# Kernel optimization log

Hardware: AMD Instinct MI355X
Metric: run time of the kernel (lower is better)

The kernel has to match this reference:

```python
"""One inference step of a hybrid recurrent decoder trunk (DEPTH layers), prompt group and sample group sharing the same weights.

Layer (pre-norm, adaLN-conditioned on a per-sequence vector c):
  m   = silu(c) @ w_ada + b_ada -> shift1, scale1, gate1, shift2, scale2, gate2
  h   = RMSNorm(x) * (1 + scale1) + shift1
  p   = h @ w_in            single combined projection; columns = [RWKV-7 r,k,v,w-lora,a-lora,g-lora | GDN q,k,v,z,beta,alpha | merge gates A,B]
  yA  = RWKV-7 time mixing (token shift on its projected columns, data-dependent decay, vector-valued delta state update)
  yB  = gated DeltaNet (causal depthwise conv width 4 on q/k/v, per-head decay, chunked exact delta rule, gated RMSNorm)
  x   = x + gate1 * ((sigmoid(pA) * (yA @ w_out_a) + sigmoid(pB) * (yB @ w_out_b)) @ w_out)
  x   = x + gate2 * (relu(RMSNorm'(x) @ w_up)^2 @ w_down)     (with adaLN shift2/scale2)
final RMSNorm.

Inputs: x_prompt (BATCH, SEQ, D_MODEL); x_sample (DEC_BATCH, DEC_SEQ, D_MODEL);
  state_rwkv_wkv (DEPTH, DEC_BATCH, R_HEADS, R_HEAD, R_HEAD)  [value, key] matrix state
  state_rwkv_shift (DEPTH, DEC_BATCH, R_COLS)  projected RWKV columns of the last token
  state_gdn (DEPTH, DEC_BATCH, G_HEADS, G_HEAD, G_HEAD)  [key, value] matrix state
  state_gdn_conv (DEPTH, DEC_BATCH, G_CONV-1, 3*G_WIDTH)  last pre-conv q/k/v rows
  c_prompt (BATCH, D_MODEL); c_sample (DEC_BATCH, D_MODEL); then weights (leading DEPTH axis).
Output tuple:
  (y_prompt (BATCH, SEQ, D_MODEL), y_sample (DEC_BATCH, DEC_SEQ, D_MODEL),
   prompt_rwkv_wkv (DEPTH, BATCH, R_HEADS, R_HEAD, R_HEAD), prompt_rwkv_shift (DEPTH, BATCH, R_COLS),
   prompt_gdn (DEPTH, BATCH, G_HEADS, G_HEAD, G_HEAD), prompt_gdn_conv (DEPTH, BATCH, G_CONV-1, 3*G_WIDTH),
   sample_rwkv_wkv, sample_rwkv_shift, sample_gdn, sample_gdn_conv  (same layouts, leading DEC_BATCH))
"""
import jax, jax.numpy as jnp
from jax import lax

D_MODEL = 4096
BATCH = 4
SEQ = 2048
DEPTH = 1
DEC_BATCH = 128
DEC_SEQ = 4

R_WIDTH = D_MODEL // 2
R_HEAD = 64
R_HEADS = R_WIDTH // R_HEAD
R_DECAY_LORA = 64
R_AAA_LORA = 64
R_GATE_LORA = 256
R_COLS = 3 * R_WIDTH + R_DECAY_LORA + R_AAA_LORA + R_GATE_LORA
RWKV_GN_EPS = 64e-5
G_WIDTH = D_MODEL // 2
G_HEAD = 128
G_HEADS = G_WIDTH // G_HEAD
G_CONV = 4
G_CHUNK = 64
G_CONV_COLS = 3 * G_WIDTH
G_COLS = G_CONV_COLS + G_WIDTH + 2 * G_HEADS
MERGE_COLS = 2 * D_MODEL
IN_COLS = R_COLS + G_COLS + MERGE_COLS
D_FF = 4 * D_MODEL
NORM_EPS = 1e-6


R_SPLITS = (R_WIDTH, 2 * R_WIDTH, 3 * R_WIDTH, 3 * R_WIDTH + R_DECAY_LORA,
            3 * R_WIDTH + R_DECAY_LORA + R_AAA_LORA)
G_SPLITS = (G_CONV_COLS, G_CONV_COLS + G_WIDTH, G_CONV_COLS + G_WIDTH + G_HEADS)


def rms_norm(x, w, eps=NORM_EPS):
    xf = x.astype(jnp.float32)
    y = xf * lax.rsqrt(jnp.mean(xf * xf, axis=-1, keepdims=True) + eps)
    return (y * w.astype(jnp.float32)).astype(x.dtype)


def l2_normalize(x, eps=1e-6):
    xf = x.astype(jnp.float32)
    return xf * lax.rsqrt(jnp.sum(xf * xf, axis=-1, keepdims=True) + eps)


def adaln_params(c, w_ada, b_ada):
    m = jax.nn.silu(c) @ w_ada + b_ada
    return [t[:, None, :] for t in jnp.split(m, 6, axis=-1)]


def rwkv7_recurrence(r, w, k, v, kk, a, S0):
    def step(S, inp):
        r_t, w_t, k_t, v_t, kk_t, a_t = inp
        sa = jnp.einsum('bhvk,bhk->bhv', S, -kk_t)
        S = (S * w_t[:, :, None, :] + sa[..., None] * (kk_t * a_t)[:, :, None, :]
             + v_t[..., None] * k_t[:, :, None, :])
        return S, jnp.einsum('bhvk,bhk->bhv', S, r_t)
    xs = tuple(jnp.moveaxis(t, 1, 0) for t in (r, w, k, v, kk, a))
    S, o = lax.scan(step, S0.astype(jnp.float32), xs)
    return jnp.moveaxis(o, 0, 1), S


def rwkv7_branch(pr, shift_prev, S0, lw):
    B, T, _ = pr.shape
    f32 = jnp.float32
    prev = jnp.concatenate([shift_prev[:, None, :].astype(pr.dtype), pr[:, :-1]], axis=1)
    xs = pr + (prev - pr) * lw['r_mu']
    r, k, v, dw, da, dg = jnp.split(xs, R_SPLITS, axis=-1)
    log_w = -jax.nn.softplus(-(lw['r_w0'] + jnp.tanh(dw) @ lw['r_w_w2']).astype(f32)) - 0.5
    w = jnp.exp(-jnp.exp(log_w))
    a = jax.nn.sigmoid((lw['r_a0'] + da @ lw['r_w_a2']).astype(f32))
    g = (jax.nn.sigmoid(dg) @ lw['r_w_g2']).astype(f32)
    heads = lambda t: t.astype(f32).reshape(B, T, R_HEADS, R_HEAD)
    r, k, v, w, a = heads(r), heads(k), heads(v), heads(w), heads(a)
    kk = l2_normalize(k * lw['r_k_k'].reshape(R_HEADS, R_HEAD))
    k = k * (1.0 + (a - 1.0) * lw['r_k_a'].reshape(R_HEADS, R_HEAD))
    o, S = rwkv7_recurrence(r, w, k, v, kk, a, S0)
    mu = jnp.mean(o, axis=-1, keepdims=True)
    var = jnp.mean(jnp.square(o - mu), axis=-1, keepdims=True)
    o = ((o - mu) * lax.rsqrt(var + RWKV_GN_EPS)).reshape(B, T, R_WIDTH)
    o = o * lw['r_lnx_w'] + lw['r_lnx_b']
    bonus = jnp.sum(r * k * lw['r_r_k'], axis=-1, keepdims=True) * v
    o = (o + bonus.reshape(B, T, R_WIDTH)) * g
    return o.astype(pr.dtype), S, pr[:, -1]


def gated_delta_chunked(q, k, v, log_alpha, beta, S0):
    B, T, H, Dk = q.shape
    Dv = v.shape[-1]
    C = min(G_CHUNK, T)
    n = -(-T // C)
    pad = n * C - T

    def prep(t):
        t = jnp.pad(t, [(0, 0), (0, pad)] + [(0, 0)] * (t.ndim - 2))
        t = t.reshape((B, n, C) + t.shape[2:])
        return jnp.moveaxis(jnp.moveaxis(t, 3, 2), 1, 0)

    q, k, v, la, bt = prep(q), prep(k), prep(v), prep(log_alpha), prep(beta)
    g = jnp.cumsum(la, axis=-1)
    idx = jnp.arange(C)
    causal = idx[:, None] >= idx[None, :]
    strict = idx[:, None] > idx[None, :]
    decay = jnp.exp(jnp.where(causal, g[..., :, None] - g[..., None, :], -jnp.inf))
    kb = k * bt[..., None]
    L = jnp.where(strict, jnp.einsum('nbhcd,nbhsd->nbhcs', kb, k) * decay, 0.0)
    eye = jnp.eye(C, dtype=jnp.float32)
    Tm = lax.linalg.triangular_solve(eye + L, jnp.broadcast_to(eye, L.shape), left_side=True,
                                     lower=True, unit_diagonal=True)
    u = Tm @ (v * bt[..., None])
    wk = Tm @ (kb * jnp.exp(g)[..., None])
    attn = jnp.where(causal, jnp.einsum('nbhcd,nbhsd->nbhcs', q, k) * decay, 0.0)
    q_g = q * jnp.exp(g)[..., None]
    g_last = g[..., -1:]
    k_tail = k * jnp.exp(g_last - g)[..., None]
    chunk_decay = jnp.exp(g_last)[..., None]

    def step(S, inp):
        u_i, w_i, qg_i, at_i, kt_i, cd_i = inp
        v_new = u_i - w_i @ S
        o_i = qg_i @ S + at_i @ v_new
        S = S * cd_i + jnp.swapaxes(kt_i, -1, -2) @ v_new
        return S, o_i

    S, o = lax.scan(step, S0.astype(jnp.float32), (u, wk, q_g, attn, k_tail, chunk_decay))
    o = jnp.moveaxis(jnp.moveaxis(o, 0, 1), 2, 3).reshape(B, n * C, H, Dv)[:, :T]
    return o, S


def gdn_branch(pg, conv_prev, S0, lw):
    B, T, _ = pg.shape
    f32 = jnp.float32
    qkv, z, b_raw, a_raw = jnp.split(pg, G_SPLITS, axis=-1)
    full = jnp.concatenate([conv_prev.astype(qkv.dtype), qkv], axis=1)
    cw = lw['g_conv_w']
    conv = full[:, 0:T] * cw[0]
    for i in range(1, G_CONV):
        conv = conv + full[:, i:i + T] * cw[i]
    q, k, v = jnp.split(jax.nn.silu(conv), 3, axis=-1)
    heads = lambda t: t.reshape(B, T, G_HEADS, G_HEAD)
    q = l2_normalize(heads(q)) * (G_HEAD ** -0.5)
    k = l2_normalize(heads(k))
    v = heads(v).astype(f32)
    beta = jax.nn.sigmoid(b_raw.astype(f32))
    log_alpha = -jnp.exp(lw['g_a_log'].astype(f32)) * jax.nn.softplus(a_raw.astype(f32) + lw['g_dt_bias'])
    o, S = gated_delta_chunked(q, k, v, log_alpha, beta, S0)
    o = o * lax.rsqrt(jnp.mean(o * o, axis=-1, keepdims=True) + NORM_EPS) * lw['g_norm_w']
    o = o * jax.nn.silu(heads(z).astype(f32))
    return o.reshape(B, T, G_WIDTH).astype(pg.dtype), S, full[:, -(G_CONV - 1):]


def trunk_layer(x, c, wkv0, shift0, gdn0, conv0, lw):
    sh1, sc1, gt1, sh2, sc2, gt2 = adaln_params(c, lw['w_ada'], lw['b_ada'])
    h = rms_norm(x, lw['norm1_w']) * (1.0 + sc1) + sh1
    p = h @ lw['w_in']
    pr, pg, pm = jnp.split(p, (R_COLS, R_COLS + G_COLS), axis=-1)
    ya, wkv, shift = rwkv7_branch(pr, shift0, wkv0, lw)
    yb, gdn, conv = gdn_branch(pg, conv0, gdn0, lw)
    gate_a, gate_b = jnp.split(jax.nn.sigmoid(pm), 2, axis=-1)
    merged = gate_a * (ya @ lw['w_out_a']) + gate_b * (yb @ lw['w_out_b'])
    x = x + gt1 * (merged @ lw['w_out'])
    h2 = rms_norm(x, lw['norm2_w']) * (1.0 + sc2) + sh2
    x = x + gt2 * (jnp.square(jax.nn.relu(h2 @ lw['w_up'])) @ lw['w_down'])
    return x, (wkv, shift, gdn, conv)


def run_group(x, c, wkv0, shift0, gdn0, conv0, layers, final_norm_w):
    new = []
    for l in range(DEPTH):
        x, st = trunk_layer(x, c, wkv0[l], shift0[l], gdn0[l], conv0[l], layers[l])
        new.append(st)
    y = rms_norm(x, final_norm_w)
    return y, [jnp.stack([s[i] for s in new]) for i in range(4)]


def setup_inputs(seed: int = 0) -> dict:
    key = jax.random.key(seed)
    ks = list(jax.random.split(key, 48))
    f32 = jnp.float32
    nrm = lambda shape, s=1.0: s * jax.random.normal(ks.pop(), shape, f32)
    uni = lambda shape, lo, hi: jax.random.uniform(ks.pop(), shape, f32, lo, hi)
    L = DEPTH
    inp = {}
    inp['x_prompt'] = nrm((BATCH, SEQ, D_MODEL))
    inp['x_sample'] = nrm((DEC_BATCH, DEC_SEQ, D_MODEL))
    inp['state_rwkv_wkv'] = nrm((L, DEC_BATCH, R_HEADS, R_HEAD, R_HEAD), 0.5)
    inp['state_rwkv_shift'] = nrm((L, DEC_BATCH, R_COLS))
    inp['state_gdn'] = nrm((L, DEC_BATCH, G_HEADS, G_HEAD, G_HEAD), 0.5)
    inp['state_gdn_conv'] = nrm((L, DEC_BATCH, G_CONV - 1, G_CONV_COLS))
    inp['c_prompt'] = nrm((BATCH, D_MODEL))
    inp['c_sample'] = nrm((DEC_BATCH, D_MODEL))
    inp['norm1_w'] = 1.0 + nrm((L, D_MODEL), 0.01)
    inp['norm2_w'] = 1.0 + nrm((L, D_MODEL), 0.01)
    inp['w_ada'] = nrm((L, D_MODEL, 6 * D_MODEL), D_MODEL ** -0.5)
    inp['b_ada'] = nrm((L, 6 * D_MODEL), 0.01)
    inp['w_in'] = nrm((L, D_MODEL, IN_COLS), D_MODEL ** -0.5)
    inp['r_mu'] = uni((L, R_COLS), 0.0, 1.0)
    inp['r_w0'] = uni((L, R_WIDTH), -4.0, 1.0)
    inp['r_w_w2'] = nrm((L, R_DECAY_LORA, R_WIDTH), R_DECAY_LORA ** -0.5)
    inp['r_a0'] = nrm((L, R_WIDTH), 0.1)
    inp['r_w_a2'] = nrm((L, R_AAA_LORA, R_WIDTH), R_AAA_LORA ** -0.5)
    inp['r_w_g2'] = nrm((L, R_GATE_LORA, R_WIDTH), R_GATE_LORA ** -0.5)
    inp['r_k_k'] = 0.85 + nrm((L, R_WIDTH), 0.1)
    inp['r_k_a'] = 1.0 + nrm((L, R_WIDTH), 0.1)
    inp['r_r_k'] = nrm((L, R_HEADS, R_HEAD), 0.1)
    inp['r_lnx_w'] = 1.0 + nrm((L, R_WIDTH), 0.01)
    inp['r_lnx_b'] = nrm((L, R_WIDTH), 0.01)
    inp['g_conv_w'] = nrm((L, G_CONV, G_CONV_COLS), G_CONV ** -0.5)
    inp['g_a_log'] = jnp.log(uni((L, G_HEADS), 1.0, 16.0))
    inp['g_dt_bias'] = jnp.log(jnp.expm1(uni((L, G_HEADS), 0.001, 0.1)))
    inp['g_norm_w'] = 1.0 + nrm((L, G_HEAD), 0.01)
    inp['w_out_a'] = nrm((L, R_WIDTH, D_MODEL), R_WIDTH ** -0.5)
    inp['w_out_b'] = nrm((L, G_WIDTH, D_MODEL), G_WIDTH ** -0.5)
    inp['w_out'] = nrm((L, D_MODEL, D_MODEL), D_MODEL ** -0.5)
    inp['w_up'] = nrm((L, D_MODEL, D_FF), D_MODEL ** -0.5)
    inp['w_down'] = nrm((L, D_FF, D_MODEL), D_FF ** -0.5)
    inp['final_norm_w'] = 1.0 + nrm((D_MODEL,), 0.01)
    return inp


def reference(x_prompt, x_sample, state_rwkv_wkv, state_rwkv_shift, state_gdn, state_gdn_conv,
              c_prompt, c_sample, norm1_w, norm2_w, w_ada, b_ada, w_in, r_mu, r_w0, r_w_w2, r_a0,
              r_w_a2, r_w_g2, r_k_k, r_k_a, r_r_k, r_lnx_w, r_lnx_b, g_conv_w, g_a_log, g_dt_bias,
              g_norm_w, w_out_a, w_out_b, w_out, w_up, w_down, final_norm_w):
    layers = [dict(norm1_w=norm1_w[l], norm2_w=norm2_w[l], w_ada=w_ada[l], b_ada=b_ada[l],
                   w_in=w_in[l], r_mu=r_mu[l], r_w0=r_w0[l], r_w_w2=r_w_w2[l], r_a0=r_a0[l],
                   r_w_a2=r_w_a2[l], r_w_g2=r_w_g2[l], r_k_k=r_k_k[l], r_k_a=r_k_a[l],
                   r_r_k=r_r_k[l], r_lnx_w=r_lnx_w[l], r_lnx_b=r_lnx_b[l], g_conv_w=g_conv_w[l],
                   g_a_log=g_a_log[l], g_dt_bias=g_dt_bias[l], g_norm_w=g_norm_w[l],
                   w_out_a=w_out_a[l], w_out_b=w_out_b[l], w_out=w_out[l], w_up=w_up[l],
                   w_down=w_down[l]) for l in range(DEPTH)]
    bp = x_prompt.shape[0]
    y_prompt, (p_wkv, p_shift, p_gdn, p_conv) = run_group(
        x_prompt, c_prompt,
        jnp.zeros((DEPTH, bp, R_HEADS, R_HEAD, R_HEAD), jnp.float32),
        jnp.zeros((DEPTH, bp, R_COLS), x_prompt.dtype),
        jnp.zeros((DEPTH, bp, G_HEADS, G_HEAD, G_HEAD), jnp.float32),
        jnp.zeros((DEPTH, bp, G_CONV - 1, G_CONV_COLS), x_prompt.dtype),
        layers, final_norm_w)
    y_sample, (s_wkv, s_shift, s_gdn, s_conv) = run_group(
        x_sample, c_sample, state_rwkv_wkv, state_rwkv_shift, state_gdn, state_gdn_conv,
        layers, final_norm_w)
    return (y_prompt, y_sample, p_wkv, p_shift, p_gdn, p_conv, s_wkv, s_shift, s_gdn, s_conv)
```

## Files before the change

### kernel.hip

```cpp
#include <hip/hip_runtime.h>
#include <cstdio>
#include <cstdint>

#ifndef MK_PER_PHASE
#define MK_PER_PHASE 0
#endif

#define GAS __attribute__((address_space(1)))
#define LAS __attribute__((address_space(3)))
typedef unsigned short bf16_t;
typedef short bf16x8 __attribute__((ext_vector_type(8)));
typedef float f32x4 __attribute__((ext_vector_type(4)));
typedef float f32x2 __attribute__((ext_vector_type(2)));
typedef unsigned u32x4 __attribute__((ext_vector_type(4)));
typedef unsigned u32x2 __attribute__((ext_vector_type(2)));

constexpr int D = 4096, NPROMPT = 8192, NSAMP = 512, MTOK = NPROMPT + NSAMP;
constexpr int TP = 2048, TS = 4, BP = 4, BS = 128, NSEQ = BP + BS;
constexpr int RW = 2048, RH = 64, RHEADS = 32, RCOLS = 6528;
constexpr int GW = 2048, GH = 128, GHEADS = 16, GCONV = 6144;
constexpr int INCOLS = 22944, LDP = 23040;
constexpr int PC_G = 6528, PC_Z = 6528 + 6144, PC_BETA = 14720, PC_ALPHA = 14736, PC_GA = 14848, PC_GB = 14848 + 4096;
constexpr int DFF = 16384, NMOD = 6 * D;
constexpr int LORA_K = 384, LORA_N = 6144;
constexpr int RREC = 384, GREC = 400, GRB = 784;
constexpr size_t O_Y = 0, O_PWKV = 35651584, O_PSHIFT = 36175872, O_PGDN = 36201984, O_PCONV = 37250560, O_SWKV = 37324288, O_SSHIFT = 54101504, O_SGDN = 54937088, O_SCONV = 88491520, O_END = 90850816;

constexpr size_t MiB = 1u << 20;
constexpr size_t WS_CTL = 0, CTL_ZERO_BYTES = 1 * MiB;
constexpr size_t WS_WOAB = 2 * MiB, WS_WOUT = 34 * MiB, WS_WUP = 66 * MiB, WS_WDOWN = 194 * MiB, WS_MOD = 322 * MiB, WS_WLORA = 346 * MiB, WS_ALORA = 351 * MiB;
constexpr size_t WS_H = 358 * MiB, WS_P = 426 * MiB, WS_X = 809 * MiB;
constexpr size_t WS_WADA = WS_X, WS_AADA = WS_X + 192 * MiB, WS_WIN = WS_X + 194 * MiB;
constexpr size_t WS_LWAG = WS_X, WS_RSCAN = WS_X + 204 * MiB, WS_GSCAN = WS_X + 612 * MiB, WS_OA = WS_X + 825 * MiB, WS_OB = WS_H;
constexpr size_t WS_BON = WS_X + 893 * MiB;
constexpr size_t WS_YAB = WS_GSCAN, WS_MERGED = WS_GSCAN + 68 * MiB, WS_X1 = WS_X, WS_U = WS_RSCAN, WS_X2 = WS_RSCAN + 272 * MiB;
constexpr size_t WS_END = 1728 * MiB;
static_assert(WS_OA + (size_t)MTOK * 2048 * 4 <= WS_END && WS_GSCAN + (size_t)MTOK * 16 * GREC * 4 <= WS_OA && WS_RSCAN + (size_t)MTOK * 32 * RREC * 4 <= WS_GSCAN && WS_LWAG + (size_t)MTOK * LORA_N * 4 <= WS_RSCAN, "ws map A");
static_assert(WS_WIN + (size_t)LDP * D * 2 <= WS_END && WS_P + (size_t)MTOK * LDP * 2 <= WS_X && WS_H + (size_t)MTOK * D * 2 <= WS_P && WS_X2 + (size_t)MTOK * D * 4 <= WS_GSCAN && WS_U + (size_t)MTOK * DFF * 2 <= WS_X2, "ws map B");

constexpr int RING_BYTES = 131072, MISC_OFF = RING_BYTES + 320, LDS_BYTES = 147456;
constexpr int NWAVES = 8, NTHREADS = 512;

__device__ __forceinline__ unsigned f2bf(float f) { unsigned u = __builtin_bit_cast(unsigned, f); return (u + 0x7fffu + ((u >> 16) & 1u)) >> 16; }
__device__ __forceinline__ float bf2f(unsigned short b) { return __builtin_bit_cast(float, ((unsigned)b) << 16); }
__device__ __forceinline__ unsigned pk2(float lo, float hi) { return f2bf(lo) | (f2bf(hi) << 16); }
__device__ __forceinline__ float bflo(unsigned w) { return __builtin_bit_cast(float, w << 16); }
__device__ __forceinline__ float bfhi(unsigned w) { return __builtin_bit_cast(float, w & 0xffff0000u); }
__device__ __forceinline__ unsigned cvt2(float lo, float hi);
__device__ __forceinline__ f32x4 cvt4(u32x2 w) { return (f32x4){bflo(w.x), bfhi(w.x), bflo(w.y), bfhi(w.y)}; }
__device__ __forceinline__ float wave_sum(float v) {
#pragma unroll
    for (int o = 1; o < 64; o <<= 1) v += __shfl_xor(v, o);
    return v;
}
template <int CTRL> __device__ __forceinline__ float dppf(float x) { return __builtin_bit_cast(float, __builtin_amdgcn_mov_dpp(__builtin_bit_cast(int, x), CTRL, 0xf, 0xf, true)); }
__device__ __forceinline__ float row16_sum(float x) { x += dppf<0x128>(x); x += dppf<0x124>(x); x += dppf<0x122>(x); x += dppf<0x121>(x); return x; }
__device__ __forceinline__ float sigmoidf_(float x) { return 1.0f / (1.0f + __expf(-x)); }
__device__ __forceinline__ float fsig(float x) { return __builtin_amdgcn_rcpf(1.0f + __builtin_amdgcn_exp2f(x * -1.4426950408889634f)); }
__device__ __forceinline__ float softplusf_(float y) { return fmaxf(y, 0.f) + log1pf(__expf(-fabsf(y))); }
__device__ __forceinline__ int seq_of_row(int m) { return m < NPROMPT ? (m >> 11) : 4 + ((m - NPROMPT) >> 2); }

namespace pg8 {
constexpr int BM = 256, BK = 64, HALF = 128, HTB = HALF * BK * 2, STAGE_BYTES = 8 * HTB, NXCD = 8, WGM = 8;
__host__ __device__ __forceinline__ int lds_byte(int r, int c) { const int st = r >> 3, rr = r & 7, ch = c >> 3; return st * 1024 + rr * 128 + ((ch ^ ((rr >> 1) << 1)) << 4) + (c & 7) * 2; }
__host__ __device__ __forceinline__ void stage_rc(int b, int& R, int& C) { const int st = b / 1024, sb = b % 1024, rr = sb / 128, chs = (sb % 128) / 16, ch = chs ^ ((rr >> 1) << 1); R = st * 8 + rr; C = ch * 8 + (sb % 16) / 2; }
__host__ __device__ __forceinline__ int perm32(int rho) { const int n = rho >> 4, i = rho & 15; return 8 * (i >> 2) + 4 * n + (i & 3); }

struct Unit { int pm, pn, koff, nt, fin; };
struct Gemm { const bf16_t* A; const bf16_t* Bt; int lda, ldb; };

__device__ __forceinline__ void tile_of(int L, int nM, int nN, int& pm, int& pn) {
    const int nwg = nM * nN; int wgid = L; { const int q = nwg / NXCD, r = nwg % NXCD, xcd = wgid % NXCD, off = wgid / NXCD; wgid = (xcd < r ? xcd * (q + 1) : r * (q + 1) + (xcd - r) * q) + off; }
    const int nig = WGM * nN, gid = wgid / nig, fm = gid * WGM, gsz = (nM - fm) < WGM ? (nM - fm) : WGM;
    pm = fm + ((wgid % nig) % gsz); pn = (wgid % nig) / gsz;
}
template <int SPLIT> struct TileOrder {
    int nM, nN, lim, G, c, nt; bool chain = false;
    __device__ void init(int nM_, int nN_, int G_, int c_, int nt_, int lim_ = 0) { nM = nM_; nN = nN_; lim = lim_ ? lim_ : nM * nN; G = G_; c = c_; nt = nt_; }
    __device__ bool next(int i, Unit& u) const {
        const int ti = i / SPLIT, hf = i % SPLIT;
        const long L = (long)ti * G + c; if (L >= lim) return false;
        tile_of((int)L, nM, nN, u.pm, u.pn); u.nt = nt; u.koff = hf * nt * BK * 2; u.fin = chain ? (hf == SPLIT - 1) : 1; return true;
    }
};
struct OneUnit { Unit u; __device__ bool next(int i, Unit& o) const { if (i) return false; o = u; return true; } };

__device__ __forceinline__ unsigned cvt_pk_bf16(float lo, float hi) { unsigned r; asm volatile("v_cvt_pk_bf16_f32 %0, %1, %2" : "=v"(r) : "v"(lo), "v"(hi)); return r; }

#define ACC_T f32x4 (&acc)[2][2][4][2]
#define FOR_AIM _Pragma("unroll") for (int ai = 0; ai < 2; ++ai) _Pragma("unroll") for (int m = 0; m < 4; ++m)
#define FOR_BJN _Pragma("unroll") for (int bj = 0; bj < 2; ++bj) _Pragma("unroll") for (int n = 0; n < 2; ++n)

struct EpiF32Bias {
    static constexpr bool PERM = false, HAS_MID = false;
    float* C; int ldc; const float* bias;
    __device__ __forceinline__ void mid(ACC_T, const Unit&, int, int, int, int) const {}
    __device__ __forceinline__ void operator()(ACC_T, const Unit& u, int wr, int wc, int fr, int fq) const {
        const int row0 = u.pm * BM + wr * 64 + fr, col0 = u.pn * BM + wc * 32 + 4 * fq;
        f32x4 bv[2][2];
        FOR_BJN bv[bj][n] = *(const f32x4*)(bias + col0 + bj * HALF + n * 16);
        FOR_AIM { float* rowp = C + (size_t)(row0 + ai * HALF + m * 16) * ldc + col0;
            FOR_BJN *(f32x4*)(rowp + bj * HALF + n * 16) = acc[ai][bj][m][n] + bv[bj][n]; }
    }
};
template <int ACT  > struct EpiBf16 {
    static constexpr bool PERM = true, HAS_MID = false;
    bf16_t* O; int ldc;
    __device__ __forceinline__ void mid(ACC_T, const Unit&, int, int, int, int) const {}
    __device__ __forceinline__ void operator()(ACC_T, const Unit& u, int wr, int wc, int fr, int fq) const {
        const int row0 = u.pm * BM + wr * 64 + fr, col0 = u.pn * BM + wc * 32 + 8 * fq;
        FOR_AIM { bf16_t* rowp = O + (size_t)(row0 + ai * HALF + m * 16) * ldc + col0;
#pragma unroll
            for (int bj = 0; bj < 2; ++bj) { f32x4 v0 = acc[ai][bj][m][0], v1 = acc[ai][bj][m][1];
                if (ACT == 1) {
#pragma unroll
                    for (int j = 0; j < 4; ++j) { const float a = fmaxf(v0[j], 0.f), b = fmaxf(v1[j], 0.f); v0[j] = a * a; v1[j] = b * b; } }
                u32x4 w; w.x = cvt_pk_bf16(v0[0], v0[1]); w.y = cvt_pk_bf16(v0[2], v0[3]); w.z = cvt_pk_bf16(v1[0], v1[1]); w.w = cvt_pk_bf16(v1[2], v1[3]);
                *(u32x4*)(rowp + bj * HALF) = w; } }
    }
};
struct EpiLora {
    static constexpr bool PERM = true, HAS_MID = false;
    bf16_t* C; const float* w0; const float* a0;
    __device__ __forceinline__ void mid(ACC_T, const Unit&, int, int, int, int) const {}
    __device__ __forceinline__ void operator()(ACC_T, const Unit& u, int wr, int wc, int fr, int fq) const {
        const int row0 = u.pm * BM + wr * 64 + fr, col0 = u.pn * BM + wc * 32 + 8 * fq, seg = u.pn >> 3, cs0 = col0 - seg * 2048;
        f32x4 bv[2][2];
        FOR_BJN bv[bj][n] = seg == 0 ? *(const f32x4*)(w0 + cs0 + bj * HALF + n * 4) : seg == 1 ? *(const f32x4*)(a0 + cs0 + bj * HALF + n * 4) : (f32x4){0.f, 0.f, 0.f, 0.f};
        FOR_AIM { bf16_t* rowp = C + (size_t)(row0 + ai * HALF + m * 16) * LORA_N + col0;
#pragma unroll
            for (int bj = 0; bj < 2; ++bj) { f32x4 vv[2];
#pragma unroll
                for (int n = 0; n < 2; ++n) { f32x4 v = acc[ai][bj][m][n] + bv[bj][n];
                    if (seg == 0) {
#pragma unroll
                        for (int j = 0; j < 4; ++j) { const float y = -v[j]; const float sp = fmaxf(y, 0.f) + 0.6931471805599453f * __builtin_amdgcn_logf(1.0f + __builtin_amdgcn_exp2f(-1.4426950408889634f * fabsf(y)));
                            v[j] = -__builtin_amdgcn_exp2f(1.4426950408889634f * (-sp - 0.5f)); } }
                    else if (seg == 1) {
#pragma unroll
                        for (int j = 0; j < 4; ++j) v[j] = fsig(v[j]); }
                    vv[n] = v; }
                u32x4 w; w.x = cvt_pk_bf16(vv[0][0], vv[0][1]); w.y = cvt_pk_bf16(vv[0][2], vv[0][3]); w.z = cvt_pk_bf16(vv[1][0], vv[1][1]); w.w = cvt_pk_bf16(vv[1][2], vv[1][3]);
                *(u32x4*)(rowp + bj * HALF) = w; } }
    }
};
struct EpiMerge {
    static constexpr bool PERM = true, HAS_MID = false;
    bf16_t* O; const bf16_t* P; float* T;
    __device__ __forceinline__ void mid(ACC_T, const Unit&, int, int, int, int) const {}
    __device__ __forceinline__ void operator()(ACC_T, const Unit& u, int wr, int wc, int fr, int fq) const {
        const int row0 = u.pm * BM + wr * 64 + fr, col0 = u.pn * BM + wc * 32 + 8 * fq; const bool second = u.koff != 0;
        FOR_AIM { const int row = row0 + ai * HALF + m * 16; bf16_t* rowp = O + (size_t)row * D + col0; float* trow = T + (size_t)row * D + col0; const bf16_t* grow = P + (size_t)row * LDP + (second ? PC_GB : PC_GA) + col0;
#pragma unroll
            for (int bj = 0; bj < 2; ++bj) { const u32x4 gw = *(const u32x4*)(grow + bj * HALF);
                f32x4 v0 = acc[ai][bj][m][0], v1 = acc[ai][bj][m][1];
                v0[0] *= fsig(bflo(gw.x)); v0[1] *= fsig(bfhi(gw.x)); v0[2] *= fsig(bflo(gw.y)); v0[3] *= fsig(bfhi(gw.y));
                v1[0] *= fsig(bflo(gw.z)); v1[1] *= fsig(bfhi(gw.z)); v1[2] *= fsig(bflo(gw.w)); v1[3] *= fsig(bfhi(gw.w));
                if (!second) { *(f32x4*)(trow + bj * HALF) = v0; *(f32x4*)(trow + bj * HALF + 4) = v1; }
                else { v0 += *(const f32x4*)(trow + bj * HALF); v1 += *(const f32x4*)(trow + bj * HALF + 4);
                    u32x4 w; w.x = cvt_pk_bf16(v0[0], v0[1]); w.y = cvt_pk_bf16(v0[2], v0[3]); w.z = cvt_pk_bf16(v1[0], v1[1]); w.w = cvt_pk_bf16(v1[2], v1[3]);
                    *(u32x4*)(rowp + bj * HALF) = w; } }
            asm volatile("" ::: "memory"); }
    }
};
struct EpiMergeChain {
    static constexpr bool PERM = true, HAS_MID = false, CHAIN = true;
    bf16_t* O; const bf16_t* P;
    __device__ __forceinline__ static float em(float x) { return __builtin_amdgcn_exp2f(fminf(x * -1.4426950408889634f, 115.f)); }
    __device__ __forceinline__ void mid(ACC_T, const Unit&, int, int, int, int) const {}
    __device__ __forceinline__ void operator()(ACC_T, const Unit&, int, int, int, int) const {}
    __device__ __forceinline__ void chain(ACC_T, const Unit& u, int wr, int wc, int fr, int fq) const {
        const int row0 = u.pm * BM + wr * 64 + fr, col0 = u.pn * BM + wc * 32 + 8 * fq; const bool fin = u.fin != 0; const float keep = fin ? 0.f : 1.f;
#pragma unroll
        for (int ai = 0; ai < 2; ++ai) {
            int rb = row0; asm volatile("" : "+v"(rb));
            u32x4 ga[4][2], gb[4][2];
#pragma unroll
            for (int m = 0; m < 4; ++m) { const bf16_t* grow = P + (size_t)(rb + ai * HALF + m * 16) * LDP + col0;
#pragma unroll
                for (int bj = 0; bj < 2; ++bj) { ga[m][bj] = (u32x4){0u, 0u, 0u, 0u}; if (!fin) ga[m][bj] = *(const u32x4*)(grow + PC_GA + bj * HALF);
                    gb[m][bj] = *(const u32x4*)(grow + PC_GB + bj * HALF); } }
            __builtin_amdgcn_sched_barrier(0);
#pragma unroll
            for (int m = 0; m < 4; ++m) { bf16_t* rowp = O + (size_t)(rb + ai * HALF + m * 16) * D + col0;
#pragma unroll
                for (int bj = 0; bj < 2; ++bj) { const u32x4 a = ga[m][bj], b = gb[m][bj];
                    const float av[8] = {bflo(a.x), bfhi(a.x), bflo(a.y), bfhi(a.y), bflo(a.z), bfhi(a.z), bflo(a.w), bfhi(a.w)}, bv[8] = {bflo(b.x), bfhi(b.x), bflo(b.y), bfhi(b.y), bflo(b.z), bfhi(b.z), bflo(b.w), bfhi(b.w)};
                    float v[8];
#pragma unroll
                    for (int e = 0; e < 8; ++e) { const float eb = 1.0f + em(bv[e]), ea = 1.0f + em(av[e]); v[e] = acc[ai][bj][m][e >> 2][e & 3] * ((fin ? 1.0f : eb) * __builtin_amdgcn_rcpf(fin ? eb : ea)); }
                    if (fin) { u32x4 w; w.x = cvt_pk_bf16(v[0], v[1]); w.y = cvt_pk_bf16(v[2], v[3]); w.z = cvt_pk_bf16(v[4], v[5]); w.w = cvt_pk_bf16(v[6], v[7]); *(u32x4*)(rowp + bj * HALF) = w; }
#pragma unroll
                    for (int e = 0; e < 8; ++e) acc[ai][bj][m][e >> 2][e & 3] = v[e] * keep;
                    asm volatile("" : "+v"(acc[ai][bj][m][0]), "+v"(acc[ai][bj][m][1])); } }
            asm volatile("" ::: "memory"); }
    }
};
template <bool BASE_BF16> struct EpiResGate {
    static constexpr bool PERM = true, HAS_MID = false;
    const float* bp; const float* bs; const float* gate; bf16_t* out;
    __device__ __forceinline__ void mid(ACC_T, const Unit&, int, int, int, int) const {}
    __device__ __forceinline__ void operator()(ACC_T, const Unit& u, int wr, int wc, int fr, int fq) const {
        const int row0 = u.pm * BM + wr * 64 + fr, col0 = u.pn * BM + wc * 32 + 8 * fq;
        FOR_AIM { const int row = row0 + ai * HALF + m * 16; const int s = seq_of_row(row);
            const float* grow = gate + (size_t)s * NMOD + col0; bf16_t* orow = out + (size_t)row * D + col0;
#pragma unroll
            for (int bj = 0; bj < 2; ++bj) { f32x4 b0, b1;
                if (BASE_BF16) { const u32x4 bw = *(const u32x4*)((const bf16_t*)bp + (size_t)row * D + col0 + bj * HALF);
                    b0 = (f32x4){bflo(bw.x), bfhi(bw.x), bflo(bw.y), bfhi(bw.y)}; b1 = (f32x4){bflo(bw.z), bfhi(bw.z), bflo(bw.w), bfhi(bw.w)}; }
                else { const float* brow = (row < NPROMPT ? bp + (size_t)row * D : bs + (size_t)(row - NPROMPT) * D) + col0 + bj * HALF; b0 = *(const f32x4*)brow; b1 = *(const f32x4*)(brow + 4); }
                const f32x4 v0 = b0 + *(const f32x4*)(grow + bj * HALF) * acc[ai][bj][m][0], v1 = b1 + *(const f32x4*)(grow + bj * HALF + 4) * acc[ai][bj][m][1];
                u32x4 w; w.x = cvt_pk_bf16(v0[0], v0[1]); w.y = cvt_pk_bf16(v0[2], v0[3]); w.z = cvt_pk_bf16(v1[0], v1[1]); w.w = cvt_pk_bf16(v1[2], v1[3]);
                *(u32x4*)(orow + bj * HALF) = w; } }
    }
};

template <class T, class = void> struct epi_chain { static constexpr bool value = false; };
template <class T> struct epi_chain<T, decltype((void)T::CHAIN)> { static constexpr bool value = T::CHAIN; };
template <class Epi, class Sched>
__device__ __forceinline__ void gemm_phase(LAS unsigned char* lds, const Gemm g, const Sched& S, const Epi& E) {
    const int tid = threadIdx.x, wid = __builtin_amdgcn_readfirstlane(tid >> 6), lane = tid & 63, wr = wid >> 2, wc = wid & 3, fr = lane & 15, fq = lane >> 4;
    unsigned voffA[2], voffB[2];
#pragma unroll
    for (int i = 0; i < 2; ++i) { int R, C; stage_rc(tid * 16 + i * 8192, R, C); const int Rb = Epi::PERM ? ((R & ~31) + perm32(R & 31)) : R;
        voffA[i] = (unsigned)(R * g.lda + C) * 2u; voffB[i] = (unsigned)(Rb * g.ldb + C) * 2u; }
    const size_t kstep = (size_t)(BK * 2);
    const size_t hstepA = (size_t)HALF * g.lda * 2, hstepB = (size_t)HALF * g.ldb * 2, tstepA = 2 * hstepA, tstepB = 2 * hstepB;
    const unsigned ldsw = (unsigned)wid * 1024u;
    const int aoff0 = lds_byte(wr * 64 + fr, fq * 8), aoff1 = lds_byte(wr * 64 + fr, 32 + fq * 8), boff0 = lds_byte(wc * 32 + fr, fq * 8), boff1 = lds_byte(wc * 32 + fr, 32 + fq * 8);
#define PG8_SA(b, h) (((b) * 2 + (h)) * HTB)
#define PG8_SB(b, h) ((4 + (b) * 2 + (h)) * HTB)
#define PG8_STAGE(bufoff, gbase, voff) do { _Pragma("unroll") for (int _i = 0; _i < 2; ++_i) \
        __builtin_amdgcn_global_load_lds((const unsigned*)((const char*)(gbase) + (voff)[_i]), (LAS unsigned*)(lds + (bufoff) + ldsw + _i * 8192), 16, 0, 0); } while (0)
#define PG8_LDA(dst, b, h) do { _Pragma("unroll") for (int m = 0; m < 4; ++m) _Pragma("unroll") for (int k = 0; k < 2; ++k) dst[m][k] = *(const LAS bf16x8*)(lds + PG8_SA(b, h) + (k ? aoff1 : aoff0) + m * 2048); } while (0)
#define PG8_LDB(dst, b, h) do { _Pragma("unroll") for (int n = 0; n < 2; ++n) _Pragma("unroll") for (int k = 0; k < 2; ++k) dst[n][k] = *(const LAS bf16x8*)(lds + PG8_SB(b, h) + (k ? boff1 : boff0) + n * 2048); } while (0)
#define PG8_MMA(ai, bj, At, Bt) do { __builtin_amdgcn_s_setprio(1); _Pragma("unroll") for (int m = 0; m < 4; ++m) _Pragma("unroll") for (int n = 0; n < 2; ++n) _Pragma("unroll") for (int k = 0; k < 2; ++k) \
        acc[ai][bj][m][n] = __builtin_amdgcn_mfma_f32_16x16x32_bf16(Bt[n][k], At[m][k], acc[ai][bj][m][n], 0, 0, 0); __builtin_amdgcn_s_setprio(0); } while (0)
#define PG8_WAIT_V(n) asm volatile("s_waitcnt vmcnt(" #n ")" ::: "memory")
#define PG8_WAIT_L(n) asm volatile("s_waitcnt lgkmcnt(" #n ")" ::: "memory")
#define PG8_BAR __builtin_amdgcn_s_barrier()
#define PG8_SCHED __builtin_amdgcn_sched_barrier(0)
    Unit cur, nxt; int ui = 0;
    if (!S.next(0, cur)) return;
    f32x4 acc[2][2][4][2];
#pragma unroll
    for (int a = 0; a < 2; ++a)
#pragma unroll
        for (int b = 0; b < 2; ++b)
#pragma unroll
            for (int m = 0; m < 4; ++m)
#pragma unroll
                for (int n = 0; n < 2; ++n) acc[a][b][m][n] = (f32x4){0.f, 0.f, 0.f, 0.f};
    bf16x8 At[4][2], B0[2][2], B1[2][2];
    const char* cA = (const char*)g.A + (size_t)cur.pm * tstepA + cur.koff; const char* cB = (const char*)g.Bt + (size_t)cur.pn * tstepB + cur.koff;
    PG8_STAGE(PG8_SB(0, 0), cB, voffB); PG8_STAGE(PG8_SB(0, 1), cB + hstepB, voffB); PG8_STAGE(PG8_SA(0, 0), cA, voffA); PG8_STAGE(PG8_SA(0, 1), cA + hstepA, voffA);
    if (wr == 1) PG8_BAR;
    PG8_WAIT_V(2); PG8_BAR;
    PG8_STAGE(PG8_SB(1, 0), cB + kstep, voffB); PG8_STAGE(PG8_SA(1, 0), cA + kstep, voffA); PG8_STAGE(PG8_SB(1, 1), cB + hstepB + kstep, voffB);
    PG8_WAIT_V(6); PG8_BAR;
    for (;;) {
        const bool has_next = S.next(ui + 1, nxt);
        const char* nA = has_next ? (const char*)g.A + (size_t)nxt.pm * tstepA + nxt.koff : cA; const char* nB = has_next ? (const char*)g.Bt + (size_t)nxt.pn * tstepB + nxt.koff : cB;
        const int nt = cur.nt;
        for (int t = 0; t < nt; t += 2) {
            const bool last = (t == nt - 2);
            const char* a1 = cA + (size_t)(t + 1) * kstep;
            const char* a2 = last ? nA : cA + (size_t)(t + 2) * kstep; const char* b2 = last ? nB : cB + (size_t)(t + 2) * kstep;
            const char* a3 = a2 + kstep; const char* b3 = b2 + kstep;
            PG8_LDB(B0, 0, 0); PG8_LDB(B1, 0, 1); PG8_SCHED; PG8_LDA(At, 0, 0); PG8_STAGE(PG8_SA(1, 1), a1 + hstepA, voffA);
            PG8_WAIT_V(8); PG8_WAIT_L(0); PG8_BAR; PG8_MMA(0, 0, At, B0); PG8_MMA(0, 1, At, B1); PG8_BAR; PG8_SCHED;
            PG8_LDA(At, 0, 1); PG8_STAGE(PG8_SB(0, 0), b2, voffB); PG8_STAGE(PG8_SB(0, 1), b2 + hstepB, voffB); PG8_STAGE(PG8_SA(0, 0), a2, voffA);
            PG8_WAIT_V(8); PG8_WAIT_L(0); PG8_BAR; PG8_MMA(1, 0, At, B0); PG8_MMA(1, 1, At, B1); PG8_BAR; PG8_SCHED;
            PG8_LDB(B0, 1, 0); PG8_LDB(B1, 1, 1); PG8_SCHED; PG8_LDA(At, 1, 0); PG8_STAGE(PG8_SA(0, 1), a2 + hstepA, voffA);
            PG8_WAIT_V(8); PG8_WAIT_L(0); PG8_BAR; PG8_MMA(0, 0, At, B0); PG8_MMA(0, 1, At, B1); PG8_BAR; PG8_SCHED;
            PG8_LDA(At, 1, 1); PG8_STAGE(PG8_SB(1, 0), b3, voffB); PG8_STAGE(PG8_SB(1, 1), b3 + hstepB, voffB); PG8_STAGE(PG8_SA(1, 0), a3, voffA);
            PG8_WAIT_V(8); PG8_WAIT_L(0); PG8_BAR; PG8_MMA(1, 0, At, B0); PG8_MMA(1, 1, At, B1); PG8_BAR; PG8_SCHED;
        }
        if (wr == 0) PG8_BAR;
        if constexpr (epi_chain<Epi>::value) { E.chain(acc, cur, wr, wc, fr, fq); }
        else if (cur.fin) {
            E(acc, cur, wr, wc, fr, fq);
            if (has_next) {
#pragma unroll
                for (int a = 0; a < 2; ++a)
#pragma unroll
                    for (int b = 0; b < 2; ++b)
#pragma unroll
                        for (int m = 0; m < 4; ++m)
#pragma unroll
                            for (int n = 0; n < 2; ++n) acc[a][b][m][n] = (f32x4){0.f, 0.f, 0.f, 0.f};
            }
        } else { if constexpr (Epi::HAS_MID) E.mid(acc, cur, wr, wc, fr, fq); }
        if (!has_next) break;
        cur = nxt; cA = nA; cB = nB; ++ui;
        if (wr == 1) PG8_BAR;
    }
    PG8_WAIT_V(0);
    PG8_BAR;
#undef PG8_SA
#undef PG8_SB
#undef PG8_STAGE
#undef PG8_LDA
#undef PG8_LDB
#undef PG8_MMA
#undef PG8_WAIT_V
#undef PG8_WAIT_L
#undef PG8_BAR
#undef PG8_SCHED
}
__device__ __forceinline__ void st_sc1(float* p, f32x4 v) { asm volatile("global_store_dwordx4 %0, %1, off sc1\n\ts_nop 1" :: "v"(p), "v"(v) : "memory"); }
struct EpiSlab {
    static constexpr bool PERM = false, HAS_MID = false;
    float* C;
    __device__ __forceinline__ void mid(ACC_T, const Unit&, int, int, int, int) const {}
    __device__ __forceinline__ void operator()(ACC_T, const Unit&, int wr, int wc, int fr, int fq) const {
        FOR_AIM { float* rowp = C + (size_t)(wr * 64 + fr + ai * HALF + m * 16) * 256 + wc * 32 + 4 * fq;
            FOR_BJN st_sc1(rowp + bj * HALF + n * 16, acc[ai][bj][m][n]); }
    }
};
struct TailArgs { float* slabs; unsigned* flags; const float* bp; const float* bs; const float* gate; float* outf; bf16_t* outb; int ldo; const bf16_t* P; };
template <int S, int MODE>
__device__ __forceinline__ void gemm_tail(LAS unsigned char* lds, const Gemm g, int nM, int nN, int G, int c, int R, int nt_slice, const TailArgs& a) {
    const int ntail = nM * nN - R * G, tileIdx = c % ntail, slice = c / ntail, tid = threadIdx.x;
    if (ntail * S != G) return;
    OneUnit S1; tile_of(R * G + tileIdx, nM, nN, S1.u.pm, S1.u.pn); S1.u.koff = slice * nt_slice * BK * 2; S1.u.nt = nt_slice; S1.u.fin = 1;
    float* tslab = a.slabs + (size_t)tileIdx * S * 65536;
    EpiSlab E{tslab + (size_t)slice * 65536};
    gemm_phase(lds, g, S1, E);
    unsigned* flag = a.flags + tileIdx * 64;
    if (tid == 0) { __hip_atomic_fetch_add(flag, 1u, __ATOMIC_RELAXED, __HIP_MEMORY_SCOPE_AGENT); unsigned sp = 0;
        while (__hip_atomic_load(flag, __ATOMIC_RELAXED, __HIP_MEMORY_SCOPE_AGENT) < (unsigned)S) { __builtin_amdgcn_s_sleep(1); if (++sp > (1u << 22)) break; }
        __builtin_amdgcn_fence(__ATOMIC_ACQUIRE, "agent"); asm volatile("s_waitcnt vmcnt(0)" ::: "memory"); }
    __syncthreads();
    constexpr int RPS = 256 / S;
#pragma unroll
    for (int j = 0; j < RPS / 8; ++j) { const int idx = j * 512 + tid, r = slice * RPS + (idx >> 6), c4 = (idx & 63) * 4;
        f32x4 s0 = (f32x4){0.f, 0.f, 0.f, 0.f}, s1 = s0;
#pragma unroll
        for (int q = 0; q < S; ++q) { const f32x4 v = *(const f32x4*)(tslab + (size_t)q * 65536 + r * 256 + c4); if (MODE == 2 && q >= S / 2) s1 += v; else s0 += v; }
        const int row = S1.u.pm * 256 + r, col = S1.u.pn * 256 + c4;
        if (MODE == 0 || MODE == 3) { const f32x4 gv = *(const f32x4*)(a.gate + (size_t)seq_of_row(row) * NMOD + col); f32x4 bv;
            if (MODE == 0) bv = *(const f32x4*)((row < NPROMPT ? a.bp + (size_t)row * D : a.bs + (size_t)(row - NPROMPT) * D) + col);
            else { const u32x2 bw = *(const u32x2*)((const bf16_t*)a.bp + (size_t)row * D + col); bv = (f32x4){bflo(bw.x), bfhi(bw.x), bflo(bw.y), bfhi(bw.y)}; }
            const f32x4 v = bv + gv * s0; u32x2 w; w.x = cvt_pk_bf16(v[0], v[1]); w.y = cvt_pk_bf16(v[2], v[3]); *(u32x2*)(a.outb + (size_t)row * a.ldo + col) = w; }
        else if (MODE == 1) { f32x4 v = s0;
#pragma unroll
            for (int e = 0; e < 4; ++e) { const float x = fmaxf(v[e], 0.f); v[e] = x * x; }
            u32x2 w; w.x = cvt_pk_bf16(v[0], v[1]); w.y = cvt_pk_bf16(v[2], v[3]); *(u32x2*)(a.outb + (size_t)row * a.ldo + col) = w; }
        else { const u32x2 ga = *(const u32x2*)(a.P + (size_t)row * LDP + PC_GA + col), gb = *(const u32x2*)(a.P + (size_t)row * LDP + PC_GB + col);
            const float o0 = fsig(bflo(ga.x)) * s0[0] + fsig(bflo(gb.x)) * s1[0], o1 = fsig(bfhi(ga.x)) * s0[1] + fsig(bfhi(gb.x)) * s1[1], o2 = fsig(bflo(ga.y)) * s0[2] + fsig(bflo(gb.y)) * s1[2], o3 = fsig(bfhi(ga.y)) * s0[3] + fsig(bfhi(gb.y)) * s1[3];
            u32x2 w; w.x = cvt_pk_bf16(o0, o1); w.y = cvt_pk_bf16(o2, o3); *(u32x2*)(a.outb + (size_t)row * a.ldo + col) = w; }
    }
}
}

#define XB_TMO      128
#define XB_XCNT(j)  (256  + 64 * (j))
#define XB_XSUB(j)  (1280 + 64 * (j))
#define XB_XGEN(j)  (2304 + 64 * (j))
#define XB_TOP      3328
#define XB_TOPGEN   3392
#define XCD_BAR_WORDS 3456
#define XB_SPIN_CAP (1u << 18)
__device__ __forceinline__ unsigned xb_ld(unsigned* p)              { return __hip_atomic_load(p, __ATOMIC_RELAXED, __HIP_MEMORY_SCOPE_AGENT); }
__device__ __forceinline__ unsigned xb_add(unsigned* p, unsigned v) { return __hip_atomic_fetch_add(p, v, __ATOMIC_RELAXED, __HIP_MEMORY_SCOPE_AGENT); }
__device__ __forceinline__ unsigned xb_xcc_id() { return (unsigned)__builtin_amdgcn_s_getreg((3 << 11) | 20) & 0xFu; }
#define XB_SPIN(cond, bar) do { unsigned _sp = 0; while (cond) { __builtin_amdgcn_s_sleep(1); \
    if ((++_sp & 255u) == 0u) { if (xb_ld(&(bar)[XB_TMO])) break; if (_sp > XB_SPIN_CAP) { atomicAdd(&(bar)[XB_TMO], 1u); break; } } } } while (0)
struct XcdBarrier { unsigned* bar; unsigned x; volatile LAS unsigned* st; };
__device__ __forceinline__ XcdBarrier xcd_barrier_post(unsigned* bar, volatile LAS unsigned* st) {
    XcdBarrier b; b.bar = bar; b.x = xb_xcc_id(); b.st = st;
    if (threadIdx.x == 0) (void)xb_add(&bar[XB_XCNT(b.x)], 1u);
    return b;
}
__device__ __forceinline__ void xcd_barrier_complete(unsigned* bar, unsigned x, unsigned& nloc, unsigned& nx) {
    const unsigned G = gridDim.x * gridDim.y * gridDim.z;
    unsigned sum, cnt, mine, sp = 0u;
    for (;;) {
        sum = 0u; cnt = 0u; mine = 0u;
#pragma unroll
        for (unsigned j = 0; j < 16; ++j) { const unsigned c = xb_ld(&bar[XB_XCNT(j)]); sum += c; cnt += (c > 0u) ? 1u : 0u; mine = (j == x) ? c : mine; }
        if (sum == G) break;
        __builtin_amdgcn_s_sleep(1);
        if ((++sp & 255u) == 0u) { if (xb_ld(&bar[XB_TMO])) break; if (sp > XB_SPIN_CAP) { atomicAdd(&bar[XB_TMO], 1u); break; } }
    }
    nloc = mine > 0u ? mine : 1u; nx = cnt > 0u ? cnt : 1u;
}
__device__ __forceinline__ void xcd_barrier(const XcdBarrier& b) {
    asm volatile("s_waitcnt vmcnt(0)" ::: "memory");
    __syncthreads();
    if (threadIdx.x == 0) {
        unsigned* bar = b.bar;
        __builtin_amdgcn_s_waitcnt(0);
        unsigned nloc = b.st[0], nx = b.st[1];
        if (nloc == 0u) { xcd_barrier_complete(bar, b.x, nloc, nx); b.st[0] = nloc; b.st[1] = nx; }
        const unsigned old = xb_add(&bar[XB_XSUB(b.x)], 1u);
        const unsigned gen = old / nloc;
        if (old + 1u == (gen + 1u) * nloc) {
            __builtin_amdgcn_fence(__ATOMIC_RELEASE, "agent");
            asm volatile("s_waitcnt vmcnt(0)" ::: "memory");
            const unsigned og = xb_add(&bar[XB_TOP], 1u);
            const unsigned tg = og / nx;
            if (og + 1u == (tg + 1u) * nx) xb_add(&bar[XB_TOPGEN], 1u);
            else XB_SPIN(xb_ld(&bar[XB_TOPGEN]) == tg, bar);
            __builtin_amdgcn_fence(__ATOMIC_ACQUIRE, "agent");
            xb_add(&bar[XB_XGEN(b.x)], 1u);
            asm volatile("s_waitcnt vmcnt(0)" ::: "memory");
        } else {
            XB_SPIN(xb_ld(&bar[XB_XGEN(b.x)]) == gen, bar);
            __builtin_amdgcn_fence(__ATOMIC_ACQUIRE, "agent");
            asm volatile("s_waitcnt vmcnt(0)" ::: "memory");
        }
    }
    __syncthreads();
}

constexpr int CW_BAR = 4096, CW_TAIL = 16384;
struct Args { const float* in[34]; float* out; unsigned char* ws; int ph_lo, ph_hi, sub; };
enum { I_XP = 0, I_XS, I_SWKV, I_SSHIFT, I_SGDN, I_SCONV, I_CP, I_CS, I_N1W, I_N2W, I_WADA, I_BADA, I_WIN, I_RMU, I_RW0, I_RWW2, I_RA0, I_RWA2, I_RWG2, I_RKK, I_RKA, I_RRK, I_LNXW, I_LNXB, I_CONVW, I_ALOG, I_DTB, I_GNW, I_WOA, I_WOB, I_WOUT, I_WUP, I_WDOWN, I_FNW };
constexpr int NPHASE = 16;

__device__ __forceinline__ void transpose_item(const float* W, int N, int k0, int n0, bf16_t* WT, size_t dst_row0, int dst_ld, int dst_k0, LAS float* scr, int lane) {
    float xv[32];
#pragma unroll
    for (int i = 0; i < 32; ++i) { const int kk = 2 * i + (lane >> 5); xv[i] = W[(size_t)(k0 + kk) * N + n0 + (lane & 31)]; }
    __builtin_amdgcn_sched_barrier(0);
#pragma unroll
    for (int i = 0; i < 32; ++i) { const int kk = 2 * i + (lane >> 5); scr[kk * 33 + (lane & 31)] = xv[i]; }
    asm volatile("s_waitcnt lgkmcnt(0)" ::: "memory");
    const int c = lane & 7;
#pragma unroll
    for (int j = 0; j < 4; ++j) { const int n = (lane >> 3) + 8 * j; const LAS float* s = scr + (8 * c) * 33 + n;
        u32x4 o; o.x = pk2(s[0 * 33], s[1 * 33]); o.y = pk2(s[2 * 33], s[3 * 33]); o.z = pk2(s[4 * 33], s[5 * 33]); o.w = pk2(s[6 * 33], s[7 * 33]);
        *(u32x4*)(WT + (dst_row0 + n) * (size_t)dst_ld + dst_k0 + k0 + 8 * c) = o; }
    asm volatile("s_waitcnt lgkmcnt(0)" ::: "memory");
}

template <int MODE, bool IN_BF16>
__device__ __forceinline__ void norm_rows(const float* xp, const float* xs_, const float* nw, const float* mod, int sh_off, int sc_off, bf16_t* ob, float* of, int gw, int NGW, int lane) {
    constexpr int NR = IN_BF16 ? 8 : 16;
    f32x4 rc[NR], rn[NR];
#define NR_LOAD(R, mm) do { if (IN_BF16) { const bf16_t* xr_ = (const bf16_t*)xp + (size_t)(mm) * D; _Pragma("unroll") for (int j = 0; j < NR; ++j) R[j] = *(const f32x4*)(xr_ + (j * 64 + lane) * 8); } \
        else { const float* xr_ = ((mm) < NPROMPT ? xp + (size_t)(mm) * D : xs_ + (size_t)((mm) - NPROMPT) * D); _Pragma("unroll") for (int j = 0; j < NR; ++j) R[j] = *(const f32x4*)(xr_ + (j * 64 + lane) * 4); } } while (0)
    if (gw < MTOK) NR_LOAD(rc, gw);
    for (int m = gw; m < MTOK; m += NGW) {
        { const int mn = m + NGW < MTOK ? m + NGW : m; NR_LOAD(rn, mn); }
        f32x4 v[16]; float ss = 0.f;
        if (IN_BF16) {
#pragma unroll
            for (int j = 0; j < 8; ++j) { const u32x4 w = __builtin_bit_cast(u32x4, rc[j]); v[2 * j] = (f32x4){bflo(w.x), bfhi(w.x), bflo(w.y), bfhi(w.y)}; v[2 * j + 1] = (f32x4){bflo(w.z), bfhi(w.z), bflo(w.w), bfhi(w.w)}; }
        } else {
#pragma unroll
            for (int j = 0; j < 16; ++j) v[j] = rc[j < NR ? j : 0]; }
#pragma unroll
        for (int j = 0; j < 16; ++j) ss += (v[j].x * v[j].x + v[j].y * v[j].y) + (v[j].z * v[j].z + v[j].w * v[j].w);
        const float rstd = 1.0f / sqrtf(wave_sum(ss) * (1.0f / D) + 1e-6f);
        if (MODE == 0) {
            const int s = seq_of_row(m); const float* mr = mod + (size_t)s * NMOD;
#pragma unroll
            for (int j = 0; j < 16; ++j) { const int c = IN_BF16 ? ((j >> 1) * 64 + lane) * 8 + (j & 1) * 4 : (j * 64 + lane) * 4; const f32x4 w = *(const f32x4*)(nw + c), sc = *(const f32x4*)(mr + sc_off + c), sh = *(const f32x4*)(mr + sh_off + c);
                const f32x4 y = v[j] * rstd * w * (sc + 1.0f) + sh; u32x2 o; o.x = pk2(y.x, y.y); o.y = pk2(y.z, y.w); *(u32x2*)(ob + (size_t)m * D + c) = o; }
        } else {
#pragma unroll
            for (int j = 0; j < 16; ++j) { const int c = IN_BF16 ? ((j >> 1) * 64 + lane) * 8 + (j & 1) * 4 : (j * 64 + lane) * 4; const f32x4 w = *(const f32x4*)(nw + c); *(f32x4*)(of + (size_t)m * D + c) = v[j] * rstd * w; }
        }
#pragma unroll
        for (int j = 0; j < NR; ++j) rc[j] = rn[j];
    }
#undef NR_LOAD
}

#define RWKV_STEP(S, w4, kk4, b4, kp4, r4, vv, oo) do { \
    float sa_ = S.x * kk4.x + S.y * kk4.y + S.z * kk4.z + S.w * kk4.w; sa_ = -row16_sum(sa_); \
    S.x = S.x * w4.x + sa_ * b4.x + vv * kp4.x; S.y = S.y * w4.y + sa_ * b4.y + vv * kp4.y; S.z = S.z * w4.z + sa_ * b4.z + vv * kp4.z; S.w = S.w * w4.w + sa_ * b4.w + vv * kp4.w; \
    float o_ = S.x * r4.x + S.y * r4.y + S.z * r4.z + S.w * r4.w; oo = row16_sum(o_); } while (0)

struct RwStep { f32x4 w4, kk4, b4, kp4, r4; float vv; };
#define RW_LD(d, bk, bv, off) do { \
    asm volatile("ds_read_b128 %0, %1 offset:%2" : "=v"(d.w4) : "v"(bk), "n"((off))); asm volatile("ds_read_b128 %0, %1 offset:%2" : "=v"(d.kk4) : "v"(bk), "n"((off) + 256)); \
    asm volatile("ds_read_b128 %0, %1 offset:%2" : "=v"(d.b4) : "v"(bk), "n"((off) + 512)); asm volatile("ds_read_b128 %0, %1 offset:%2" : "=v"(d.kp4) : "v"(bk), "n"((off) + 768)); \
    asm volatile("ds_read_b128 %0, %1 offset:%2" : "=v"(d.r4) : "v"(bk), "n"((off) + 1024)); asm volatile("ds_read_b32 %0, %1 offset:%2" : "=v"(d.vv) : "v"(bv), "n"((off))); } while (0)
#define RW_WAIT(d, n) do { asm volatile("s_waitcnt lgkmcnt(" #n ")" : "+v"(d.w4), "+v"(d.kk4), "+v"(d.b4), "+v"(d.kp4), "+v"(d.r4), "+v"(d.vv)); __builtin_amdgcn_sched_barrier(0); } while (0)
#define RW_STEP(d, opart) do { \
    f32x2 p_ = S01 * (f32x2){d.kk4.x, d.kk4.y}; p_ = S23 * (f32x2){d.kk4.z, d.kk4.w} + p_; const float nsa_ = -row16_sum(p_.x + p_.y); \
    f32x2 t0_ = (f32x2){d.b4.x, d.b4.y} * nsa_, t1_ = (f32x2){d.b4.z, d.b4.w} * nsa_; \
    t0_ = S01 * (f32x2){d.w4.x, d.w4.y} + t0_; t1_ = S23 * (f32x2){d.w4.z, d.w4.w} + t1_; \
    S01 = (f32x2){d.kp4.x, d.kp4.y} * d.vv + t0_; S23 = (f32x2){d.kp4.z, d.kp4.w} * d.vv + t1_; \
    f32x2 q_ = S01 * (f32x2){d.r4.x, d.r4.y}; q_ = S23 * (f32x2){d.r4.z, d.r4.w} + q_; opart = q_.x + q_.y; } while (0)
__device__ __forceinline__ float swz_xor4(float x) { return __builtin_bit_cast(float, __builtin_amdgcn_ds_swizzle(__builtin_bit_cast(int, x), 0x101F)); }
__device__ __forceinline__ float swz_xor8(float x) { return __builtin_bit_cast(float, __builtin_amdgcn_ds_swizzle(__builtin_bit_cast(int, x), 0x201F)); }
__device__ __forceinline__ float transpose_reduce16(const float (&op)[16], int kq) {
    const bool b0 = kq & 1, b1 = kq & 2, b2 = kq & 4, b3 = kq & 8; float r1[8], r2[4], r3[2];
#pragma unroll
    for (int i = 0; i < 8; ++i) { const float a = op[2 * i], b = op[2 * i + 1]; r1[i] = (b0 ? b : a) + dppf<0xB1>(b0 ? a : b); }
#pragma unroll
    for (int i = 0; i < 4; ++i) { const float a = r1[2 * i], b = r1[2 * i + 1]; r2[i] = (b1 ? b : a) + dppf<0x4E>(b1 ? a : b); }
#pragma unroll
    for (int i = 0; i < 2; ++i) { const float a = r2[2 * i], b = r2[2 * i + 1]; r3[i] = (b2 ? b : a) + swz_xor4(b2 ? a : b); }
    return (b3 ? r3[1] : r3[0]) + swz_xor8(b3 ? r3[0] : r3[1]);
}
__device__ __forceinline__ void rwkv_prompt_item(LAS unsigned char* lds, const float* RS, float* OA, float* outS, int item, int w, int lane) {
    constexpr int CH = 16, CHB = CH * RREC * 4, NB = 5, NCH = TP / CH, RB = RREC * 4;
    const int bh = item >> 1, half = item & 1, b = bh >> 5, h = bh & 31, rg = lane >> 4, kq = lane & 15, row = half * 32 + w * 4 + rg;
    const char* src = (const char*)(RS + (size_t)bh * TP * RREC);
#define RW_ISSUE(ci) do { const int cs_ = (ci) < NCH ? (ci) : NCH - 1; const int sl_ = (ci) % NB; _Pragma("unroll") for (int i_ = 0; i_ < 3; ++i_) { const int pc_ = w * 3 + i_; \
        __builtin_amdgcn_global_load_lds((const unsigned*)(src + (size_t)cs_ * CHB + pc_ * 1024 + lane * 16), (LAS unsigned*)(lds + sl_ * CHB + pc_ * 1024), 16, 0, 0); } } while (0)
    f32x2 S01 = (f32x2){0.f, 0.f}, S23 = (f32x2){0.f, 0.f};
#pragma unroll
    for (int ci = 0; ci < NB - 1; ++ci) RW_ISSUE(ci);
    asm volatile("s_waitcnt vmcnt(9)" ::: "memory"); __builtin_amdgcn_s_barrier(); asm volatile("" ::: "memory");
    const unsigned lbase = (unsigned)(size_t)lds;
    RwStep A, B; { const unsigned bk = lbase + kq * 16, bv = lbase + 1280 + row * 4; RW_LD(A, bk, bv, 0); }
    for (int ci = 0; ci < NCH; ++ci) {
        asm volatile("s_waitcnt vmcnt(6)" ::: "memory"); __builtin_amdgcn_s_barrier(); asm volatile("" ::: "memory");
        RW_ISSUE(ci + NB - 1);
        const unsigned sl = lbase + (ci % NB) * CHB, nsl = lbase + ((ci + 1) % NB) * CHB;
        const unsigned bk = sl + kq * 16, bv = sl + 1280 + row * 4, nbk = nsl + kq * 16, nbv = nsl + 1280 + row * 4;
        float op[16];
#define RW_PAIR(st) do { RW_LD(B, bk, bv, ((st) + 1) * RB); RW_WAIT(A, 6); RW_STEP(A, op[st]); RW_LD(A, bk, bv, ((st) + 2) * RB); RW_WAIT(B, 6); RW_STEP(B, op[(st) + 1]); } while (0)
        RW_PAIR(0); RW_PAIR(2); RW_PAIR(4); RW_PAIR(6); RW_PAIR(8); RW_PAIR(10); RW_PAIR(12);
        RW_LD(B, bk, bv, 15 * RB); RW_WAIT(A, 6); RW_STEP(A, op[14]); RW_LD(A, nbk, nbv, 0); RW_WAIT(B, 6); RW_STEP(B, op[15]);
#undef RW_PAIR
        OA[(size_t)(b * TP + ci * CH + kq) * RW + h * RH + row] = transpose_reduce16(op, kq);
    }
    *(f32x4*)(outS + ((size_t)bh * RH + row) * RH + 4 * kq) = (f32x4){S01.x, S01.y, S23.x, S23.y};
    asm volatile("s_waitcnt vmcnt(0) lgkmcnt(0)" ::: "memory"); __builtin_amdgcn_s_barrier(); asm volatile("" ::: "memory");
#undef RW_ISSUE
}
__device__ __forceinline__ void rwkv_sample_item(const float* RS, const float* S0, bf16_t* OA, float* outS, int item, int lane) {
    const int bh = item >> 2, q4 = item & 3, b = bh >> 5, h = bh & 31, rg = lane >> 4, kq = lane & 15;
    const float* rec = RS + ((size_t)BP * RHEADS * TP + (size_t)bh * TS) * RREC;
    f32x4 w4[4], kk4[4], b4[4], kp4[4], r4[4];
#pragma unroll
    for (int t = 0; t < 4; ++t) { const float* r = rec + t * RREC + 4 * kq; w4[t] = *(const f32x4*)(r); kk4[t] = *(const f32x4*)(r + 64); b4[t] = *(const f32x4*)(r + 128); kp4[t] = *(const f32x4*)(r + 192); r4[t] = *(const f32x4*)(r + 256); }
    f32x4 S[4]; float vv[4][4];
#pragma unroll
    for (int sub = 0; sub < 4; ++sub) { const int row = q4 * 16 + sub * 4 + rg; S[sub] = *(const f32x4*)(S0 + ((size_t)bh * RH + row) * RH + 4 * kq);
#pragma unroll
        for (int t = 0; t < 4; ++t) vv[sub][t] = rec[t * RREC + 320 + row]; }
#pragma unroll
    for (int sub = 0; sub < 4; ++sub) { const int row = q4 * 16 + sub * 4 + rg; float okeep = 0.f;
#pragma unroll
        for (int t = 0; t < 4; ++t) { float oo; RWKV_STEP(S[sub], w4[t], kk4[t], b4[t], kp4[t], r4[t], vv[sub][t], oo); okeep = (kq == t) ? oo : okeep; }
        if (kq < 4) OA[(size_t)(NPROMPT + b * TS + kq) * RW + h * RH + row] = (bf16_t)cvt2(okeep, 0.f);
        *(f32x4*)(outS + ((size_t)bh * RH + row) * RH + 4 * kq) = S[sub]; }
}
struct GdStep { f32x4 q0, q1, k0, k1, sc; float vv; };
#define GD_LD(d, bk, bv, bs, off) do { \
    asm volatile("ds_read_b128 %0, %1 offset:%2" : "=v"(d.q0) : "v"(bk), "n"((off))); asm volatile("ds_read_b128 %0, %1 offset:%2" : "=v"(d.q1) : "v"(bk), "n"((off) + 16)); \
    asm volatile("ds_read_b128 %0, %1 offset:%2" : "=v"(d.k0) : "v"(bk), "n"((off) + 512)); asm volatile("ds_read_b128 %0, %1 offset:%2" : "=v"(d.k1) : "v"(bk), "n"((off) + 528)); \
    asm volatile("ds_read_b128 %0, %1 offset:%2" : "=v"(d.sc) : "v"(bs), "n"((off) + 1536)); asm volatile("ds_read_b32 %0, %1 offset:%2" : "=v"(d.vv) : "v"(bv), "n"((off))); } while (0)
#define GD_WAIT(d, n) do { asm volatile("s_waitcnt lgkmcnt(" #n ")" : "+v"(d.q0), "+v"(d.q1), "+v"(d.k0), "+v"(d.k1), "+v"(d.sc), "+v"(d.vv)); __builtin_amdgcn_sched_barrier(0); } while (0)
#define GD_STEP(d, opart) do { \
    f32x2 p_ = S0 * (f32x2){d.k0.x, d.k0.y}; p_ = S1 * (f32x2){d.k0.z, d.k0.w} + p_; p_ = S2 * (f32x2){d.k1.x, d.k1.y} + p_; p_ = S3 * (f32x2){d.k1.z, d.k1.w} + p_; \
    f32x2 q_ = S0 * (f32x2){d.q0.x, d.q0.y}; q_ = S1 * (f32x2){d.q0.z, d.q0.w} + q_; q_ = S2 * (f32x2){d.q1.x, d.q1.y} + q_; q_ = S3 * (f32x2){d.q1.z, d.q1.w} + q_; \
    const float ks_ = row16_sum(p_.x + p_.y); const float u_ = d.sc.y * (d.vv - d.sc.x * ks_); opart = d.sc.x * (q_.x + q_.y) + d.sc.w * u_; \
    S0 = S0 * d.sc.x + (f32x2){d.k0.x, d.k0.y} * u_; S1 = S1 * d.sc.x + (f32x2){d.k0.z, d.k0.w} * u_; S2 = S2 * d.sc.x + (f32x2){d.k1.x, d.k1.y} * u_; S3 = S3 * d.sc.x + (f32x2){d.k1.z, d.k1.w} * u_; } while (0)
__device__ __forceinline__ void gdn_prompt_item(LAS unsigned char* lds, const float* GS, float* OB, float* outS, int item, int w, int lane) {
    constexpr int CH = 16, CHB = CH * GREC * 4, NB = 5, NCH = TP / CH, NPIECE = CHB / 1024, GB = GREC * 4;
    const int bh = item >> 2, qd = item & 3, b = bh >> 4, h = bh & 15, cc = lane >> 4, dq = lane & 15, col = qd * 32 + w * 4 + cc;
    const char* src = (const char*)(GS + (size_t)bh * TP * GREC);
#define GD_ISSUE(ci) do { const int cs_ = (ci) < NCH ? (ci) : NCH - 1; const int sl_ = (ci) % NB; _Pragma("unroll") for (int i_ = 0; i_ < 4; ++i_) { int pc_ = w * 4 + i_; pc_ = pc_ < NPIECE ? pc_ : NPIECE - 1; \
        __builtin_amdgcn_global_load_lds((const unsigned*)(src + (size_t)cs_ * CHB + pc_ * 1024 + lane * 16), (LAS unsigned*)(lds + sl_ * CHB + pc_ * 1024), 16, 0, 0); } } while (0)
    f32x2 S0 = (f32x2){0.f, 0.f}, S1 = S0, S2 = S0, S3 = S0;
#pragma unroll
    for (int ci = 0; ci < NB - 1; ++ci) GD_ISSUE(ci);
    asm volatile("s_waitcnt vmcnt(12)" ::: "memory"); __builtin_amdgcn_s_barrier(); asm volatile("" ::: "memory");
    const unsigned lbase = (unsigned)(size_t)lds;
    GdStep A, B; { const unsigned bk = lbase + dq * 32, bv = lbase + 1024 + col * 4; GD_LD(A, bk, bv, lbase, 0); }
    for (int ci = 0; ci < NCH; ++ci) {
        asm volatile("s_waitcnt vmcnt(8)" ::: "memory"); __builtin_amdgcn_s_barrier(); asm volatile("" ::: "memory");
        GD_ISSUE(ci + NB - 1);
        const unsigned sl = lbase + (ci % NB) * CHB, nsl = lbase + ((ci + 1) % NB) * CHB;
        const unsigned bk = sl + dq * 32, bv = sl + 1024 + col * 4, nbk = nsl + dq * 32, nbv = nsl + 1024 + col * 4;
        float op[16];
#define GD_PAIR(st) do { GD_LD(B, bk, bv, sl, ((st) + 1) * GB); GD_WAIT(A, 6); GD_STEP(A, op[st]); GD_LD(A, bk, bv, sl, ((st) + 2) * GB); GD_WAIT(B, 6); GD_STEP(B, op[(st) + 1]); } while (0)
        GD_PAIR(0); GD_PAIR(2); GD_PAIR(4); GD_PAIR(6); GD_PAIR(8); GD_PAIR(10); GD_PAIR(12);
        GD_LD(B, bk, bv, sl, 15 * GB); GD_WAIT(A, 6); GD_STEP(A, op[14]); GD_LD(A, nbk, nbv, nsl, 0); GD_WAIT(B, 6); GD_STEP(B, op[15]);
#undef GD_PAIR
        OB[(size_t)(b * TP + ci * CH + dq) * GW + h * GH + col] = transpose_reduce16(op, dq);
    }
    { const float Sv[8] = {S0.x, S0.y, S1.x, S1.y, S2.x, S2.y, S3.x, S3.y};
#pragma unroll
      for (int j = 0; j < 8; ++j) outS[((size_t)bh * GH + dq * 8 + j) * GH + col] = Sv[j]; }
    asm volatile("s_waitcnt vmcnt(0) lgkmcnt(0)" ::: "memory"); __builtin_amdgcn_s_barrier(); asm volatile("" ::: "memory");
#undef GD_ISSUE
}
struct Rw8 { f32x4 w0, w1, k0, k1, b0, b1, p0, p1, r0, r1; float vv; };
#define RW8_LD(d, bk, bv, off) do { \
    asm volatile("ds_read_b128 %0, %1 offset:%2" : "=v"(d.w0) : "v"(bk), "n"((off))); asm volatile("ds_read_b128 %0, %1 offset:%2" : "=v"(d.w1) : "v"(bk), "n"((off) + 16)); \
    asm volatile("ds_read_b128 %0, %1 offset:%2" : "=v"(d.k0) : "v"(bk), "n"((off) + 256)); asm volatile("ds_read_b128 %0, %1 offset:%2" : "=v"(d.k1) : "v"(bk), "n"((off) + 272)); \
    asm volatile("ds_read_b128 %0, %1 offset:%2" : "=v"(d.b0) : "v"(bk), "n"((off) + 512)); asm volatile("ds_read_b128 %0, %1 offset:%2" : "=v"(d.b1) : "v"(bk), "n"((off) + 528)); \
    asm volatile("ds_read_b128 %0, %1 offset:%2" : "=v"(d.p0) : "v"(bk), "n"((off) + 768)); asm volatile("ds_read_b128 %0, %1 offset:%2" : "=v"(d.p1) : "v"(bk), "n"((off) + 784)); \
    asm volatile("ds_read_b128 %0, %1 offset:%2" : "=v"(d.r0) : "v"(bk), "n"((off) + 1024)); asm volatile("ds_read_b128 %0, %1 offset:%2" : "=v"(d.r1) : "v"(bk), "n"((off) + 1040)); \
    asm volatile("ds_read_b32 %0, %1 offset:%2" : "=v"(d.vv) : "v"(bv), "n"((off))); } while (0)
#define RW8_WAIT(d) do { asm volatile("s_waitcnt lgkmcnt(11)" : "+v"(d.w0), "+v"(d.w1), "+v"(d.k0), "+v"(d.k1), "+v"(d.b0), "+v"(d.b1), "+v"(d.p0), "+v"(d.p1), "+v"(d.r0), "+v"(d.r1), "+v"(d.vv)); __builtin_amdgcn_sched_barrier(0); } while (0)
__device__ __forceinline__ float oct_sum(float x) { x += dppf<0xB1>(x); x += dppf<0x4E>(x); x += dppf<0x141>(x); return x; }
#define LO2(v) ((f32x2){(v).x, (v).y})
#define HI2(v) ((f32x2){(v).z, (v).w})
#define RW8_STEP(d, opart) do { \
    f32x2 p_ = R0 * LO2(d.k0); p_ = R1 * HI2(d.k0) + p_; p_ = R2 * LO2(d.k1) + p_; p_ = R3 * HI2(d.k1) + p_; const float nsa_ = -oct_sum(p_.x + p_.y); \
    f32x2 t0_ = LO2(d.b0) * nsa_, t1_ = HI2(d.b0) * nsa_, t2_ = LO2(d.b1) * nsa_, t3_ = HI2(d.b1) * nsa_; \
    t0_ = R0 * LO2(d.w0) + t0_; t1_ = R1 * HI2(d.w0) + t1_; t2_ = R2 * LO2(d.w1) + t2_; t3_ = R3 * HI2(d.w1) + t3_; \
    R0 = LO2(d.p0) * d.vv + t0_; R1 = HI2(d.p0) * d.vv + t1_; R2 = LO2(d.p1) * d.vv + t2_; R3 = HI2(d.p1) * d.vv + t3_; \
    f32x2 q_ = R0 * LO2(d.r0); q_ = R1 * HI2(d.r0) + q_; q_ = R2 * LO2(d.r1) + q_; q_ = R3 * HI2(d.r1) + q_; opart = q_.x + q_.y; } while (0)
struct Gd8 { f32x4 q0, q1, q2, q3, k0, k1, k2, k3, sc; float vv; };
#define GD8_LD(d, bk, bv, bs, off) do { \
    asm volatile("ds_read_b128 %0, %1 offset:%2" : "=v"(d.q0) : "v"(bk), "n"((off))); asm volatile("ds_read_b128 %0, %1 offset:%2" : "=v"(d.q1) : "v"(bk), "n"((off) + 16)); \
    asm volatile("ds_read_b128 %0, %1 offset:%2" : "=v"(d.q2) : "v"(bk), "n"((off) + 32)); asm volatile("ds_read_b128 %0, %1 offset:%2" : "=v"(d.q3) : "v"(bk), "n"((off) + 48)); \
    asm volatile("ds_read_b128 %0, %1 offset:%2" : "=v"(d.k0) : "v"(bk), "n"((off) + 512)); asm volatile("ds_read_b128 %0, %1 offset:%2" : "=v"(d.k1) : "v"(bk), "n"((off) + 528)); \
    asm volatile("ds_read_b128 %0, %1 offset:%2" : "=v"(d.k2) : "v"(bk), "n"((off) + 544)); asm volatile("ds_read_b128 %0, %1 offset:%2" : "=v"(d.k3) : "v"(bk), "n"((off) + 560)); \
    asm volatile("ds_read_b128 %0, %1 offset:%2" : "=v"(d.sc) : "v"(bs), "n"((off) + 1536)); asm volatile("ds_read_b32 %0, %1 offset:%2" : "=v"(d.vv) : "v"(bv), "n"((off))); } while (0)
#define GD8_WAIT(d) do { asm volatile("s_waitcnt lgkmcnt(10)" : "+v"(d.q0), "+v"(d.q1), "+v"(d.q2), "+v"(d.q3), "+v"(d.k0), "+v"(d.k1), "+v"(d.k2), "+v"(d.k3), "+v"(d.sc), "+v"(d.vv)); __builtin_amdgcn_sched_barrier(0); } while (0)
#define GD8_STEP(d, opart) do { \
    f32x2 p_ = G0 * LO2(d.k0); p_ = G1 * HI2(d.k0) + p_; p_ = G2 * LO2(d.k1) + p_; p_ = G3 * HI2(d.k1) + p_; p_ = G4 * LO2(d.k2) + p_; p_ = G5 * HI2(d.k2) + p_; p_ = G6 * LO2(d.k3) + p_; p_ = G7 * HI2(d.k3) + p_; \
    f32x2 q_ = G0 * LO2(d.q0); q_ = G1 * HI2(d.q0) + q_; q_ = G2 * LO2(d.q1) + q_; q_ = G3 * HI2(d.q1) + q_; q_ = G4 * LO2(d.q2) + q_; q_ = G5 * HI2(d.q2) + q_; q_ = G6 * LO2(d.q3) + q_; q_ = G7 * HI2(d.q3) + q_; \
    const float ks_ = oct_sum(p_.x + p_.y); const float u_ = d.sc.y * (d.vv - d.sc.x * ks_); opart = d.sc.x * (q_.x + q_.y) + d.sc.w * u_; \
    G0 = G0 * d.sc.x + LO2(d.k0) * u_; G1 = G1 * d.sc.x + HI2(d.k0) * u_; G2 = G2 * d.sc.x + LO2(d.k1) * u_; G3 = G3 * d.sc.x + HI2(d.k1) * u_; \
    G4 = G4 * d.sc.x + LO2(d.k2) * u_; G5 = G5 * d.sc.x + HI2(d.k2) * u_; G6 = G6 * d.sc.x + LO2(d.k3) * u_; G7 = G7 * d.sc.x + HI2(d.k3) * u_; } while (0)
__device__ __forceinline__ float transpose_reduce8(const float (&op)[8], int k8) {
    const bool b0 = k8 & 1, b1 = k8 & 2, b2 = k8 & 4; float r1[4], r2[2];
#pragma unroll
    for (int i = 0; i < 4; ++i) { const float a = op[2 * i], b = op[2 * i + 1]; r1[i] = (b0 ? b : a) + dppf<0xB1>(b0 ? a : b); }
#pragma unroll
    for (int i = 0; i < 2; ++i) { const float a = r1[2 * i], b = r1[2 * i + 1]; r2[i] = (b1 ? b : a) + dppf<0x4E>(b1 ? a : b); }
    return (b2 ? r2[1] : r2[0]) + swz_xor4(b2 ? r2[0] : r2[1]);
}
__device__ __forceinline__ void scan_prompt_split(LAS unsigned char* lds, const float* RS, const float* GS, float* OA, float* OB, float* outSR, float* outSG, int item, int w, int lane) {
    constexpr int CH = 8, RCB = CH * RREC * 4  , GCB = CH * GREC * 4  , GSL = 13312, SLB = RCB + GSL  , NB = 5, NCH = TP / CH, RB = RREC * 4, GB = GREC * 4;
    const int rbh = item >> 1, half = item & 1, gbh = item >> 2, qd = item & 3, g8 = lane >> 3, l8 = lane & 7;
    const char* rsrc = (const char*)(RS + (size_t)rbh * TP * RREC); const char* gsrc = (const char*)(GS + (size_t)gbh * TP * GREC);
#define SP_ISSUE(ci) do { const int cs_ = (ci) < NCH ? (ci) : NCH - 1; const int sl_ = (ci) % NB; _Pragma("unroll") for (int i_ = 0; i_ < 4; ++i_) { int pc_ = w * 4 + i_; pc_ = pc_ < 25 ? pc_ : 24; \
        const char* g_ = pc_ < 12 ? rsrc + (size_t)cs_ * RCB + pc_ * 1024 : gsrc + (size_t)cs_ * GCB + (pc_ - 12) * 1024; \
        __builtin_amdgcn_global_load_lds((const unsigned*)(g_ + lane * 16), (LAS unsigned*)(lds + sl_ * SLB + pc_ * 1024), 16, 0, 0); } } while (0)
#define SP_TOP() do { asm volatile("s_waitcnt vmcnt(8)" ::: "memory"); __builtin_amdgcn_s_barrier(); asm volatile("" ::: "memory"); SP_ISSUE(ci + NB - 1); } while (0)
#pragma unroll
    for (int ci = 0; ci < NB - 1; ++ci) SP_ISSUE(ci);
    asm volatile("s_waitcnt vmcnt(12)" ::: "memory"); __builtin_amdgcn_s_barrier(); asm volatile("" ::: "memory");
    const unsigned lbase = (unsigned)(size_t)lds;
    if (w < 4) {
        const int rb = rbh >> 5, rh = rbh & 31, row = half * 32 + w * 8 + g8;
        f32x2 R0 = (f32x2){0.f, 0.f}, R1 = R0, R2 = R0, R3 = R0;
        Rw8 A, B; RW8_LD(A, lbase + l8 * 32, lbase + 1280 + row * 4, 0);
        for (int ci = 0; ci < NCH; ++ci) {
            SP_TOP();
            const unsigned sl = lbase + (ci % NB) * SLB, nsl = lbase + ((ci + 1) % NB) * SLB, bk = sl + l8 * 32, bv = sl + 1280 + row * 4, nbk = nsl + l8 * 32, nbv = nsl + 1280 + row * 4;
            float op[8];
            RW8_LD(B, bk, bv, 1 * RB); RW8_WAIT(A); RW8_STEP(A, op[0]); RW8_LD(A, bk, bv, 2 * RB); RW8_WAIT(B); RW8_STEP(B, op[1]);
            RW8_LD(B, bk, bv, 3 * RB); RW8_WAIT(A); RW8_STEP(A, op[2]); RW8_LD(A, bk, bv, 4 * RB); RW8_WAIT(B); RW8_STEP(B, op[3]);
            RW8_LD(B, bk, bv, 5 * RB); RW8_WAIT(A); RW8_STEP(A, op[4]); RW8_LD(A, bk, bv, 6 * RB); RW8_WAIT(B); RW8_STEP(B, op[5]);
            RW8_LD(B, bk, bv, 7 * RB); RW8_WAIT(A); RW8_STEP(A, op[6]); RW8_LD(A, nbk, nbv, 0); RW8_WAIT(B); RW8_STEP(B, op[7]);
            OA[(size_t)(rb * TP + ci * CH + l8) * RW + rh * RH + row] = transpose_reduce8(op, l8);
        }
        float* so = outSR + ((size_t)rbh * RH + row) * RH + 8 * l8;
        *(f32x4*)so = (f32x4){R0.x, R0.y, R1.x, R1.y}; *(f32x4*)(so + 4) = (f32x4){R2.x, R2.y, R3.x, R3.y};
    } else {
        const int gb = gbh >> 4, gh = gbh & 15, col = qd * 32 + (w - 4) * 8 + g8;
        f32x2 G0 = (f32x2){0.f, 0.f}, G1 = G0, G2 = G0, G3 = G0, G4 = G0, G5 = G0, G6 = G0, G7 = G0;
        Gd8 A, B; { const unsigned gs0 = lbase + RCB; GD8_LD(A, gs0 + l8 * 64, gs0 + 1024 + col * 4, gs0, 0); }
        for (int ci = 0; ci < NCH; ++ci) {
            SP_TOP();
            const unsigned gs = lbase + (ci % NB) * SLB + RCB, ngs = lbase + ((ci + 1) % NB) * SLB + RCB, bk = gs + l8 * 64, bv = gs + 1024 + col * 4, nbk = ngs + l8 * 64, nbv = ngs + 1024 + col * 4;
            float op[8];
            GD8_LD(B, bk, bv, gs, 1 * GB); GD8_WAIT(A); GD8_STEP(A, op[0]); GD8_LD(A, bk, bv, gs, 2 * GB); GD8_WAIT(B); GD8_STEP(B, op[1]);
            GD8_LD(B, bk, bv, gs, 3 * GB); GD8_WAIT(A); GD8_STEP(A, op[2]); GD8_LD(A, bk, bv, gs, 4 * GB); GD8_WAIT(B); GD8_STEP(B, op[3]);
            GD8_LD(B, bk, bv, gs, 5 * GB); GD8_WAIT(A); GD8_STEP(A, op[4]); GD8_LD(A, bk, bv, gs, 6 * GB); GD8_WAIT(B); GD8_STEP(B, op[5]);
            GD8_LD(B, bk, bv, gs, 7 * GB); GD8_WAIT(A); GD8_STEP(A, op[6]); GD8_LD(A, nbk, nbv, ngs, 0); GD8_WAIT(B); GD8_STEP(B, op[7]);
            OB[(size_t)(gb * TP + ci * CH + l8) * GW + gh * GH + col] = transpose_reduce8(op, l8);
        }
        const float Sv[16] = {G0.x, G0.y, G1.x, G1.y, G2.x, G2.y, G3.x, G3.y, G4.x, G4.y, G5.x, G5.y, G6.x, G6.y, G7.x, G7.y};
#pragma unroll
        for (int j = 0; j < 16; ++j) outSG[((size_t)gbh * GH + l8 * 16 + j) * GH + col] = Sv[j];
    }
    asm volatile("s_waitcnt vmcnt(0) lgkmcnt(0)" ::: "memory"); __builtin_amdgcn_s_barrier(); asm volatile("" ::: "memory");
#undef SP_ISSUE
#undef SP_TOP
}
__device__ __forceinline__ void gdn_sample_item(LAS float* scr, const float* GS, const float* S0, bf16_t* OB, float* outS, int item, int lane) {
    const int bh = item >> 2, qd = item & 3, b = bh >> 4, h = bh & 15, hf = lane >> 5, col = qd * 32 + (lane & 31);
    const float* rec = GS + ((size_t)BP * GHEADS * TP + (size_t)bh * TS) * GREC;
#pragma unroll
    for (int i = 0; i < 25; ++i) scr[i * 64 + lane] = rec[i * 64 + lane];
    float S[64];
    const float* s0 = S0 + ((size_t)bh * GH + hf * 64) * GH + col;
#pragma unroll
    for (int j = 0; j < 64; ++j) S[j] = s0[(size_t)j * GH];
    asm volatile("s_waitcnt lgkmcnt(0)" ::: "memory");
#pragma unroll
    for (int t = 0; t < 4; ++t) { const LAS float* r = scr + t * GREC;
        float ks = 0.f, qs = 0.f;
#pragma unroll
        for (int j4 = 0; j4 < 16; ++j4) { const f32x4 q4 = *(const LAS f32x4*)(r + hf * 64 + j4 * 4), k4 = *(const LAS f32x4*)(r + 128 + hf * 64 + j4 * 4);
            ks += S[j4 * 4] * k4.x + S[j4 * 4 + 1] * k4.y + S[j4 * 4 + 2] * k4.z + S[j4 * 4 + 3] * k4.w; qs += S[j4 * 4] * q4.x + S[j4 * 4 + 1] * q4.y + S[j4 * 4 + 2] * q4.z + S[j4 * 4 + 3] * q4.w; }
        ks += __shfl_xor(ks, 32); qs += __shfl_xor(qs, 32);
        const float vv = r[256 + col]; const f32x4 sc = *(const LAS f32x4*)(r + 384);
        const float u = sc.y * (vv - sc.x * ks), oo = sc.x * qs + sc.z * u;
#pragma unroll
        for (int j4 = 0; j4 < 16; ++j4) { const f32x4 k4 = *(const LAS f32x4*)(r + 128 + hf * 64 + j4 * 4);
            S[j4 * 4] = sc.x * S[j4 * 4] + k4.x * u; S[j4 * 4 + 1] = sc.x * S[j4 * 4 + 1] + k4.y * u; S[j4 * 4 + 2] = sc.x * S[j4 * 4 + 2] + k4.z * u; S[j4 * 4 + 3] = sc.x * S[j4 * 4 + 3] + k4.w * u; }
        if (hf == 0) OB[(size_t)(NPROMPT + b * TS + t) * GW + h * GH + col] = (bf16_t)cvt2(oo, 0.f); }
    float* so = outS + ((size_t)bh * GH + hf * 64) * GH + col;
#pragma unroll
    for (int j = 0; j < 64; ++j) so[(size_t)j * GH] = S[j];
    asm volatile("s_waitcnt lgkmcnt(0)" ::: "memory");
}

typedef float f32x16 __attribute__((ext_vector_type(16)));
__device__ __forceinline__ int rowperm(int reg, int h) { return (reg & 3) + 8 * (reg >> 2) + 4 * h; }
typedef __bf16 bf16x2n __attribute__((ext_vector_type(2)));
__device__ __forceinline__ unsigned cvt2(float lo, float hi) { const f32x2 v = (f32x2){lo, hi}; return __builtin_bit_cast(unsigned, __builtin_convertvector(v, bf16x2n)); }
__device__ __forceinline__ bf16x8 pack8(f32x4 a, f32x4 b) { u32x4 w; w.x = cvt2(a.x, a.y); w.y = cvt2(a.z, a.w); w.z = cvt2(b.x, b.y); w.w = cvt2(b.z, b.w); return __builtin_bit_cast(bf16x8, w); }
#define MFMA32(a, b, c) __builtin_amdgcn_mfma_f32_32x32x16_bf16(a, b, c, 0, 0, 0)
constexpr int CK_WK = 0, CK_QG = 8192, CK_KT = 16384, CK_ATT = 24576, CK_FR = 26624, CK_UB = 8192, NCHUNK = BP * GHEADS * (TP / 32);
static_assert((size_t)NCHUNK * (CK_FR + CK_UB) <= (size_t)MTOK * D * 4, "chunk data fits the y region of d_out");
__device__ __forceinline__ void gdn_chunk_prep(LAS unsigned char* wl, const unsigned char* chunk, unsigned char* fr, unsigned char* ub, float* cdp, int lane) {
    const int r = lane & 31, h = lane >> 5;
    LAS bf16_t* kL = (LAS bf16_t*)wl; LAS float* Lm = (LAS float*)(wl + 8192); LAS float* gL = (LAS float*)(wl + 12288);
    const unsigned char* rec = chunk + r * GRB;
    const f32x4 scv = *(const f32x4*)(rec + 768); const float beta_r = scv.y, la_r = scv.w;
    float g = la_r;
#pragma unroll
    for (int d = 1; d < 32; d <<= 1) { const float t = __shfl_up(g, d, 32); if (r >= d) g += t; }
    const float glast = __shfl(g, 31, 32), e_r = __expf(g);
    if (h == 0) { gL[r] = g; gL[32 + r] = beta_r; gL[64 + r] = e_r * beta_r; gL[96 + r] = __expf(glast - g); }
    if (lane == 0) *cdp = __expf(glast);
    f32x16 d1;
#pragma unroll
    for (int i = 0; i < 16; ++i) d1[i] = 0.f;
#pragma unroll
    for (int blk = 0; blk < 8; ++blk) {
        const u32x2 ka = *(const u32x2*)(rec + 256 + 2 * (16 * blk + 4 * h)), kb4 = *(const u32x2*)(rec + 256 + 2 * (16 * blk + 8 + 4 * h));
        const bf16x8 kf = __builtin_bit_cast(bf16x8, (u32x4){ka.x, ka.y, kb4.x, kb4.y});
        *(LAS u32x2*)(kL + r * 128 + 16 * blk + 4 * h) = ka; *(LAS u32x2*)(kL + r * 128 + 16 * blk + 8 + 4 * h) = kb4;
        d1 = MFMA32(kf, kf, d1);
        if (blk & 1) asm volatile("" ::: "memory"); }
#pragma unroll
    for (int reg = 0; reg < 16; ++reg) { const int i = rowperm(reg, h); const float ex = (i > r) ? gL[i] - g : -1e30f; Lm[i * 32 + r] = d1[reg] * gL[32 + i] * __expf(ex); }
    for (int i = 0; i < 32; ++i) { float acc = (i == r) ? 1.f : 0.f;
        const int n4 = (i + 3) >> 2;
#pragma unroll 8
        for (int m4 = 0; m4 < n4; ++m4) { const f32x4 l4 = *(const LAS f32x4*)(Lm + i * 32 + 4 * m4);
            acc -= l4.x * Lm[(4 * m4) * 32 + r] + l4.y * Lm[(4 * m4 + 1) * 32 + r] + l4.z * Lm[(4 * m4 + 2) * 32 + r] + l4.w * Lm[(4 * m4 + 3) * 32 + r]; }
        Lm[i * 32 + r] = acc; }
    bf16x8 tmf[2];
#pragma unroll
    for (int s = 0; s < 2; ++s) tmf[s] = pack8(*(const LAS f32x4*)(Lm + r * 32 + 16 * s + 8 * h), *(const LAS f32x4*)(Lm + r * 32 + 16 * s + 8 * h + 4));
    { bf16x8 vf[4][2];
      const unsigned char* vb = chunk + (size_t)(8 * h) * GRB + 512 + 2 * r; const LAS float* bl = gL + 32 + 8 * h;
#pragma unroll
      for (int s = 0; s < 2; ++s) { float x[4][8];
#pragma unroll
          for (int jj = 0; jj < 8; ++jj) { const unsigned char* vp = vb + (16 * s + jj) * GRB; const float bt = bl[16 * s + jj];
#pragma unroll
              for (int sl = 0; sl < 4; ++sl) x[sl][jj] = bf2f(*(const unsigned short*)(vp + 64 * sl)) * bt; }
#pragma unroll
          for (int sl = 0; sl < 4; ++sl) vf[sl][s] = pack8((f32x4){x[sl][0], x[sl][1], x[sl][2], x[sl][3]}, (f32x4){x[sl][4], x[sl][5], x[sl][6], x[sl][7]});
          asm volatile("" ::: "memory"); }
#pragma unroll
      for (int sl = 0; sl < 4; ++sl) { f32x16 u;
#pragma unroll
          for (int i = 0; i < 16; ++i) u[i] = 0.f;
          u = MFMA32(tmf[0], vf[sl][0], u); u = MFMA32(tmf[1], vf[sl][1], u);
          ((bf16x8*)ub)[(sl * 64 + lane) * 2] = pack8((f32x4){u[0], u[1], u[2], u[3]}, (f32x4){u[4], u[5], u[6], u[7]});
          ((bf16x8*)ub)[(sl * 64 + lane) * 2 + 1] = pack8((f32x4){u[8], u[9], u[10], u[11]}, (f32x4){u[12], u[13], u[14], u[15]}); }
      asm volatile("" ::: "memory"); }
    f32x16 d2;
#pragma unroll
    for (int i = 0; i < 16; ++i) d2[i] = 0.f;
#pragma unroll
    for (int blk = 0; blk < 8; ++blk) {
        const u32x2 qaw = *(const u32x2*)(rec + 2 * (16 * blk + 4 * h)), qbw = *(const u32x2*)(rec + 2 * (16 * blk + 8 + 4 * h));
        const u32x2 k0 = *(const LAS u32x2*)(kL + r * 128 + 16 * blk + 4 * h), k1 = *(const LAS u32x2*)(kL + r * 128 + 16 * blk + 8 + 4 * h);
        d2 = MFMA32(__builtin_bit_cast(bf16x8, (u32x4){k0.x, k0.y, k1.x, k1.y}), __builtin_bit_cast(bf16x8, (u32x4){qaw.x, qaw.y, qbw.x, qbw.y}), d2);
        const f32x4 qa = (f32x4){bflo(qaw.x), bfhi(qaw.x), bflo(qaw.y), bfhi(qaw.y)}, qb = (f32x4){bflo(qbw.x), bfhi(qbw.x), bflo(qbw.y), bfhi(qbw.y)};
        ((bf16x8*)(fr + CK_QG))[blk * 64 + lane] = pack8(qa * e_r, qb * e_r);
        if (blk & 1) asm volatile("" ::: "memory"); }
#pragma unroll
    for (int s = 0; s < 2; ++s) { float x[8];
#pragma unroll
        for (int jj = 0; jj < 8; ++jj) { const int j = rowperm(8 * s + jj, h); const float ex = (r >= j) ? g - gL[j] : -1e30f; x[jj] = d2[8 * s + jj] * __expf(ex); }
        ((bf16x8*)(fr + CK_ATT))[s * 64 + lane] = pack8((f32x4){x[0], x[1], x[2], x[3]}, (f32x4){x[4], x[5], x[6], x[7]}); }
    asm volatile("" ::: "memory");
#pragma unroll
    for (int kb = 0; kb < 4; ++kb) { f32x16 wv;
#pragma unroll
        for (int i = 0; i < 16; ++i) wv[i] = 0.f;
#pragma unroll
        for (int s = 0; s < 2; ++s) { float x[8];
#pragma unroll
            for (int jj = 0; jj < 8; ++jj) { const int tok = 16 * s + 8 * h + jj; x[jj] = bf2f(kL[tok * 128 + 32 * kb + r]) * gL[64 + tok]; }
            wv = MFMA32(pack8((f32x4){x[0], x[1], x[2], x[3]}, (f32x4){x[4], x[5], x[6], x[7]}), tmf[s], wv); }
#pragma unroll
        for (int s = 0; s < 2; ++s) { ((bf16x8*)(fr + CK_WK))[(kb * 2 + s) * 64 + lane] = pack8((f32x4){-wv[8 * s], -wv[8 * s + 1], -wv[8 * s + 2], -wv[8 * s + 3]}, (f32x4){-wv[8 * s + 4], -wv[8 * s + 5], -wv[8 * s + 6], -wv[8 * s + 7]});
            float x[8];
#pragma unroll
            for (int jj = 0; jj < 8; ++jj) { const int tok = rowperm(8 * s + jj, h); x[jj] = bf2f(kL[tok * 128 + 32 * kb + r]) * gL[96 + tok]; }
            ((bf16x8*)(fr + CK_KT))[(kb * 2 + s) * 64 + lane] = pack8((f32x4){x[0], x[1], x[2], x[3]}, (f32x4){x[4], x[5], x[6], x[7]}); }
        asm volatile("" ::: "memory"); }
    asm volatile("s_waitcnt lgkmcnt(0)" ::: "memory");
}
__device__ __forceinline__ void gdn_mfma_wave(const unsigned char* FR, const unsigned char* UB, const float* CD, bf16_t* OB, float* outS, int witem, int lane) {
    const int bh = witem >> 2, sl = witem & 3, b = bh >> 4, hh = bh & 15, r = lane & 31, h = lane >> 5;
    f32x16 S[4];
#pragma unroll
    for (int kb = 0; kb < 4; ++kb)
#pragma unroll
        for (int i = 0; i < 16; ++i) S[kb][i] = 0.f;
    for (int cc = 0; cc < TP / 32; ++cc) {
        const int ch = bh * (TP / 32) + cc;
        const unsigned char* ck = FR + (size_t)ch * CK_FR;
        const float cd = CD[ch];
        f32x16 vn, o;
        { const u32x4 u0 = ((const u32x4*)(UB + (size_t)ch * CK_UB))[(sl * 64 + lane) * 2], u1 = ((const u32x4*)(UB + (size_t)ch * CK_UB))[(sl * 64 + lane) * 2 + 1];
          vn[0] = bflo(u0.x); vn[1] = bfhi(u0.x); vn[2] = bflo(u0.y); vn[3] = bfhi(u0.y); vn[4] = bflo(u0.z); vn[5] = bfhi(u0.z); vn[6] = bflo(u0.w); vn[7] = bfhi(u0.w);
          vn[8] = bflo(u1.x); vn[9] = bfhi(u1.x); vn[10] = bflo(u1.y); vn[11] = bfhi(u1.y); vn[12] = bflo(u1.z); vn[13] = bfhi(u1.z); vn[14] = bflo(u1.w); vn[15] = bfhi(u1.w); }
#pragma unroll
        for (int reg = 0; reg < 16; ++reg) o[reg] = 0.f;
#pragma unroll
        for (int kb = 0; kb < 4; ++kb)
#pragma unroll
            for (int s = 0; s < 2; ++s) { const bf16x8 sf = pack8((f32x4){S[kb][8 * s], S[kb][8 * s + 1], S[kb][8 * s + 2], S[kb][8 * s + 3]}, (f32x4){S[kb][8 * s + 4], S[kb][8 * s + 5], S[kb][8 * s + 6], S[kb][8 * s + 7]});
                vn = MFMA32(((const bf16x8*)(ck + CK_WK))[(kb * 2 + s) * 64 + lane], sf, vn); o = MFMA32(((const bf16x8*)(ck + CK_QG))[(kb * 2 + s) * 64 + lane], sf, o); }
        bf16x8 vf[2];
#pragma unroll
        for (int s = 0; s < 2; ++s) { vf[s] = pack8((f32x4){vn[8 * s], vn[8 * s + 1], vn[8 * s + 2], vn[8 * s + 3]}, (f32x4){vn[8 * s + 4], vn[8 * s + 5], vn[8 * s + 6], vn[8 * s + 7]});
            o = MFMA32(((const bf16x8*)(ck + CK_ATT))[s * 64 + lane], vf[s], o); }
#pragma unroll
        for (int kb = 0; kb < 4; ++kb) { S[kb] = S[kb] * cd;
#pragma unroll
            for (int s = 0; s < 2; ++s) S[kb] = MFMA32(((const bf16x8*)(ck + CK_KT))[(kb * 2 + s) * 64 + lane], vf[s], S[kb]); }
#pragma unroll
        for (int reg = 0; reg < 16; ++reg) OB[(size_t)(b * TP + cc * 32 + rowperm(reg, h)) * GW + hh * GH + sl * 32 + r] = (bf16_t)cvt2(o[reg], 0.f);
    }
#pragma unroll
    for (int kb = 0; kb < 4; ++kb)
#pragma unroll
        for (int reg = 0; reg < 16; ++reg) outS[((size_t)bh * GH + 32 * kb + rowperm(reg, h)) * GH + sl * 32 + r] = S[kb][reg];
}
constexpr int RK_WC = 0, RK_RG = 4096, RK_ARB = 8192, RK_BT = 10240, RK_ARK = 14336, RK_KPT = 16384, RK_UC = 20480, RK_BYTES = 24576, NRCHUNK = BP * RHEADS * (TP / 32);
static_assert(68 * MiB + (size_t)NRCHUNK * RK_BYTES <= (size_t)BP * RHEADS * TP * RREC * 4 && (size_t)BP * RHEADS * TP * RH * 4 <= 68 * MiB, "VCH and the RWKV chunk data fit the prompt part of the RSCAN region");
__device__ __forceinline__ bf16x8 words8(unsigned a, unsigned b, unsigned c, unsigned d) { return __builtin_bit_cast(bf16x8, (u32x4){a, b, c, d}); }
struct RwPrepIn { const bf16_t* P; const bf16_t* LWAG; const float* mu; const float* kkw; const float* kaw; const float* rkw; float* BON; unsigned char* VF; };
__device__ __forceinline__ f32x4 mix4(u32x2 c, u32x2 p, f32x4 m) { const f32x4 cv = (f32x4){bflo(c.x), bfhi(c.x), bflo(c.y), bfhi(c.y)}, pv = (f32x4){bflo(p.x), bfhi(p.x), bflo(p.y), bfhi(p.y)}; return cv + (pv - cv) * m; }
__device__ __forceinline__ void rwkv_chunk_prep(LAS unsigned char* wl, const RwPrepIn& I, int bh, int cc, unsigned char* rk, float* gc, int lane) {
    int r = lane & 31, h = lane >> 5;
    asm volatile("" : "+v"(r), "+v"(h));
    LAS bf16_t* KKgL = (LAS bf16_t*)wl; LAS bf16_t* BTL = (LAS bf16_t*)(wl + 4096); LAS bf16_t* KpTL = (LAS bf16_t*)(wl + 8192); LAS float* Lm = (LAS float*)(wl + 12288);
    const int b = bh >> 5, hh = bh & 31, t = cc * 32 + r, m = b * TP + t, cb = hh * RH; const bool hp = t > 0;
    const bf16_t* cur = I.P + (size_t)m * LDP + cb; const bf16_t* lw = I.LWAG + (size_t)m * LORA_N + cb; const bf16_t* prv = hp ? cur - LDP : cur; const unsigned pm_ = hp ? 0xffffffffu : 0u;
    float ss = 0.f;
#pragma unroll
    for (int blk = 0; blk < 4; ++blk) {
#pragma unroll
        for (int q = 0; q < 2; ++q) { const int c = 16 * blk + 4 * h + 8 * q;
            const u32x2 kc = *(const u32x2*)(cur + RW + c), kp = *(const u32x2*)(prv + RW + c) & pm_;
            const f32x4 kr = mix4(kc, kp, *(const f32x4*)(I.mu + RW + cb + c)) * *(const f32x4*)(I.kkw + cb + c); ss += kr.x * kr.x + kr.y * kr.y + kr.z * kr.z + kr.w * kr.w; } }
    asm volatile("" ::: "memory");
    ss += __shfl_xor(ss, 32);
    const float rinv = __builtin_amdgcn_rsqf(ss + 1e-6f); float bon = 0.f;
    f32x16 g1, g2, g3, g4;
#pragma unroll
    for (int i = 0; i < 16; ++i) { g1[i] = 0.f; g2[i] = 0.f; g3[i] = 0.f; g4[i] = 0.f; }
    u32x2 nw0, nw1, na0, na1, nrc0, nrp0, nrc1, nrp1, nkc0, nkp0, nkc1, nkp1;
#define RWP_LOAD(bq) do { const int c0_ = 16 * (bq) + 4 * h, c1_ = c0_ + 8; \
        nw0 = *(const u32x2*)(lw + c0_); nw1 = *(const u32x2*)(lw + c1_); na0 = *(const u32x2*)(lw + RW + c0_); na1 = *(const u32x2*)(lw + RW + c1_); \
        nrc0 = *(const u32x2*)(cur + c0_); nrp0 = *(const u32x2*)(prv + c0_) & pm_; nrc1 = *(const u32x2*)(cur + c1_); nrp1 = *(const u32x2*)(prv + c1_) & pm_; \
        nkc0 = *(const u32x2*)(cur + RW + c0_); nkp0 = *(const u32x2*)(prv + RW + c0_) & pm_; nkc1 = *(const u32x2*)(cur + RW + c1_); nkp1 = *(const u32x2*)(prv + RW + c1_) & pm_; } while (0)
    RWP_LOAD(0);
#pragma unroll 1
    for (int blk = 0; blk < 4; ++blk) {
        const int c0 = 16 * blk + 4 * h, c1 = c0 + 8;
        const u32x2 qw0 = nw0, qw1 = nw1, qa0 = na0, qa1 = na1, qrc0 = nrc0, qrp0 = nrp0, qrc1 = nrc1, qrp1 = nrp1, qkc0 = nkc0, qkp0 = nkp0, qkc1 = nkc1, qkp1 = nkp1;
        { const int bn = blk < 3 ? blk + 1 : 3; RWP_LOAD(bn); }
        const f32x4 w0 = cvt4(qw0), w1 = cvt4(qw1);
        const float wv8[8] = {w0.x, w0.y, w0.z, w0.w, w1.x, w1.y, w1.z, w1.w};
        float ep[8], en[8], eg[8], el[8], eG[8];
#pragma unroll
        for (int e = 0; e < 8; ++e) { float x = wv8[e];
            x += dppf<0x111>(x); x += dppf<0x112>(x); x += dppf<0x114>(x); x += dppf<0x118>(x);
            x += __builtin_bit_cast(float, __builtin_amdgcn_update_dpp(0, __builtin_bit_cast(int, x), 0x142, 0xa, 0xf, false));
            eg[e] = __expf(x); en[e] = __builtin_amdgcn_rcpf(eg[e]); ep[e] = eg[e] * __expf(-wv8[e]);
            eG[e] = __shfl(eg[e], 31, 32); el[e] = eG[e] * en[e]; }
        const f32x4 a0 = cvt4(qa0), a1 = cvt4(qa1);
        const f32x4 r0 = mix4(qrc0, qrp0, *(const f32x4*)(I.mu + cb + c0));
        const f32x4 r1 = mix4(qrc1, qrp1, *(const f32x4*)(I.mu + cb + c1));
        const f32x4 kx0 = mix4(qkc0, qkp0, *(const f32x4*)(I.mu + RW + cb + c0));
        const f32x4 kx1 = mix4(qkc1, qkp1, *(const f32x4*)(I.mu + RW + cb + c1));
        const f32x4 k0 = kx0 * *(const f32x4*)(I.kkw + cb + c0) * rinv, k1 = kx1 * *(const f32x4*)(I.kkw + cb + c1) * rinv;
        const f32x4 p0 = kx0 * ((a0 - 1.0f) * *(const f32x4*)(I.kaw + cb + c0) + 1.0f), p1 = kx1 * ((a1 - 1.0f) * *(const f32x4*)(I.kaw + cb + c1) + 1.0f);
        const f32x4 b0 = k0 * a0, b1 = k1 * a1;
        { const f32x4 q0 = r0 * p0 * *(const f32x4*)(I.rkw + cb + c0), q1 = r1 * p1 * *(const f32x4*)(I.rkw + cb + c1); bon += (q0.x + q0.y + q0.z + q0.w) + (q1.x + q1.y + q1.z + q1.w); }
        const bf16x8 kkg_ = pack8((f32x4){k0.x * ep[0], k0.y * ep[1], k0.z * ep[2], k0.w * ep[3]}, (f32x4){k1.x * ep[4], k1.y * ep[5], k1.z * ep[6], k1.w * ep[7]});
        const bf16x8 bi_ = pack8((f32x4){b0.x * en[0], b0.y * en[1], b0.z * en[2], b0.w * en[3]}, (f32x4){b1.x * en[4], b1.y * en[5], b1.z * en[6], b1.w * en[7]});
        const bf16x8 kpi_ = pack8((f32x4){p0.x * en[0], p0.y * en[1], p0.z * en[2], p0.w * en[3]}, (f32x4){p1.x * en[4], p1.y * en[5], p1.z * en[6], p1.w * en[7]});
        const bf16x8 rg_ = pack8((f32x4){r0.x * eg[0], r0.y * eg[1], r0.z * eg[2], r0.w * eg[3]}, (f32x4){r1.x * eg[4], r1.y * eg[5], r1.z * eg[6], r1.w * eg[7]});
        const bf16x8 btf = pack8((f32x4){-b0.x * el[0], -b0.y * el[1], -b0.z * el[2], -b0.w * el[3]}, (f32x4){-b1.x * el[4], -b1.y * el[5], -b1.z * el[6], -b1.w * el[7]});
        const bf16x8 ktf = pack8((f32x4){p0.x * el[0], p0.y * el[1], p0.z * el[2], p0.w * el[3]}, (f32x4){p1.x * el[4], p1.y * el[5], p1.z * el[6], p1.w * el[7]});
        const u32x4 kw = __builtin_bit_cast(u32x4, kkg_), bw = __builtin_bit_cast(u32x4, btf), pw = __builtin_bit_cast(u32x4, ktf);
        *(LAS u32x2*)(KKgL + r * 64 + c0) = (u32x2){kw.x, kw.y}; *(LAS u32x2*)(KKgL + r * 64 + c1) = (u32x2){kw.z, kw.w};
        *(LAS u32x2*)(BTL + r * 64 + c0) = (u32x2){bw.x, bw.y}; *(LAS u32x2*)(BTL + r * 64 + c1) = (u32x2){bw.z, bw.w};
        *(LAS u32x2*)(KpTL + r * 64 + c0) = (u32x2){pw.x, pw.y}; *(LAS u32x2*)(KpTL + r * 64 + c1) = (u32x2){pw.z, pw.w};
        ((bf16x8*)(rk + RK_RG))[blk * 64 + lane] = rg_;
        g1 = MFMA32(kkg_, bi_, g1); g2 = MFMA32(kpi_, kkg_, g2); g3 = MFMA32(bi_, rg_, g3); g4 = MFMA32(kpi_, rg_, g4);
        if (r == 31) { *(f32x4*)(gc + c0) = (f32x4){eG[0], eG[1], eG[2], eG[3]}; *(f32x4*)(gc + c1) = (f32x4){eG[4], eG[5], eG[6], eG[7]}; }
        asm volatile("" ::: "memory"); }
    bon += __shfl_xor(bon, 32);
    if (h == 0) I.BON[(size_t)m * RHEADS + hh] = bon;
#pragma unroll
    for (int reg = 0; reg < 16; ++reg) { const int t = rowperm(reg, h); Lm[t * 32 + r] = (t > r) ? g1[reg] : 0.f; }
    bf16x8 akkT[2];
#pragma unroll
    for (int s = 0; s < 2; ++s) { float x[8], y[8], z[8];
#pragma unroll
        for (int jj = 0; jj < 8; ++jj) { const int i = rowperm(8 * s + jj, h); x[jj] = (i < r) ? g2[8 * s + jj] : 0.f; y[jj] = (i <= r) ? -g3[8 * s + jj] : 0.f; z[jj] = (i <= r) ? g4[8 * s + jj] : 0.f; }
        akkT[s] = pack8((f32x4){x[0], x[1], x[2], x[3]}, (f32x4){x[4], x[5], x[6], x[7]});
        ((bf16x8*)(rk + RK_ARB))[s * 64 + lane] = pack8((f32x4){y[0], y[1], y[2], y[3]}, (f32x4){y[4], y[5], y[6], y[7]});
        ((bf16x8*)(rk + RK_ARK))[s * 64 + lane] = pack8((f32x4){z[0], z[1], z[2], z[3]}, (f32x4){z[4], z[5], z[6], z[7]}); }
    for (int i = 0; i < 32; ++i) { float acc = (i == r) ? 1.f : 0.f;
        const int n4 = (i + 3) >> 2;
#pragma unroll 8
        for (int m4 = 0; m4 < n4; ++m4) { const f32x4 l4 = *(const LAS f32x4*)(Lm + i * 32 + 4 * m4);
            acc -= l4.x * Lm[(4 * m4) * 32 + r] + l4.y * Lm[(4 * m4 + 1) * 32 + r] + l4.z * Lm[(4 * m4 + 2) * 32 + r] + l4.w * Lm[(4 * m4 + 3) * 32 + r]; }
        Lm[i * 32 + r] = acc; }
    bf16x8 tn[2], tp[2];
#pragma unroll
    for (int s = 0; s < 2; ++s) { tn[s] = pack8(*(const LAS f32x4*)(Lm + r * 32 + 16 * s + 8 * h), *(const LAS f32x4*)(Lm + r * 32 + 16 * s + 8 * h + 4));
        tp[s] = pack8(*(const LAS f32x4*)(Lm + r * 32 + 16 * s + 4 * h), *(const LAS f32x4*)(Lm + r * 32 + 16 * s + 8 + 4 * h)); }
#pragma unroll
    for (int kb = 0; kb < 2; ++kb) { f32x16 wv;
#pragma unroll
        for (int i = 0; i < 16; ++i) wv[i] = 0.f;
#pragma unroll
        for (int s = 0; s < 2; ++s) { unsigned wds[4];
#pragma unroll
            for (int j2 = 0; j2 < 4; ++j2) { const int t0 = 16 * s + 8 * h + 2 * j2; wds[j2] = (unsigned)KKgL[t0 * 64 + 32 * kb + r] | ((unsigned)KKgL[(t0 + 1) * 64 + 32 * kb + r] << 16); }
            wv = MFMA32(words8(wds[0], wds[1], wds[2], wds[3]), tn[s], wv); }
#pragma unroll
        for (int s = 0; s < 2; ++s) { ((bf16x8*)(rk + RK_WC))[(kb * 2 + s) * 64 + lane] = pack8((f32x4){wv[8 * s], wv[8 * s + 1], wv[8 * s + 2], wv[8 * s + 3]}, (f32x4){wv[8 * s + 4], wv[8 * s + 5], wv[8 * s + 6], wv[8 * s + 7]});
            unsigned bwd[4], pwd[4];
#pragma unroll
            for (int j2 = 0; j2 < 4; ++j2) { const int ta = rowperm(8 * s + 2 * j2, h), tb = rowperm(8 * s + 2 * j2 + 1, h);
                bwd[j2] = (unsigned)BTL[ta * 64 + 32 * kb + r] | ((unsigned)BTL[tb * 64 + 32 * kb + r] << 16); pwd[j2] = (unsigned)KpTL[ta * 64 + 32 * kb + r] | ((unsigned)KpTL[tb * 64 + 32 * kb + r] << 16); }
            ((bf16x8*)(rk + RK_BT))[(kb * 2 + s) * 64 + lane] = words8(bwd[0], bwd[1], bwd[2], bwd[3]);
            ((bf16x8*)(rk + RK_KPT))[(kb * 2 + s) * 64 + lane] = words8(pwd[0], pwd[1], pwd[2], pwd[3]); }
        asm volatile("" ::: "memory"); }
    { const bf16_t* vcol = I.P + (size_t)(b * TP + cc * 32 + 4 * h) * LDP + 2 * RW + cb + r; unsigned char* vfp = I.VF + ((size_t)bh * (TP / 32) + cc) * 4096;
#pragma unroll
      for (int sl = 0; sl < 2; ++sl) { f32x16 av; const float muv = I.mu[2 * RW + cb + 32 * sl + r];
#pragma unroll
          for (int i = 0; i < 16; ++i) av[i] = 0.f;
#pragma unroll
          for (int s = 0; s < 2; ++s) { float x[8];
#pragma unroll
              for (int g4 = 0; g4 < 2; ++g4) { const int tk = 8 * g4 + 16 * s;
                  float pv = (cc > 0 || 4 * h + tk > 0) ? bf2f(vcol[(ptrdiff_t)(tk - 1) * LDP + 32 * sl]) : 0.f;
#pragma unroll
                  for (int j = 0; j < 4; ++j) { const float cv = bf2f(vcol[(size_t)(tk + j) * LDP + 32 * sl]); x[4 * g4 + j] = cv + (pv - cv) * muv; pv = cv; } }
              const bf16x8 vf_ = pack8((f32x4){x[0], x[1], x[2], x[3]}, (f32x4){x[4], x[5], x[6], x[7]});
              ((bf16x8*)vfp)[(sl * 2 + s) * 64 + lane] = vf_;
              av = MFMA32(akkT[s], vf_, av); }
          f32x16 uc;
#pragma unroll
          for (int i = 0; i < 16; ++i) uc[i] = 0.f;
#pragma unroll
          for (int s = 0; s < 2; ++s) uc = MFMA32(tp[s], pack8((f32x4){av[8 * s], av[8 * s + 1], av[8 * s + 2], av[8 * s + 3]}, (f32x4){av[8 * s + 4], av[8 * s + 5], av[8 * s + 6], av[8 * s + 7]}), uc);
          ((bf16x8*)(rk + RK_UC))[(sl * 64 + lane) * 2] = pack8((f32x4){uc[0], uc[1], uc[2], uc[3]}, (f32x4){uc[4], uc[5], uc[6], uc[7]});
          ((bf16x8*)(rk + RK_UC))[(sl * 64 + lane) * 2 + 1] = pack8((f32x4){uc[8], uc[9], uc[10], uc[11]}, (f32x4){uc[12], uc[13], uc[14], uc[15]});
          asm volatile("" ::: "memory"); } }
    asm volatile("s_waitcnt lgkmcnt(0)" ::: "memory");
}
__device__ __forceinline__ void rwkv_mfma_wave(const unsigned char* RKD, const float* GC, const unsigned char* VF, bf16_t* OA, float* outSR, int witem, int lane) {
    const int bh = witem >> 1, vs = witem & 1, b = bh >> 5, hh = bh & 31, r = lane & 31, h = lane >> 5;
    f32x16 Z[2];
#pragma unroll
    for (int kb = 0; kb < 2; ++kb)
#pragma unroll
        for (int i = 0; i < 16; ++i) Z[kb][i] = 0.f;
    for (int cc = 0; cc < TP / 32; ++cc) {
        const int ch = bh * (TP / 32) + cc;
        const unsigned char* rk = RKD + (size_t)ch * RK_BYTES;
        const float* gcp = GC + (size_t)ch * 64 + 4 * h;
        f32x16 c, o;
        { const u32x4 u0 = ((const u32x4*)(rk + RK_UC))[(vs * 64 + lane) * 2], u1 = ((const u32x4*)(rk + RK_UC))[(vs * 64 + lane) * 2 + 1];
          c[0] = bflo(u0.x); c[1] = bfhi(u0.x); c[2] = bflo(u0.y); c[3] = bfhi(u0.y); c[4] = bflo(u0.z); c[5] = bfhi(u0.z); c[6] = bflo(u0.w); c[7] = bfhi(u0.w);
          c[8] = bflo(u1.x); c[9] = bfhi(u1.x); c[10] = bflo(u1.y); c[11] = bfhi(u1.y); c[12] = bflo(u1.z); c[13] = bfhi(u1.z); c[14] = bflo(u1.w); c[15] = bfhi(u1.w); }
#pragma unroll
        for (int i = 0; i < 16; ++i) o[i] = 0.f;
        bf16x8 vf[2];
#pragma unroll
        for (int s = 0; s < 2; ++s) vf[s] = ((const bf16x8*)(VF + (size_t)ch * 4096))[(vs * 2 + s) * 64 + lane];
#pragma unroll
        for (int kb = 0; kb < 2; ++kb)
#pragma unroll
            for (int s = 0; s < 2; ++s) { const bf16x8 zf = pack8((f32x4){Z[kb][8 * s], Z[kb][8 * s + 1], Z[kb][8 * s + 2], Z[kb][8 * s + 3]}, (f32x4){Z[kb][8 * s + 4], Z[kb][8 * s + 5], Z[kb][8 * s + 6], Z[kb][8 * s + 7]});
                c = MFMA32(((const bf16x8*)(rk + RK_WC))[(kb * 2 + s) * 64 + lane], zf, c); o = MFMA32(((const bf16x8*)(rk + RK_RG))[(kb * 2 + s) * 64 + lane], zf, o); }
        bf16x8 cf[2];
#pragma unroll
        for (int s = 0; s < 2; ++s) { cf[s] = pack8((f32x4){c[8 * s], c[8 * s + 1], c[8 * s + 2], c[8 * s + 3]}, (f32x4){c[8 * s + 4], c[8 * s + 5], c[8 * s + 6], c[8 * s + 7]});
            o = MFMA32(((const bf16x8*)(rk + RK_ARK))[s * 64 + lane], vf[s], o); o = MFMA32(((const bf16x8*)(rk + RK_ARB))[s * 64 + lane], cf[s], o); }
#pragma unroll
        for (int kb = 0; kb < 2; ++kb) {
#pragma unroll
            for (int reg = 0; reg < 16; ++reg) Z[kb][reg] *= gcp[32 * kb + (reg & 3) + 8 * (reg >> 2)];
#pragma unroll
            for (int s = 0; s < 2; ++s) { Z[kb] = MFMA32(((const bf16x8*)(rk + RK_KPT))[(kb * 2 + s) * 64 + lane], vf[s], Z[kb]); Z[kb] = MFMA32(((const bf16x8*)(rk + RK_BT))[(kb * 2 + s) * 64 + lane], cf[s], Z[kb]); } }
#pragma unroll
        for (int reg = 0; reg < 16; ++reg) OA[(size_t)(b * TP + cc * 32 + rowperm(reg, h)) * RW + hh * RH + vs * 32 + r] = (bf16_t)cvt2(o[reg], 0.f);
    }
#pragma unroll
    for (int kb = 0; kb < 2; ++kb)
#pragma unroll
        for (int reg = 0; reg < 16; ++reg) outSR[((size_t)bh * RH + vs * 32 + r) * RH + 32 * kb + rowperm(reg, h)] = Z[kb][reg];
}

__device__ __forceinline__ void spin_ge4(volatile LAS unsigned* p, unsigned need) {
    for (unsigned sp = 0;; ++sp) { const unsigned a = p[0], b = p[1], c = p[2], d = p[3]; if ((a >= need && b >= need && c >= need && d >= need) || sp > (1u << 24)) break; __builtin_amdgcn_s_sleep(1); }
}
struct Rw2 { f32x4 w4, kk4, b4, kp4, r4; float va, vb; };
#define RW2_LD(d, bk, bv, off) do { \
    asm volatile("ds_read_b128 %0, %1 offset:%2" : "=v"(d.w4) : "v"(bk), "n"((off))); asm volatile("ds_read_b128 %0, %1 offset:%2" : "=v"(d.kk4) : "v"(bk), "n"((off) + 256)); \
    asm volatile("ds_read_b128 %0, %1 offset:%2" : "=v"(d.b4) : "v"(bk), "n"((off) + 512)); asm volatile("ds_read_b128 %0, %1 offset:%2" : "=v"(d.kp4) : "v"(bk), "n"((off) + 768)); \
    asm volatile("ds_read_b128 %0, %1 offset:%2" : "=v"(d.r4) : "v"(bk), "n"((off) + 1024)); \
    asm volatile("ds_read_b32 %0, %1 offset:%2" : "=v"(d.va) : "v"(bv), "n"((off))); asm volatile("ds_read_b32 %0, %1 offset:%2" : "=v"(d.vb) : "v"(bv), "n"((off) + 16)); } while (0)
#define RW2_WAIT(d) do { asm volatile("s_waitcnt lgkmcnt(7)" : "+v"(d.w4), "+v"(d.kk4), "+v"(d.b4), "+v"(d.kp4), "+v"(d.r4), "+v"(d.va), "+v"(d.vb)); __builtin_amdgcn_sched_barrier(0); } while (0)
#define RW2_STEP(d, opa, opb) do { \
    f32x2 pa_ = A01 * LO2(d.kk4); pa_ = A23 * HI2(d.kk4) + pa_; f32x2 pb_ = B01 * LO2(d.kk4); pb_ = B23 * HI2(d.kk4) + pb_; \
    f32x2 ea0_ = LO2(d.kp4) * d.va, ea1_ = HI2(d.kp4) * d.va, eb0_ = LO2(d.kp4) * d.vb, eb1_ = HI2(d.kp4) * d.vb; \
    ea0_ = A01 * LO2(d.w4) + ea0_; ea1_ = A23 * HI2(d.w4) + ea1_; eb0_ = B01 * LO2(d.w4) + eb0_; eb1_ = B23 * HI2(d.w4) + eb1_; \
    const float nsa_ = -row16_sum(pa_.x + pa_.y), nsb_ = -row16_sum(pb_.x + pb_.y); \
    A01 = LO2(d.b4) * nsa_ + ea0_; A23 = HI2(d.b4) * nsa_ + ea1_; B01 = LO2(d.b4) * nsb_ + eb0_; B23 = HI2(d.b4) * nsb_ + eb1_; \
    f32x2 qa_ = A01 * LO2(d.r4); qa_ = A23 * HI2(d.r4) + qa_; f32x2 qb_ = B01 * LO2(d.r4); qb_ = B23 * HI2(d.r4) + qb_; opa = qa_.x + qa_.y; opb = qb_.x + qb_.y; } while (0)
__device__ __forceinline__ void rwkv_prompt_ring4(LAS unsigned char* ring, volatile LAS unsigned* cnt, const float* RS, float* OA, float* outSR, int item, int w, int lane) {
    constexpr int CH = 16, CHB = CH * RREC * 4  , NB = 4, NCH = TP / CH, RB = RREC * 4;
    const int rbh = item >> 1, half = item & 1, rb = rbh >> 5, rh = rbh & 31, rg = lane >> 4, kq = lane & 15, rowA = half * 32 + w * 8 + rg;
    const char* src = (const char*)(RS + (size_t)rbh * TP * RREC);
#define R4_ISSUE(ci) do { const int cs_ = (ci) < NCH ? (ci) : NCH - 1; const int sl_ = (ci) % NB; _Pragma("unroll") for (int i_ = 0; i_ < 6; ++i_) { const int pc_ = w * 6 + i_; \
        __builtin_amdgcn_global_load_lds((const unsigned*)(src + (size_t)cs_ * CHB + pc_ * 1024 + lane * 16), (LAS unsigned*)(ring + sl_ * CHB + pc_ * 1024), 16, 0, 0); } } while (0)
#pragma unroll
    for (int ci = 0; ci < NB - 1; ++ci) R4_ISSUE(ci);
    asm volatile("s_waitcnt vmcnt(12)" ::: "memory"); if (lane == 0) cnt[w] = 1u; spin_ge4(cnt, 1u);
    const unsigned lbase = (unsigned)(size_t)ring;
    f32x2 A01 = (f32x2){0.f, 0.f}, A23 = A01, B01 = A01, B23 = A01;
    Rw2 X, Y; RW2_LD(X, lbase + kq * 16, lbase + 1280 + rowA * 4, 0);
    for (int ci = 0; ci < NCH; ++ci) {
        asm volatile("s_waitcnt vmcnt(6)" ::: "memory"); if (lane == 0) cnt[w] = (unsigned)ci + 2u; spin_ge4(cnt, (unsigned)ci + 2u);
        spin_ge4(cnt + 4, (unsigned)ci);
        R4_ISSUE(ci + NB - 1);
        const unsigned sl = lbase + (ci % NB) * CHB, nsl = lbase + ((ci + 1) % NB) * CHB, bk = sl + kq * 16, bv = sl + 1280 + rowA * 4, nbk = nsl + kq * 16, nbv = nsl + 1280 + rowA * 4;
        float opa[16], opb[16];
#define R4_PAIR(st) do { RW2_LD(Y, bk, bv, ((st) + 1) * RB); RW2_WAIT(X); RW2_STEP(X, opa[st], opb[st]); RW2_LD(X, bk, bv, ((st) + 2) * RB); RW2_WAIT(Y); RW2_STEP(Y, opa[(st) + 1], opb[(st) + 1]); } while (0)
        R4_PAIR(0); R4_PAIR(2); R4_PAIR(4); R4_PAIR(6); R4_PAIR(8); R4_PAIR(10); R4_PAIR(12);
        RW2_LD(Y, bk, bv, 15 * RB); RW2_WAIT(X); RW2_STEP(X, opa[14], opb[14]); RW2_LD(X, nbk, nbv, 0); RW2_WAIT(Y); RW2_STEP(Y, opa[15], opb[15]);
#undef R4_PAIR
        float* orow = OA + (size_t)(rb * TP + ci * CH + kq) * RW + rh * RH + rowA;
        orow[0] = transpose_reduce16(opa, kq); orow[4] = transpose_reduce16(opb, kq);
        if (lane == 0) cnt[4 + w] = (unsigned)ci + 1u;
    }
    *(f32x4*)(outSR + ((size_t)rbh * RH + rowA) * RH + 4 * kq) = (f32x4){A01.x, A01.y, A23.x, A23.y};
    *(f32x4*)(outSR + ((size_t)rbh * RH + rowA + 4) * RH + 4 * kq) = (f32x4){B01.x, B01.y, B23.x, B23.y};
    asm volatile("s_waitcnt vmcnt(0) lgkmcnt(0)" ::: "memory");
#undef R4_ISSUE
}

__device__ __forceinline__ void adaln_skinny(LAS unsigned char* lds, const float* W, const bf16_t* A, const float* bias, float* MOD, int c, int w, int lane, int tid) {
    const int r = lane & 31, h = lane >> 5;
    LAS float* part = (LAS float*)lds;
    constexpr int NG = (D / 2) / 32, SLB = 160 * 80;
#define AD_BAR() do { asm volatile("s_waitcnt lgkmcnt(0)" ::: "memory"); __builtin_amdgcn_s_barrier(); asm volatile("" ::: "memory"); } while (0)
    if (w < 6) {
        const int j = w >> 1, kh = w & 1, n0 = (c * 3 + j) * 32, kb = kh * (D / 2);
        f32x16 acc[5];
#pragma unroll
        for (int sb = 0; sb < 5; ++sb)
#pragma unroll
            for (int i = 0; i < 16; ++i) acc[sb][i] = 0.f;
        const float* wp = W + (size_t)(kb + 8 * h) * NMOD + n0 + r;
        const LAS unsigned char* sl = lds + kh * 2 * SLB + r * 80 + h * 16;
        float x0[16], x1[16], x2[16], x3[16];
#define AD_LOADW(x, g) do { const float* p_ = wp + (size_t)(32 * (g)) * NMOD; _Pragma("unroll") for (int j_ = 0; j_ < 16; ++j_) x[j_] = p_[(size_t)((j_ >> 3) * 16 + (j_ & 7)) * NMOD]; } while (0)
#define AD_COMP(x, g) do { const LAS unsigned char* b_ = sl + ((g) & 1) * SLB; _Pragma("unroll") for (int q_ = 0; q_ < 2; ++q_) { \
        const bf16x8 wf_ = pack8((f32x4){x[q_ * 8], x[q_ * 8 + 1], x[q_ * 8 + 2], x[q_ * 8 + 3]}, (f32x4){x[q_ * 8 + 4], x[q_ * 8 + 5], x[q_ * 8 + 6], x[q_ * 8 + 7]}); \
        _Pragma("unroll") for (int sb_ = 0; sb_ < 5; ++sb_) acc[sb_] = MFMA32(wf_, *(const LAS bf16x8*)(b_ + sb_ * 32 * 80 + q_ * 32), acc[sb_]); } } while (0)
#define AD_SCHED() __builtin_amdgcn_sched_barrier(0)
        AD_LOADW(x0, 0); AD_LOADW(x1, 1); AD_LOADW(x2, 2);
        AD_BAR();
        for (int g = 0; g < NG; g += 4) {
            AD_LOADW(x3, g + 3); AD_SCHED(); AD_COMP(x0, g); AD_BAR(); AD_SCHED();
            { const int g2 = g + 4 < NG ? g + 4 : NG - 1; AD_LOADW(x0, g2); } AD_SCHED(); AD_COMP(x1, g + 1); AD_BAR(); AD_SCHED();
            { const int g2 = g + 5 < NG ? g + 5 : NG - 1; AD_LOADW(x1, g2); } AD_SCHED(); AD_COMP(x2, g + 2); AD_BAR(); AD_SCHED();
            { const int g2 = g + 6 < NG ? g + 6 : NG - 1; AD_LOADW(x2, g2); } AD_SCHED(); AD_COMP(x3, g + 3); AD_BAR(); AD_SCHED();
        }
#undef AD_LOADW
#undef AD_COMP
#pragma unroll
        for (int sb = 0; sb < 5; ++sb)
#pragma unroll
            for (int reg = 0; reg < 16; ++reg) part[(w * 160 + 32 * sb + r) * 33 + rowperm(reg, h)] = acc[sb][reg];
    } else {
        const int kh = w - 6;
        const bf16_t* ap = A + (size_t)(lane >> 2) * D + kh * (D / 2) + (lane & 3) * 8;
        LAS unsigned char* dst = lds + kh * 2 * SLB + (lane >> 2) * 80 + (lane & 3) * 16;
        u32x4 ra[10], rb[10];
#define AD_LOADA(rr, g) do { _Pragma("unroll") for (int i_ = 0; i_ < 10; ++i_) rr[i_] = *(const u32x4*)(ap + (size_t)(16 * i_) * D + 32 * (g)); } while (0)
#define AD_WRITEA(rr, g) do { _Pragma("unroll") for (int i_ = 0; i_ < 10; ++i_) *(LAS u32x4*)(dst + ((g) & 1) * SLB + i_ * 16 * 80) = rr[i_]; } while (0)
        AD_LOADA(ra, 0); AD_WRITEA(ra, 0); AD_LOADA(rb, 1);
        AD_BAR();
        for (int g = 0; g < NG; g += 2) {
            AD_WRITEA(rb, g + 1); { const int g2 = g + 2 < NG ? g + 2 : NG - 1; AD_LOADA(ra, g2); } AD_BAR();
            AD_WRITEA(ra, g + 2); { const int g2 = g + 3 < NG ? g + 3 : NG - 1; AD_LOADA(rb, g2); } AD_BAR();
        }
#undef AD_LOADA
#undef AD_WRITEA
    }
#undef AD_BAR
    __syncthreads();
    for (int i = tid; i < 3 * NSEQ * 32; i += NTHREADS) { const int j = i / (NSEQ * 32), q = i - j * (NSEQ * 32), sq = q >> 5, n = q & 31, col = (c * 3 + j) * 32 + n;
        MOD[(size_t)sq * NMOD + col] = part[((2 * j) * 160 + sq) * 33 + n] + part[((2 * j + 1) * 160 + sq) * 33 + n] + bias[col]; }
    __syncthreads();
}

__global__ void __launch_bounds__(NTHREADS, 2) fwd_kernel(Args args) {
    extern __shared__ __attribute__((aligned(16))) unsigned char lds_raw[];
    LAS unsigned char* lds = (LAS unsigned char*)lds_raw;
    volatile LAS unsigned* MISC = (volatile LAS unsigned*)(lds + MISC_OFF);
    const int tid = threadIdx.x, lane = tid & 63, wave = __builtin_amdgcn_readfirstlane(tid >> 6);
    const int G = gridDim.x, bx = blockIdx.x;
    const int vcu = (G % 8 == 0) ? (bx % 8) * (G / 8) + bx / 8 : bx;
    const int gw = vcu * NWAVES + wave, NGW = G * NWAVES;
    unsigned char* ws = args.ws;
    unsigned* ctl = (unsigned*)(ws + WS_CTL);
    for (int u = tid; u < (LDS_BYTES - RING_BYTES) / 4; u += NTHREADS) ((LAS unsigned*)(lds + RING_BYTES))[u] = 0u;
    __syncthreads();
    XcdBarrier bar; bar.bar = ctl + CW_BAR; bar.x = 0; bar.st = nullptr;
    if (!MK_PER_PHASE) bar = xcd_barrier_post(ctl + CW_BAR, MISC + 8);
#define GRID_BAR() do { if (!MK_PER_PHASE) xcd_barrier(bar); } while (0)
    const int lo = args.ph_lo, hi = args.ph_hi;
#ifndef PHASE_MASK
#define PHASE_MASK 0xffff
#endif
#define IN(k) (((PHASE_MASK >> (k)) & 1) && lo <= (k) && (k) < hi)
#define BOTH(k) (IN(k) && IN((k) + 1))
#ifndef PROBE_REP
#define PROBE_REP 0
#endif
#define REPS(k) (1 + ((PROBE_REP >> (k)) & 1))
    const float* const* in = args.in; float* out = args.out;
    bf16_t* WT_ADA = (bf16_t*)(ws + WS_WADA); bf16_t* A_ADA = (bf16_t*)(ws + WS_AADA); bf16_t* WT_IN = (bf16_t*)(ws + WS_WIN); bf16_t* WT_OAB = (bf16_t*)(ws + WS_WOAB); bf16_t* WT_OUT = (bf16_t*)(ws + WS_WOUT);
    bf16_t* WT_UP = (bf16_t*)(ws + WS_WUP); bf16_t* WT_DOWN = (bf16_t*)(ws + WS_WDOWN); bf16_t* WT_LORA = (bf16_t*)(ws + WS_WLORA); bf16_t* ALORA = (bf16_t*)(ws + WS_ALORA);
    float* MOD = (float*)(ws + WS_MOD); bf16_t* H = (bf16_t*)(ws + WS_H); bf16_t* P = (bf16_t*)(ws + WS_P); bf16_t* LWAG = (bf16_t*)(ws + WS_LWAG); float* RSCAN = (float*)(ws + WS_RSCAN); float* GSCAN = (float*)(ws + WS_GSCAN);
    float* BON = (float*)(ws + WS_BON); bf16_t* OA = (bf16_t*)(ws + WS_OA); bf16_t* OB = (bf16_t*)(ws + WS_OB); bf16_t* YAB = (bf16_t*)(ws + WS_YAB); bf16_t* MERGED = (bf16_t*)(ws + WS_MERGED); bf16_t* X1 = (bf16_t*)(ws + WS_X1); bf16_t* U = (bf16_t*)(ws + WS_U); bf16_t* X2 = (bf16_t*)(ws + WS_X2);

    if (IN(0)) for (int rep = 0; rep < REPS(0); ++rep) {
        LAS float* scr = (LAS float*)(lds + wave * 16384);
        constexpr int I0 = (D / 64) * (NMOD / 32), I1 = (D / 64) * (INCOLS / 32), I2 = (RW / 64) * (D / 32), I3 = I2, I4 = (D / 64) * (D / 32), I5 = (D / 64) * (DFF / 32), I6 = (DFF / 64) * (D / 32),
                      I7 = 1 * (RW / 32), I8 = I7, I9 = 4 * (RW / 32), NITEMS = I1 + I2 + I3 + I4 + I7 + I8 + I9;
        for (int it = gw; it < NITEMS; it += NGW) {
            int r = it;
            if (r < I1) { const int nb = INCOLS / 32; const int n0 = 32 * (r % nb); transpose_item(in[I_WIN], INCOLS, 64 * (r / nb), n0, WT_IN, n0 < 14752 ? n0 : n0 + 96, D, 0, scr, lane); continue; } r -= I1;
            if (r < I2) { const int nb = D / 32; transpose_item(in[I_WOA], D, 64 * (r / nb), 32 * (r % nb), WT_OAB, 32 * (r % nb), D, 0, scr, lane); continue; } r -= I2;
            if (r < I3) { const int nb = D / 32; transpose_item(in[I_WOB], D, 64 * (r / nb), 32 * (r % nb), WT_OAB, 32 * (r % nb), D, RW, scr, lane); continue; } r -= I3;
            if (r < I4) { const int nb = D / 32; transpose_item(in[I_WOUT], D, 64 * (r / nb), 32 * (r % nb), WT_OUT, 32 * (r % nb), D, 0, scr, lane); continue; } r -= I4;
            if (r < I7) { const int nb = RW / 32; transpose_item(in[I_RWW2], RW, 64 * (r / nb), 32 * (r % nb), WT_LORA, 32 * (r % nb), LORA_K, 0, scr, lane); continue; } r -= I7;
            if (r < I8) { const int nb = RW / 32; transpose_item(in[I_RWA2], RW, 64 * (r / nb), 32 * (r % nb), WT_LORA, 2048 + 32 * (r % nb), LORA_K, 64, scr, lane); continue; } r -= I8;
            { const int nb = RW / 32; transpose_item(in[I_RWG2], RW, 64 * (r / nb), 32 * (r % nb), WT_LORA, 4096 + 32 * (r % nb), LORA_K, 128, scr, lane); }
        }
        for (int i = gw * 64 + lane; i < LORA_N * 48; i += NGW * 64) { const int n = i / 48, ch = i % 48, k = ch * 8, seg = n >> 11;
            const bool diag = seg == 0 ? (k < 64) : seg == 1 ? (k >= 64 && k < 128) : (k >= 128);
            if (!diag) *(u32x4*)(WT_LORA + (size_t)n * LORA_K + k) = (u32x4){0u, 0u, 0u, 0u}; }
        for (int i = gw * 64 + lane; i < 256 * (D / 4); i += NGW * 64) { const int s = i / (D / 4), c4 = (i % (D / 4)) * 4; u32x2 o = (u32x2){0u, 0u};
            if (s < NSEQ) { const f32x4 c = *(const f32x4*)((s < BP ? in[I_CP] + (size_t)s * D : in[I_CS] + (size_t)(s - BP) * D) + c4);
                o.x = pk2(c.x * sigmoidf_(c.x), c.y * sigmoidf_(c.y)); o.y = pk2(c.z * sigmoidf_(c.z), c.w * sigmoidf_(c.w)); }
            *(u32x2*)(A_ADA + (size_t)s * D + c4) = o; }
        if (BOTH(0) || rep + 1 < REPS(0)) GRID_BAR();
    }
    if (IN(1)) for (int rep = 0; rep < REPS(1); ++rep) {
        adaln_skinny(lds, in[I_WADA], A_ADA, in[I_BADA], MOD, bx, wave, lane, tid);
        if (BOTH(1) || rep + 1 < REPS(1)) GRID_BAR();
    }
    if (IN(2)) for (int rep = 0; rep < REPS(2); ++rep) {
        norm_rows<0, false>(in[I_XP], in[I_XS], in[I_N1W], MOD, 0, D, H, nullptr, gw, NGW, lane);
        if (BOTH(2) || rep + 1 < REPS(2)) GRID_BAR();
    }
    if (IN(3)) for (int rep = 0; rep < REPS(3); ++rep) {
        pg8::Gemm g{H, WT_IN, D, D}; pg8::TileOrder<1> S; S.init(MTOK / 256, LDP / 256, G, bx, D / 64);
        pg8::EpiBf16<0> E{P, LDP};
        pg8::gemm_phase(lds, g, S, E);
        if (BOTH(3) || rep + 1 < REPS(3)) GRID_BAR();
    }
    if (IN(4)) for (int rep = 0; rep < REPS(4); ++rep) {
        const float* mu = in[I_RMU];
        for (int m = gw; m < MTOK; m += NGW) {
            const bool pr = m < NPROMPT; const int ms = m - NPROMPT; const int b = pr ? (m >> 11) : (ms >> 2), t = pr ? (m & 2047) : (ms & 3), T = pr ? TP : TS;
            const bf16_t* cur = P + (size_t)m * LDP;
#pragma unroll
            for (int i = 0; i < 6; ++i) { const int j = lane + 64 * i, col = 6144 + j; const float c = bf2f(cur[col]);
                const float p = t > 0 ? bf2f(cur[col - LDP]) : (pr ? 0.f : in[I_SSHIFT][(size_t)b * RCOLS + col]);
                const float xs = c + (p - c) * mu[col];
                const float val = j < 64 ? tanhf(xs) : j < 128 ? xs : sigmoidf_(xs);
                ALORA[(size_t)m * LORA_K + j] = (bf16_t)f2bf(val); }
            if (t == T - 1) { float* so = out + (pr ? O_PSHIFT : O_SSHIFT) + (size_t)b * RCOLS; for (int col = lane; col < RCOLS; col += 64) so[col] = bf2f(cur[col]); }
            if (t >= T - 3) { float* co = out + (pr ? O_PCONV : O_SCONV) + ((size_t)b * 3 + (t - (T - 3))) * GCONV; for (int col = lane; col < GCONV; col += 64) co[col] = bf2f(cur[PC_G + col]); }
        }
        { const int hh = lane >> 4, cq = lane & 15;
        for (int item = gw; item < BP * 4 * (TP / 16); item += NGW) {
            const int b = item >> 9, hg = (item >> 7) & 3, t0 = (item & 127) * 16, h = 4 * hg + hh, c = h * GH + 8 * cq;
            const bf16_t* base = P + (size_t)(b * TP) * LDP + PC_G + c;
            f32x4 cw[3][4][2];
#pragma unroll
            for (int q = 0; q < 3; ++q)
#pragma unroll
                for (int j = 0; j < 4; ++j) { const float* cwp = in[I_CONVW] + (size_t)(3 - j) * GCONV + q * GW + c; cw[q][j][0] = *(const f32x4*)cwp; cw[q][j][1] = *(const f32x4*)(cwp + 4); }
            u32x4 win[3][3], cu[3], nx[3], n2[3];
#pragma unroll
            for (int q = 0; q < 3; ++q) {
#pragma unroll
                for (int j = 1; j < 4; ++j) win[q][j - 1] = (t0 - j >= 0) ? *(const u32x4*)(base + (ptrdiff_t)(t0 - j) * LDP + q * GW) : (u32x4){0u, 0u, 0u, 0u};
                cu[q] = *(const u32x4*)(base + (size_t)t0 * LDP + q * GW); nx[q] = *(const u32x4*)(base + (size_t)(t0 + 1) * LDP + q * GW); }
            const float nalog = -__expf(in[I_ALOG][h]), dtb = in[I_DTB][h];
            unsigned short bt_n = 0, al_n = 0, bt_2 = 0, al_2 = 0;
            if (cq == 0) { const bf16_t* rp0 = P + (size_t)(b * TP + t0) * LDP; bt_n = rp0[PC_BETA + h]; al_n = rp0[PC_ALPHA + h]; }
#pragma unroll 1
            for (int tt = 0; tt < 16; ++tt) { const int t = t0 + tt, tn = tt < 14 ? t + 2 : t0 + 15; const bf16_t* rowp = P + (size_t)(b * TP + t) * LDP;
#pragma unroll
                for (int q = 0; q < 3; ++q) n2[q] = *(const u32x4*)(base + (size_t)tn * LDP + q * GW);
                if (cq == 0) { const bf16_t* rp1 = rowp + (tt < 15 ? LDP : 0); bt_2 = rp1[PC_BETA + h]; al_2 = rp1[PC_ALPHA + h]; }
                const float bt_raw = bf2f(bt_n), al_raw = bf2f(al_n);
                float y[3][8];
#pragma unroll
                for (int q = 0; q < 3; ++q) { float a8[8];
#pragma unroll
                    for (int e = 0; e < 8; ++e) a8[e] = 0.f;
#pragma unroll
                    for (int j = 0; j < 4; ++j) { const u32x4 w = j == 0 ? cu[q] : win[q][j - 1]; const f32x4 c0 = cw[q][j][0], c1 = cw[q][j][1];
                        a8[0] += c0.x * bflo(w.x); a8[1] += c0.y * bfhi(w.x); a8[2] += c0.z * bflo(w.y); a8[3] += c0.w * bfhi(w.y); a8[4] += c1.x * bflo(w.z); a8[5] += c1.y * bfhi(w.z); a8[6] += c1.z * bflo(w.w); a8[7] += c1.w * bfhi(w.w); }
#pragma unroll
                    for (int e = 0; e < 8; ++e) y[q][e] = a8[e] * fsig(a8[e]); }
                float sq = 0.f, sk = 0.f;
#pragma unroll
                for (int e = 0; e < 8; ++e) { sq += y[0][e] * y[0][e]; sk += y[1][e] * y[1][e]; }
                const float qn = __builtin_amdgcn_rsqf(row16_sum(sq) + 1e-6f) * 0.08838834764831845f, kn = __builtin_amdgcn_rsqf(row16_sum(sk) + 1e-6f);
                float qk = 0.f;
#pragma unroll
                for (int e = 0; e < 8; ++e) { y[0][e] *= qn; y[1][e] *= kn; qk += y[0][e] * y[1][e]; }
                qk = row16_sum(qk);
                unsigned char* recb = (unsigned char*)GSCAN + ((size_t)(b * GHEADS + h) * TP + t) * GRB;
#pragma unroll
                for (int q = 0; q < 3; ++q) *(bf16x8*)(recb + q * 256 + 16 * cq) = pack8((f32x4){y[q][0], y[q][1], y[q][2], y[q][3]}, (f32x4){y[q][4], y[q][5], y[q][6], y[q][7]});
                if (cq == 0) { const float beta = sigmoidf_(bt_raw); const float la = nalog * softplusf_(al_raw + dtb); *(f32x4*)(recb + 768) = (f32x4){__expf(la), beta, qk, la}; }
#pragma unroll
                for (int q = 0; q < 3; ++q) { win[q][2] = win[q][1]; win[q][1] = win[q][0]; win[q][0] = cu[q]; cu[q] = nx[q]; nx[q] = n2[q]; }
                bt_n = bt_2; al_n = al_2;
            }
        } }
        if (BOTH(4) || rep + 1 < REPS(4)) GRID_BAR();
    }
    if (IN(5)) for (int rep = 0; rep < REPS(5); ++rep) {
        pg8::Gemm g{ALORA, WT_LORA, LORA_K, LORA_K}; pg8::TileOrder<1> S; S.init(MTOK / 256, LORA_N / 256, G, bx, LORA_K / 64);
        pg8::EpiLora E{LWAG, in[I_RW0], in[I_RA0]};
        pg8::gemm_phase(lds, g, S, E);
        if (BOTH(5) || rep + 1 < REPS(5)) GRID_BAR();
    }
    if (IN(6)) for (int rep = 0; rep < REPS(6); ++rep) {
        const float* mu = in[I_RMU]; const int hh = lane >> 4, cq = lane & 15;
        if (args.sub & 1) for (int u = gw; u < NSAMP * 6; u += NGW) {
            const int m = NPROMPT + u / 6, gi = u - (u / 6) * 6;
            const bool pr = false; const int ms = m - NPROMPT; const int b = ms >> 2, t = ms & 3;
            const bf16_t* cur = P + (size_t)m * LDP;
            if (gi < 4) {
                if (pr) continue;
                const bf16_t* lw = LWAG + (size_t)m * LORA_N;
                u32x2 cr[2][3], pv[2][3]; f32x4 wv[2], av[2];
#pragma unroll
                for (int bi = 0; bi < 2; ++bi) { const int c = (8 * gi + 4 * bi + hh) * RH + 4 * cq;
#pragma unroll
                    for (int q = 0; q < 3; ++q) { cr[bi][q] = *(const u32x2*)(cur + q * RW + c); pv[bi][q] = t > 0 ? *(const u32x2*)(cur - LDP + q * RW + c) : (u32x2){0u, 0u}; }
                    { const f32x4 lv = cvt4(*(const u32x2*)(lw + c)); wv[bi] = (f32x4){__expf(lv.x), __expf(lv.y), __expf(lv.z), __expf(lv.w)}; } av[bi] = cvt4(*(const u32x2*)(lw + RW + c)); }
#pragma unroll
                for (int bi = 0; bi < 2; ++bi) { const int h = 8 * gi + 4 * bi + hh, c = h * RH + 4 * cq; f32x4 x[3];
#pragma unroll
                    for (int q = 0; q < 3; ++q) { const f32x4 cv = (f32x4){bflo(cr[bi][q].x), bfhi(cr[bi][q].x), bflo(cr[bi][q].y), bfhi(cr[bi][q].y)};
                        f32x4 p = (f32x4){bflo(pv[bi][q].x), bfhi(pv[bi][q].x), bflo(pv[bi][q].y), bfhi(pv[bi][q].y)};
                        if (t == 0 && !pr) p = *(const f32x4*)(in[I_SSHIFT] + (size_t)b * RCOLS + q * RW + c);
                        x[q] = cv + (p - cv) * *(const f32x4*)(mu + q * RW + c); }
                    const f32x4 kr = x[1] * *(const f32x4*)(in[I_RKK] + c);
                    const float ss = row16_sum(kr.x * kr.x + kr.y * kr.y + kr.z * kr.z + kr.w * kr.w);
                    const f32x4 kk = kr * __builtin_amdgcn_rsqf(ss + 1e-6f);
                    const f32x4 a4 = av[bi]; const f32x4 kp = x[1] * ((a4 - 1.0f) * *(const f32x4*)(in[I_RKA] + c) + 1.0f);
                    const f32x4 rk = *(const f32x4*)(in[I_RRK] + c); const f32x4 rkp = x[0] * kp * rk;
                    const float bon = row16_sum(rkp.x + rkp.y + rkp.z + rkp.w);
                    if (cq == 0) BON[(size_t)m * RHEADS + h] = bon;
                    float* rec = RSCAN + ((pr ? ((size_t)(b * RHEADS + h) * TP + t) : ((size_t)BP * RHEADS * TP + (size_t)(b * RHEADS + h) * TS + t))) * RREC + 4 * cq;
                    *(f32x4*)(rec) = wv[bi]; *(f32x4*)(rec + 64) = kk; *(f32x4*)(rec + 128) = kk * a4; *(f32x4*)(rec + 192) = kp; *(f32x4*)(rec + 256) = x[0]; *(f32x4*)(rec + 320) = x[2]; }
            } else {
                const int g8 = 8 * (gi - 4);
                u32x4 raw[2][3][4];
#pragma unroll
                for (int bi = 0; bi < 2; ++bi) { const int c = (g8 + 4 * bi + hh) * GH + 8 * cq;
#pragma unroll
                    for (int q = 0; q < 3; ++q)
#pragma unroll
                        for (int j = 0; j < 4; ++j) raw[bi][q][j] = (t - j >= 0) ? *(const u32x4*)(cur - (size_t)j * LDP + PC_G + q * GW + c) : (u32x4){0u, 0u, 0u, 0u}; }
#pragma unroll
                for (int bi = 0; bi < 2; ++bi) { const int h = g8 + 4 * bi + hh, c = h * GH + 8 * cq; float y[3][8];
#pragma unroll
                    for (int q = 0; q < 3; ++q) { float a8[8];
#pragma unroll
                        for (int e = 0; e < 8; ++e) a8[e] = 0.f;
#pragma unroll
                        for (int j = 0; j < 4; ++j) { const float* cwp = in[I_CONVW] + (size_t)(3 - j) * GCONV + q * GW + c; const f32x4 c0 = *(const f32x4*)cwp, c1 = *(const f32x4*)(cwp + 4);
                            f32x4 x0 = (f32x4){bflo(raw[bi][q][j].x), bfhi(raw[bi][q][j].x), bflo(raw[bi][q][j].y), bfhi(raw[bi][q][j].y)}, x1 = (f32x4){bflo(raw[bi][q][j].z), bfhi(raw[bi][q][j].z), bflo(raw[bi][q][j].w), bfhi(raw[bi][q][j].w)};
                            if (t - j < 0 && !pr) { const float* sp = in[I_SCONV] + ((size_t)b * 3 + (3 + t - j)) * GCONV + q * GW + c; x0 = *(const f32x4*)sp; x1 = *(const f32x4*)(sp + 4); }
                            a8[0] += c0.x * x0.x; a8[1] += c0.y * x0.y; a8[2] += c0.z * x0.z; a8[3] += c0.w * x0.w; a8[4] += c1.x * x1.x; a8[5] += c1.y * x1.y; a8[6] += c1.z * x1.z; a8[7] += c1.w * x1.w; }
#pragma unroll
                        for (int e = 0; e < 8; ++e) y[q][e] = a8[e] * fsig(a8[e]); }
                    float sq = 0.f, sk = 0.f;
#pragma unroll
                    for (int e = 0; e < 8; ++e) { sq += y[0][e] * y[0][e]; sk += y[1][e] * y[1][e]; }
                    const float qn = __builtin_amdgcn_rsqf(row16_sum(sq) + 1e-6f) * 0.08838834764831845f, kn = __builtin_amdgcn_rsqf(row16_sum(sk) + 1e-6f);
                    float qk = 0.f;
#pragma unroll
                    for (int e = 0; e < 8; ++e) { y[0][e] *= qn; y[1][e] *= kn; qk += y[0][e] * y[1][e]; }
                    qk = row16_sum(qk);
                    float* rec = GSCAN + ((size_t)BP * GHEADS * TP + (size_t)(b * GHEADS + h) * TS + t) * GREC;
                    unsigned char* recb = (unsigned char*)GSCAN + ((size_t)(b * GHEADS + h) * TP + t) * GRB;
#pragma unroll
                    for (int q = 0; q < 3; ++q) {
                        if (pr) *(bf16x8*)(recb + q * 256 + 16 * cq) = pack8((f32x4){y[q][0], y[q][1], y[q][2], y[q][3]}, (f32x4){y[q][4], y[q][5], y[q][6], y[q][7]});
                        else { *(f32x4*)(rec + q * 128 + 8 * cq) = (f32x4){y[q][0], y[q][1], y[q][2], y[q][3]}; *(f32x4*)(rec + q * 128 + 8 * cq + 4) = (f32x4){y[q][4], y[q][5], y[q][6], y[q][7]}; } }
                    if (cq == 0) { const float beta = sigmoidf_(bf2f(cur[PC_BETA + h]));
                        const float la = -__expf(in[I_ALOG][h]) * softplusf_(bf2f(cur[PC_ALPHA + h]) + in[I_DTB][h]);
                        *(f32x4*)(pr ? (float*)(recb + 768) : rec + 384) = (f32x4){__expf(la), beta, qk, la}; } }
            }
        }
        if (args.sub & 2) { LAS unsigned char* wl = lds + wave * 16384; const RwPrepIn rin{P, LWAG, in[I_RMU], in[I_RKK], in[I_RKA], in[I_RRK], BON, (unsigned char*)RSCAN}; unsigned char* RKDb = (unsigned char*)RSCAN + 68 * MiB;
          for (int ch = gw; ch < NRCHUNK; ch += NGW) rwkv_chunk_prep(wl, rin, ch >> 6, ch & 63, RKDb + (size_t)ch * RK_BYTES, (float*)(ws + WS_BON + 3 * MiB) + (size_t)ch * 64, lane); }
        if (args.sub & 4) { LAS unsigned char* wl = lds + wave * 16384;
          unsigned char* FRb = (unsigned char*)out; unsigned char* UBb = FRb + (size_t)NCHUNK * CK_FR; float* CDb = (float*)(ws + WS_BON + 2 * MiB);
          for (int ch = gw; ch < NCHUNK; ch += NGW) gdn_chunk_prep(wl, (const unsigned char*)GSCAN + (size_t)ch * 32 * GRB, FRb + (size_t)ch * CK_FR, UBb + (size_t)ch * CK_UB, CDb + ch, lane); }
        if (BOTH(6) || rep + 1 < REPS(6)) GRID_BAR();
    }
    if (IN(8)) for (int rep = 0; rep < REPS(8); ++rep) {
        const int xw = ((bx & 7) << 5) | (bx >> 3);
        if (wave == 0) gdn_mfma_wave((const unsigned char*)out, (const unsigned char*)out + (size_t)NCHUNK * CK_FR, (const float*)(ws + WS_BON + 2 * MiB), OB, out + O_PGDN, xw, lane);
        else if (wave == 1) rwkv_mfma_wave((const unsigned char*)RSCAN + 68 * MiB, (const float*)(ws + WS_BON + 3 * MiB), (const unsigned char*)RSCAN, OA, out + O_PWKV, xw, lane);
        else { const int sw = bx * 6 + (wave - 2), nsw = G * 6; LAS float* scr = (LAS float*)(lds + (wave - 2) * 8704);
            for (int it = sw; it < BS * RHEADS * 4; it += nsw) rwkv_sample_item(RSCAN, in[I_SWKV], OA, out + O_SWKV, it, lane);
            for (int it = sw; it < BS * GHEADS * 4; it += nsw) gdn_sample_item(scr, GSCAN, in[I_SGDN], OB, out + O_SGDN, it, lane);
            constexpr int J5 = (D / 64) * (DFF / 32), J6 = (DFF / 64) * (D / 32);
            for (int it = sw; it < J5 + J6; it += nsw) {
                if (it < J5) { const int nb = DFF / 32; transpose_item(in[I_WUP], DFF, 64 * (it / nb), 32 * (it % nb), WT_UP, 32 * (it % nb), D, 0, scr, lane); }
                else { const int q = it - J5, nb = D / 32; transpose_item(in[I_WDOWN], D, 64 * (q / nb), 32 * (q % nb), WT_DOWN, 32 * (q % nb), DFF, 0, scr, lane); } } }
        __syncthreads();
        if (BOTH(8) || rep + 1 < REPS(8)) GRID_BAR();
    }
    if (IN(9)) for (int rep = 0; rep < REPS(9); ++rep) {
        const float* mu = in[I_RMU]; const int hh = lane >> 4, cq = lane & 15;
        { struct RA { u32x2 o[2], g[2], cv[2], pv[2]; float bon[2]; }; RA ca, na;
#define P9_LOADA(R, uu) do { const int m_ = (uu) >> 2, gi_ = (uu) & 3; const bool pr_ = m_ < NPROMPT; const int t_ = pr_ ? (m_ & 2047) : ((m_ - NPROMPT) & 3); const bf16_t* cur_ = P + (size_t)m_ * LDP; \
            _Pragma("unroll") for (int bi = 0; bi < 2; ++bi) { const int h_ = 8 * gi_ + 4 * bi + hh, c_ = h_ * RH + 4 * cq; \
                R.o[bi] = *(const u32x2*)(OA + (size_t)m_ * RW + c_); R.g[bi] = *(const u32x2*)(LWAG + (size_t)m_ * LORA_N + 2 * RW + c_); \
                R.cv[bi] = *(const u32x2*)(cur_ + 2 * RW + c_); R.pv[bi] = t_ > 0 ? *(const u32x2*)(cur_ - LDP + 2 * RW + c_) : (u32x2){0u, 0u}; R.bon[bi] = BON[(size_t)m_ * RHEADS + h_]; } } while (0)
          constexpr int NA = MTOK * 4;
          if (gw < NA) P9_LOADA(ca, gw);
          for (int u = gw; u < NA; u += NGW) {
            { const int un = u + NGW < NA ? u + NGW : u; P9_LOADA(na, un); }
            const int m = u >> 2, gi = u & 3;
            const bool pr = m < NPROMPT; const int ms = m - NPROMPT; const int b = pr ? (m >> 11) : (ms >> 2), t = pr ? (m & 2047) : (ms & 3);
#pragma unroll
            for (int bi = 0; bi < 2; ++bi) { const int h = 8 * gi + 4 * bi + hh, c = h * RH + 4 * cq;
                const f32x4 o = cvt4(ca.o[bi]); const float mean = row16_sum(o.x + o.y + o.z + o.w) * (1.0f / 64.0f); const f32x4 d = o - mean;
                const float var = row16_sum(d.x * d.x + d.y * d.y + d.z * d.z + d.w * d.w) * (1.0f / 64.0f);
                const f32x4 vc = cvt4(ca.cv[bi]); f32x4 vp = cvt4(ca.pv[bi]);
                if (t == 0 && !pr) vp = *(const f32x4*)(in[I_SSHIFT] + (size_t)b * RCOLS + 2 * RW + c);
                const f32x4 v4 = vc + (vp - vc) * *(const f32x4*)(mu + 2 * RW + c);
                f32x4 on = d * __builtin_amdgcn_rsqf(var + 64e-5f) * *(const f32x4*)(in[I_LNXW] + c) + *(const f32x4*)(in[I_LNXB] + c);
                on = (on + v4 * ca.bon[bi]) * cvt4(ca.g[bi]);
                u32x2 w; w.x = pk2(on.x, on.y); w.y = pk2(on.z, on.w); *(u32x2*)(YAB + (size_t)m * D + c) = w; }
            ca = na; }
#undef P9_LOADA
        }
        { struct RB { u32x4 ow[2], zw[2]; }; RB cb_, nb;
#define P9_LOADB(R, uu) do { const int m_ = (uu) >> 1, g8_ = 8 * ((uu) & 1); const bf16_t* cur_ = P + (size_t)m_ * LDP; \
            _Pragma("unroll") for (int bi = 0; bi < 2; ++bi) { const int c_ = (g8_ + 4 * bi + hh) * GH + 8 * cq; R.ow[bi] = *(const u32x4*)(OB + (size_t)m_ * GW + c_); R.zw[bi] = *(const u32x4*)(cur_ + PC_Z + c_); } } while (0)
          constexpr int NB = MTOK * 2;
          const f32x4 n0 = *(const f32x4*)(in[I_GNW] + 8 * cq), n1 = *(const f32x4*)(in[I_GNW] + 8 * cq + 4);
          if (gw < NB) P9_LOADB(cb_, gw);
          for (int u = gw; u < NB; u += NGW) {
            { const int un = u + NGW < NB ? u + NGW : u; P9_LOADB(nb, un); }
            const int m = u >> 1, g8 = 8 * (u & 1);
#pragma unroll
            for (int bi = 0; bi < 2; ++bi) { const int c = (g8 + 4 * bi + hh) * GH + 8 * cq;
                const f32x4 a = cvt4((u32x2){cb_.ow[bi].x, cb_.ow[bi].y}), bq = cvt4((u32x2){cb_.ow[bi].z, cb_.ow[bi].w});
                const float rs = __builtin_amdgcn_rsqf(row16_sum(a.x * a.x + a.y * a.y + a.z * a.z + a.w * a.w + bq.x * bq.x + bq.y * bq.y + bq.z * bq.z + bq.w * bq.w) * (1.0f / 128.0f) + 1e-6f);
                const u32x4 zq = cb_.zw[bi];
                const float z[8] = {bflo(zq.x), bfhi(zq.x), bflo(zq.y), bfhi(zq.y), bflo(zq.z), bfhi(zq.z), bflo(zq.w), bfhi(zq.w)};
                u32x4 w; w.x = pk2(a.x * rs * n0.x * z[0] * fsig(z[0]), a.y * rs * n0.y * z[1] * fsig(z[1])); w.y = pk2(a.z * rs * n0.z * z[2] * fsig(z[2]), a.w * rs * n0.w * z[3] * fsig(z[3]));
                w.z = pk2(bq.x * rs * n1.x * z[4] * fsig(z[4]), bq.y * rs * n1.y * z[5] * fsig(z[5])); w.w = pk2(bq.z * rs * n1.z * z[6] * fsig(z[6]), bq.w * rs * n1.w * z[7] * fsig(z[7]));
                *(u32x4*)(YAB + (size_t)m * D + RW + c) = w; }
            cb_ = nb; }
#undef P9_LOADB
        }
        if (BOTH(9) || rep + 1 < REPS(9)) GRID_BAR();
    }
    if (IN(10)) for (int rep = 0; rep < REPS(10); ++rep) {
        pg8::Gemm g{YAB, WT_OAB, D, D}; pg8::TileOrder<2> S; S.init(MTOK / 256, D / 256, G, bx, RW / 64, G == 256 ? 2 * G : 0); S.chain = true;
        pg8::EpiMergeChain E{MERGED, P};
        pg8::gemm_phase(lds, g, S, E);
        if (G == 256) { pg8::TailArgs ta{(float*)(ws + WS_H), ctl + CW_TAIL + 0 * 8192, nullptr, nullptr, nullptr, nullptr, MERGED, D, P}; pg8::gemm_tail<8, 2>(lds, g, MTOK / 256, D / 256, G, bx, 2, 8, ta); }
        if (BOTH(10) || rep + 1 < REPS(10)) GRID_BAR();
    }
    if (IN(11)) for (int rep = 0; rep < REPS(11); ++rep) {
        pg8::Gemm g{MERGED, WT_OUT, D, D}; pg8::TileOrder<1> S; S.init(MTOK / 256, D / 256, G, bx, D / 64, G == 256 ? 2 * G : 0);
        pg8::EpiResGate<false> E{in[I_XP], in[I_XS], MOD + 2 * D, X1};
        pg8::gemm_phase(lds, g, S, E);
        if (G == 256) { pg8::TailArgs ta{(float*)(ws + WS_H), ctl + CW_TAIL + 1 * 8192, in[I_XP], in[I_XS], MOD + 2 * D, nullptr, X1, D, nullptr}; pg8::gemm_tail<8, 0>(lds, g, MTOK / 256, D / 256, G, bx, 2, 8, ta); }
        if (BOTH(11) || rep + 1 < REPS(11)) GRID_BAR();
    }
    if (IN(12)) for (int rep = 0; rep < REPS(12); ++rep) {
        norm_rows<0, true>((const float*)X1, nullptr, in[I_N2W], MOD, 3 * D, 4 * D, H, nullptr, gw, NGW, lane);
        if (BOTH(12) || rep + 1 < REPS(12)) GRID_BAR();
    }
    if (IN(13)) for (int rep = 0; rep < REPS(13); ++rep) {
        pg8::Gemm g{H, WT_UP, D, D}; pg8::TileOrder<1> S; S.init(MTOK / 256, DFF / 256, G, bx, D / 64, G == 256 ? 8 * G : 0);
        pg8::EpiBf16<1> E{U, DFF};
        pg8::gemm_phase(lds, g, S, E);
        if (G == 256) { pg8::TailArgs ta{(float*)(ws + WS_P), ctl + CW_TAIL + 2 * 8192, nullptr, nullptr, nullptr, nullptr, U, DFF, nullptr}; pg8::gemm_tail<2, 1>(lds, g, MTOK / 256, DFF / 256, G, bx, 8, 32, ta); }
        if (BOTH(13) || rep + 1 < REPS(13)) GRID_BAR();
    }
    if (IN(14)) for (int rep = 0; rep < REPS(14); ++rep) {
        pg8::Gemm g{U, WT_DOWN, DFF, DFF}; pg8::TileOrder<1> S; S.init(MTOK / 256, D / 256, G, bx, DFF / 64, G == 256 ? 2 * G : 0);
        pg8::EpiResGate<true> E{(const float*)X1, nullptr, MOD + 5 * D, X2};
        pg8::gemm_phase(lds, g, S, E);
        if (G == 256) { pg8::TailArgs ta{(float*)(ws + WS_H), ctl + CW_TAIL + 3 * 8192, (const float*)X1, nullptr, MOD + 5 * D, nullptr, X2, D, nullptr}; pg8::gemm_tail<8, 3>(lds, g, MTOK / 256, D / 256, G, bx, 2, 32, ta); }
        if (BOTH(14) || rep + 1 < REPS(14)) GRID_BAR();
    }
    if (IN(15)) for (int rep = 0; rep < REPS(15); ++rep) {
        norm_rows<1, true>((const float*)X2, nullptr, in[I_FNW], nullptr, 0, 0, nullptr, out + O_Y, gw, NGW, lane);
    }
#undef IN
#undef BOTH
#undef GRID_BAR
}

extern "C" void kernel_launch(void* const* d_in, const int* in_sizes, int n_in, void* d_out, int out_size, void* d_ws, size_t ws_size, hipStream_t stream) {
    static int grid = 0;
    if (grid == 0) {
        if (n_in != 34 || (size_t)out_size != O_END || ws_size < WS_END) { fprintf(stderr, "kernel_launch: unexpected problem: n_in %d out %d ws %zu (need %zu)\n", n_in, out_size, ws_size, (size_t)WS_END); grid = -1; return; }
        int dev = 0, cus = 0, per_cu = 0;
        if (hipGetDevice(&dev) != hipSuccess || hipDeviceGetAttribute(&cus, hipDeviceAttributeMultiprocessorCount, dev) != hipSuccess) { grid = -1; return; }
        if (hipFuncSetAttribute((const void*)fwd_kernel, hipFuncAttributeMaxDynamicSharedMemorySize, LDS_BYTES) != hipSuccess) { fprintf(stderr, "kernel_launch: hipFuncSetAttribute failed\n"); grid = -1; return; }
        if (hipOccupancyMaxActiveBlocksPerMultiprocessor(&per_cu, (const void*)fwd_kernel, NTHREADS, LDS_BYTES) != hipSuccess || per_cu < 1) fprintf(stderr, "kernel_launch: occupancy query says %d\n", per_cu);
        (void)hipGetLastError();
        grid = cus;
    }
    if (grid < 0) return;
    if (hipMemsetAsync((char*)d_ws + WS_CTL, 0, CTL_ZERO_BYTES, stream) != hipSuccess) return;
    Args a{}; a.sub = 7;
    for (int i = 0; i < 34; ++i) a.in[i] = (const float*)d_in[i];
    a.out = (float*)d_out; a.ws = (unsigned char*)d_ws;
#if MK_PER_PHASE
    for (int p = 0; p < NPHASE; ++p) { a.ph_lo = p; a.ph_hi = p + 1; hipLaunchKernelGGL(fwd_kernel, dim3(grid), dim3(NTHREADS), LDS_BYTES, stream, a); }
#else
#ifdef PROBE_PHASE
    a.ph_lo = 0; a.ph_hi = PROBE_PHASE + 1; hipLaunchKernelGGL(fwd_kernel, dim3(grid), dim3(NTHREADS), LDS_BYTES, stream, a);
    if (PROBE_TWICE) { (void)hipMemsetAsync((char*)d_ws + WS_CTL, 0, CTL_ZERO_BYTES, stream); a.ph_lo = PROBE_PHASE; a.ph_hi = PROBE_PHASE + 1; a.sub = PROBE_TWICE; hipLaunchKernelGGL(fwd_kernel, dim3(grid), dim3(NTHREADS), LDS_BYTES, stream, a); a.sub = 7; }
    if (PROBE_PHASE + 1 < NPHASE) { (void)hipMemsetAsync((char*)d_ws + WS_CTL, 0, CTL_ZERO_BYTES, stream); a.ph_lo = PROBE_PHASE + 1; a.ph_hi = NPHASE; hipLaunchKernelGGL(fwd_kernel, dim3(grid), dim3(NTHREADS), LDS_BYTES, stream, a); }
#else
    a.ph_lo = 0; a.ph_hi = NPHASE; hipLaunchKernelGGL(fwd_kernel, dim3(grid), dim3(NTHREADS), LDS_BYTES, stream, a);
#endif
#endif
    const hipError_t le = hipPeekAtLastError();
    if (le != hipSuccess) fprintf(stderr, "kernel_launch: launch failed: %s\n", hipGetErrorName(le));
}
```

Measured before the change: 4.858 ms.

## Add nontemporal streaming loads/stores, stage per-head constants in LDS, block-contiguous adaLN norm

Marks streamed activation, weight-transpose and chunk-data accesses as nontemporal so they pollute the cache less. Adds a block-contiguous adaLN RMSNorm that precomputes w*(1+scale) and shift in LDS for the block's dominant sequence. Also stages RWKV per-head mu/k constants in LDS, hoists loop-invariant gate, LN and norm-weight vectors, rotates the transpose item order, and shrinks the zeroed control region. This is a bundle of many small memory-traffic tweaks, and any cache-hint change can hurt reuse the code relied on.

Result: faster. 4.730 ms (median of 2 runs) (-2.6%).

```diff
diff --git a/kernel.hip b/kernel.hip
--- a/kernel.hip
+++ b/kernel.hip
@@ -27,7 +27,7 @@
 constexpr size_t O_Y = 0, O_PWKV = 35651584, O_PSHIFT = 36175872, O_PGDN = 36201984, O_PCONV = 37250560, O_SWKV = 37324288, O_SSHIFT = 54101504, O_SGDN = 54937088, O_SCONV = 88491520, O_END = 90850816;
 
 constexpr size_t MiB = 1u << 20;
-constexpr size_t WS_CTL = 0, CTL_ZERO_BYTES = 1 * MiB;
+constexpr size_t WS_CTL = 0, CTL_ZERO_BYTES = 256 * 1024;
 constexpr size_t WS_WOAB = 2 * MiB, WS_WOUT = 34 * MiB, WS_WUP = 66 * MiB, WS_WDOWN = 194 * MiB, WS_MOD = 322 * MiB, WS_WLORA = 346 * MiB, WS_ALORA = 351 * MiB;
 constexpr size_t WS_H = 358 * MiB, WS_P = 426 * MiB, WS_X = 809 * MiB;
 constexpr size_t WS_WADA = WS_X, WS_AADA = WS_X + 192 * MiB, WS_WIN = WS_X + 194 * MiB;
@@ -116,7 +116,7 @@
 #pragma unroll
                     for (int j = 0; j < 4; ++j) { const float a = fmaxf(v0[j], 0.f), b = fmaxf(v1[j], 0.f); v0[j] = a * a; v1[j] = b * b; } }
                 u32x4 w; w.x = cvt_pk_bf16(v0[0], v0[1]); w.y = cvt_pk_bf16(v0[2], v0[3]); w.z = cvt_pk_bf16(v1[0], v1[1]); w.w = cvt_pk_bf16(v1[2], v1[3]);
-                *(u32x4*)(rowp + bj * HALF) = w; } }
+                __builtin_nontemporal_store(w, (u32x4*)(rowp + bj * HALF)); } }
     }
 };
 struct EpiLora {
@@ -178,8 +178,8 @@
 #pragma unroll
             for (int m = 0; m < 4; ++m) { const bf16_t* grow = P + (size_t)(rb + ai * HALF + m * 16) * LDP + col0;
 #pragma unroll
-                for (int bj = 0; bj < 2; ++bj) { ga[m][bj] = (u32x4){0u, 0u, 0u, 0u}; if (!fin) ga[m][bj] = *(const u32x4*)(grow + PC_GA + bj * HALF);
-                    gb[m][bj] = *(const u32x4*)(grow + PC_GB + bj * HALF); } }
+                for (int bj = 0; bj < 2; ++bj) { ga[m][bj] = (u32x4){0u, 0u, 0u, 0u}; if (!fin) ga[m][bj] = __builtin_nontemporal_load((const u32x4*)(grow + PC_GA + bj * HALF));
+                    if (fin) gb[m][bj] = __builtin_nontemporal_load((const u32x4*)(grow + PC_GB + bj * HALF)); else gb[m][bj] = *(const u32x4*)(grow + PC_GB + bj * HALF); } }
             __builtin_amdgcn_sched_barrier(0);
 #pragma unroll
             for (int m = 0; m < 4; ++m) { bf16_t* rowp = O + (size_t)(rb + ai * HALF + m * 16) * D + col0;
@@ -202,14 +202,20 @@
     __device__ __forceinline__ void mid(ACC_T, const Unit&, int, int, int, int) const {}
     __device__ __forceinline__ void operator()(ACC_T, const Unit& u, int wr, int wc, int fr, int fq) const {
         const int row0 = u.pm * BM + wr * 64 + fr, col0 = u.pn * BM + wc * 32 + 8 * fq;
+        const bool uni = u.pm < NPROMPT / BM;
+        f32x4 gq[2][2];
+        { const float* g0p = gate + (size_t)seq_of_row(u.pm * BM) * NMOD + col0;
+#pragma unroll
+          for (int bj = 0; bj < 2; ++bj) { gq[bj][0] = *(const f32x4*)(g0p + bj * HALF); gq[bj][1] = *(const f32x4*)(g0p + bj * HALF + 4); } }
         FOR_AIM { const int row = row0 + ai * HALF + m * 16; const int s = seq_of_row(row);
             const float* grow = gate + (size_t)s * NMOD + col0; bf16_t* orow = out + (size_t)row * D + col0;
 #pragma unroll
             for (int bj = 0; bj < 2; ++bj) { f32x4 b0, b1;
-                if (BASE_BF16) { const u32x4 bw = *(const u32x4*)((const bf16_t*)bp + (size_t)row * D + col0 + bj * HALF);
+                if (BASE_BF16) { const u32x4 bw = __builtin_nontemporal_load((const u32x4*)((const bf16_t*)bp + (size_t)row * D + col0 + bj * HALF));
                     b0 = (f32x4){bflo(bw.x), bfhi(bw.x), bflo(bw.y), bfhi(bw.y)}; b1 = (f32x4){bflo(bw.z), bfhi(bw.z), bflo(bw.w), bfhi(bw.w)}; }
-                else { const float* brow = (row < NPROMPT ? bp + (size_t)row * D : bs + (size_t)(row - NPROMPT) * D) + col0 + bj * HALF; b0 = *(const f32x4*)brow; b1 = *(const f32x4*)(brow + 4); }
-                const f32x4 v0 = b0 + *(const f32x4*)(grow + bj * HALF) * acc[ai][bj][m][0], v1 = b1 + *(const f32x4*)(grow + bj * HALF + 4) * acc[ai][bj][m][1];
+                else { const float* brow = (row < NPROMPT ? bp + (size_t)row * D : bs + (size_t)(row - NPROMPT) * D) + col0 + bj * HALF; b0 = __builtin_nontemporal_load((const f32x4*)brow); b1 = __builtin_nontemporal_load((const f32x4*)(brow + 4)); }
+                f32x4 g0 = gq[bj][0], g1 = gq[bj][1]; if (!uni) { g0 = *(const f32x4*)(grow + bj * HALF); g1 = *(const f32x4*)(grow + bj * HALF + 4); }
+                const f32x4 v0 = b0 + g0 * acc[ai][bj][m][0], v1 = b1 + g1 * acc[ai][bj][m][1];
                 u32x4 w; w.x = cvt_pk_bf16(v0[0], v0[1]); w.y = cvt_pk_bf16(v0[2], v0[3]); w.z = cvt_pk_bf16(v1[0], v1[1]); w.w = cvt_pk_bf16(v1[2], v1[3]);
                 *(u32x4*)(orow + bj * HALF) = w; } }
     }
@@ -416,6 +422,7 @@
 }
 
 constexpr int CW_BAR = 4096, CW_TAIL = 16384;
+static_assert((size_t)(CW_TAIL + 4 * 8192) * 4 <= CTL_ZERO_BYTES && CW_BAR + XCD_BAR_WORDS <= CW_TAIL, "control words inside the zeroed area");
 struct Args { const float* in[34]; float* out; unsigned char* ws; int ph_lo, ph_hi, sub; };
 enum { I_XP = 0, I_XS, I_SWKV, I_SSHIFT, I_SGDN, I_SCONV, I_CP, I_CS, I_N1W, I_N2W, I_WADA, I_BADA, I_WIN, I_RMU, I_RW0, I_RWW2, I_RA0, I_RWA2, I_RWG2, I_RKK, I_RKA, I_RRK, I_LNXW, I_LNXB, I_CONVW, I_ALOG, I_DTB, I_GNW, I_WOA, I_WOB, I_WOUT, I_WUP, I_WDOWN, I_FNW };
 constexpr int NPHASE = 16;
@@ -423,7 +430,7 @@
 __device__ __forceinline__ void transpose_item(const float* W, int N, int k0, int n0, bf16_t* WT, size_t dst_row0, int dst_ld, int dst_k0, LAS float* scr, int lane) {
     float xv[32];
 #pragma unroll
-    for (int i = 0; i < 32; ++i) { const int kk = 2 * i + (lane >> 5); xv[i] = W[(size_t)(k0 + kk) * N + n0 + (lane & 31)]; }
+    for (int i = 0; i < 32; ++i) { const int kk = 2 * i + (lane >> 5); xv[i] = __builtin_nontemporal_load(W + (size_t)(k0 + kk) * N + n0 + (lane & 31)); }
     __builtin_amdgcn_sched_barrier(0);
 #pragma unroll
     for (int i = 0; i < 32; ++i) { const int kk = 2 * i + (lane >> 5); scr[kk * 33 + (lane & 31)] = xv[i]; }
@@ -440,8 +447,12 @@
 __device__ __forceinline__ void norm_rows(const float* xp, const float* xs_, const float* nw, const float* mod, int sh_off, int sc_off, bf16_t* ob, float* of, int gw, int NGW, int lane) {
     constexpr int NR = IN_BF16 ? 8 : 16;
     f32x4 rc[NR], rn[NR];
-#define NR_LOAD(R, mm) do { if (IN_BF16) { const bf16_t* xr_ = (const bf16_t*)xp + (size_t)(mm) * D; _Pragma("unroll") for (int j = 0; j < NR; ++j) R[j] = *(const f32x4*)(xr_ + (j * 64 + lane) * 8); } \
-        else { const float* xr_ = ((mm) < NPROMPT ? xp + (size_t)(mm) * D : xs_ + (size_t)((mm) - NPROMPT) * D); _Pragma("unroll") for (int j = 0; j < NR; ++j) R[j] = *(const f32x4*)(xr_ + (j * 64 + lane) * 4); } } while (0)
+#define NR_LOAD(R, mm) do { if (IN_BF16) { const bf16_t* xr_ = (const bf16_t*)xp + (size_t)(mm) * D; _Pragma("unroll") for (int j = 0; j < NR; ++j) R[j] = __builtin_nontemporal_load((const f32x4*)(xr_ + (j * 64 + lane) * 8)); } \
+        else { const float* xr_ = ((mm) < NPROMPT ? xp + (size_t)(mm) * D : xs_ + (size_t)((mm) - NPROMPT) * D); _Pragma("unroll") for (int j = 0; j < NR; ++j) R[j] = __builtin_nontemporal_load((const f32x4*)(xr_ + (j * 64 + lane) * 4)); } } while (0)
+    f32x4 nwv[16];
+    if (MODE == 1) {
+#pragma unroll
+        for (int j = 0; j < 16; ++j) { const int c = IN_BF16 ? ((j >> 1) * 64 + lane) * 8 + (j & 1) * 4 : (j * 64 + lane) * 4; nwv[j] = *(const f32x4*)(nw + c); } }
     if (gw < MTOK) NR_LOAD(rc, gw);
     for (int m = gw; m < MTOK; m += NGW) {
         { const int mn = m + NGW < MTOK ? m + NGW : m; NR_LOAD(rn, mn); }
@@ -462,12 +473,53 @@
                 const f32x4 y = v[j] * rstd * w * (sc + 1.0f) + sh; u32x2 o; o.x = pk2(y.x, y.y); o.y = pk2(y.z, y.w); *(u32x2*)(ob + (size_t)m * D + c) = o; }
         } else {
 #pragma unroll
-            for (int j = 0; j < 16; ++j) { const int c = IN_BF16 ? ((j >> 1) * 64 + lane) * 8 + (j & 1) * 4 : (j * 64 + lane) * 4; const f32x4 w = *(const f32x4*)(nw + c); *(f32x4*)(of + (size_t)m * D + c) = v[j] * rstd * w; }
+            for (int j = 0; j < 16; ++j) { const int c = IN_BF16 ? ((j >> 1) * 64 + lane) * 8 + (j & 1) * 4 : (j * 64 + lane) * 4; *(f32x4*)(of + (size_t)m * D + c) = v[j] * rstd * nwv[j]; }
         }
 #pragma unroll
         for (int j = 0; j < NR; ++j) rc[j] = rn[j];
     }
 #undef NR_LOAD
+}
+
+template <bool IN_BF16>
+__device__ __forceinline__ void norm_rows_blk(LAS unsigned char* lds, const float* xp, const float* xs_, const float* nw, const float* mod, int sh_off, int sc_off, bf16_t* ob, int bx, int G, int wave, int lane, int tid) {
+    constexpr int NR = IN_BF16 ? 8 : 16;
+    const int r0 = (int)(((long)MTOK * bx) / G), r1 = (int)(((long)MTOK * (bx + 1)) / G), seqc = seq_of_row(r0);
+    LAS f32x4* gS = (LAS f32x4*)lds; LAS f32x4* hS = (LAS f32x4*)(lds + 16384);
+    { const float* mr = mod + (size_t)seqc * NMOD;
+      for (int i = tid; i < D / 4; i += NTHREADS) { const f32x4 w = *(const f32x4*)(nw + 4 * i), sc = *(const f32x4*)(mr + sc_off + 4 * i); gS[i] = w * (sc + 1.0f); hS[i] = *(const f32x4*)(mr + sh_off + 4 * i); } }
+    __syncthreads();
+    f32x4 rc[NR], rn[NR];
+#define NRB_LOAD(R, mm) do { if (IN_BF16) { const bf16_t* xr_ = (const bf16_t*)xp + (size_t)(mm) * D; _Pragma("unroll") for (int j = 0; j < NR; ++j) R[j] = __builtin_nontemporal_load((const f32x4*)(xr_ + (j * 64 + lane) * 8)); } \
+        else { const float* xr_ = ((mm) < NPROMPT ? xp + (size_t)(mm) * D : xs_ + (size_t)((mm) - NPROMPT) * D); _Pragma("unroll") for (int j = 0; j < NR; ++j) R[j] = __builtin_nontemporal_load((const f32x4*)(xr_ + (j * 64 + lane) * 4)); } } while (0)
+    if (r0 + wave < r1) NRB_LOAD(rc, r0 + wave);
+    for (int m = r0 + wave; m < r1; m += NWAVES) {
+        { const int mn = m + NWAVES < r1 ? m + NWAVES : m; NRB_LOAD(rn, mn); }
+        f32x4 v[16]; float ss = 0.f;
+        if (IN_BF16) {
+#pragma unroll
+            for (int j = 0; j < 8; ++j) { const u32x4 w = __builtin_bit_cast(u32x4, rc[j]); v[2 * j] = (f32x4){bflo(w.x), bfhi(w.x), bflo(w.y), bfhi(w.y)}; v[2 * j + 1] = (f32x4){bflo(w.z), bfhi(w.z), bflo(w.w), bfhi(w.w)}; }
+        } else {
+#pragma unroll
+            for (int j = 0; j < 16; ++j) v[j] = rc[j < NR ? j : 0]; }
+#pragma unroll
+        for (int j = 0; j < 16; ++j) ss += (v[j].x * v[j].x + v[j].y * v[j].y) + (v[j].z * v[j].z + v[j].w * v[j].w);
+        const float rstd = 1.0f / sqrtf(wave_sum(ss) * (1.0f / D) + 1e-6f);
+        const int s = seq_of_row(m);
+        if (s == seqc) {
+#pragma unroll
+            for (int j = 0; j < 16; ++j) { const int c = IN_BF16 ? ((j >> 1) * 64 + lane) * 8 + (j & 1) * 4 : (j * 64 + lane) * 4;
+                const f32x4 y = v[j] * rstd * gS[c >> 2] + hS[c >> 2]; u32x2 o; o.x = pk2(y.x, y.y); o.y = pk2(y.z, y.w); *(u32x2*)(ob + (size_t)m * D + c) = o; }
+        } else { const float* mr = mod + (size_t)s * NMOD;
+#pragma unroll
+            for (int j = 0; j < 16; ++j) { const int c = IN_BF16 ? ((j >> 1) * 64 + lane) * 8 + (j & 1) * 4 : (j * 64 + lane) * 4; const f32x4 w = *(const f32x4*)(nw + c), sc = *(const f32x4*)(mr + sc_off + c), sh = *(const f32x4*)(mr + sh_off + c);
+                const f32x4 y = v[j] * rstd * (w * (sc + 1.0f)) + sh; u32x2 o; o.x = pk2(y.x, y.y); o.y = pk2(y.z, y.w); *(u32x2*)(ob + (size_t)m * D + c) = o; }
+        }
+#pragma unroll
+        for (int j = 0; j < NR; ++j) rc[j] = rn[j];
+    }
+#undef NRB_LOAD
+    __syncthreads();
 }
 
 #define RWKV_STEP(S, w4, kk4, b4, kp4, r4, vv, oo) do { \
@@ -811,7 +863,7 @@
         const unsigned char* ck = FR + (size_t)ch * CK_FR;
         const float cd = CD[ch];
         f32x16 vn, o;
-        { const u32x4 u0 = ((const u32x4*)(UB + (size_t)ch * CK_UB))[(sl * 64 + lane) * 2], u1 = ((const u32x4*)(UB + (size_t)ch * CK_UB))[(sl * 64 + lane) * 2 + 1];
+        { const u32x4 u0 = __builtin_nontemporal_load((const u32x4*)(UB + (size_t)ch * CK_UB) + (sl * 64 + lane) * 2), u1 = __builtin_nontemporal_load((const u32x4*)(UB + (size_t)ch * CK_UB) + (sl * 64 + lane) * 2 + 1);
           vn[0] = bflo(u0.x); vn[1] = bfhi(u0.x); vn[2] = bflo(u0.y); vn[3] = bfhi(u0.y); vn[4] = bflo(u0.z); vn[5] = bfhi(u0.z); vn[6] = bflo(u0.w); vn[7] = bfhi(u0.w);
           vn[8] = bflo(u1.x); vn[9] = bfhi(u1.x); vn[10] = bflo(u1.y); vn[11] = bfhi(u1.y); vn[12] = bflo(u1.z); vn[13] = bfhi(u1.z); vn[14] = bflo(u1.w); vn[15] = bfhi(u1.w); }
 #pragma unroll
@@ -840,7 +892,7 @@
 constexpr int RK_WC = 0, RK_RG = 4096, RK_ARB = 8192, RK_BT = 10240, RK_ARK = 14336, RK_KPT = 16384, RK_UC = 20480, RK_BYTES = 24576, NRCHUNK = BP * RHEADS * (TP / 32);
 static_assert(68 * MiB + (size_t)NRCHUNK * RK_BYTES <= (size_t)BP * RHEADS * TP * RREC * 4 && (size_t)BP * RHEADS * TP * RH * 4 <= 68 * MiB, "VCH and the RWKV chunk data fit the prompt part of the RSCAN region");
 __device__ __forceinline__ bf16x8 words8(unsigned a, unsigned b, unsigned c, unsigned d) { return __builtin_bit_cast(bf16x8, (u32x4){a, b, c, d}); }
-struct RwPrepIn { const bf16_t* P; const bf16_t* LWAG; const float* mu; const float* kkw; const float* kaw; const float* rkw; float* BON; unsigned char* VF; };
+struct RwPrepIn { const bf16_t* P; const bf16_t* LWAG; const float* mu; const float* kkw; const float* kaw; const float* rkw; float* BON; unsigned char* VF; const LAS float* kc; };
 __device__ __forceinline__ f32x4 mix4(u32x2 c, u32x2 p, f32x4 m) { const f32x4 cv = (f32x4){bflo(c.x), bfhi(c.x), bflo(c.y), bfhi(c.y)}, pv = (f32x4){bflo(p.x), bfhi(p.x), bflo(p.y), bfhi(p.y)}; return cv + (pv - cv) * m; }
 __device__ __forceinline__ void rwkv_chunk_prep(LAS unsigned char* wl, const RwPrepIn& I, int bh, int cc, unsigned char* rk, float* gc, int lane) {
     int r = lane & 31, h = lane >> 5;
@@ -854,7 +906,7 @@
 #pragma unroll
         for (int q = 0; q < 2; ++q) { const int c = 16 * blk + 4 * h + 8 * q;
             const u32x2 kc = *(const u32x2*)(cur + RW + c), kp = *(const u32x2*)(prv + RW + c) & pm_;
-            const f32x4 kr = mix4(kc, kp, *(const f32x4*)(I.mu + RW + cb + c)) * *(const f32x4*)(I.kkw + cb + c); ss += kr.x * kr.x + kr.y * kr.y + kr.z * kr.z + kr.w * kr.w; } }
+            const f32x4 kr = mix4(kc, kp, *(const LAS f32x4*)(I.kc + 64 + c)) * *(const LAS f32x4*)(I.kc + 128 + c); ss += kr.x * kr.x + kr.y * kr.y + kr.z * kr.z + kr.w * kr.w; } }
     asm volatile("" ::: "memory");
     ss += __shfl_xor(ss, 32);
     const float rinv = __builtin_amdgcn_rsqf(ss + 1e-6f); float bon = 0.f;
@@ -882,14 +934,14 @@
             eg[e] = __expf(x); en[e] = __builtin_amdgcn_rcpf(eg[e]); ep[e] = eg[e] * __expf(-wv8[e]);
             eG[e] = __shfl(eg[e], 31, 32); el[e] = eG[e] * en[e]; }
         const f32x4 a0 = cvt4(qa0), a1 = cvt4(qa1);
-        const f32x4 r0 = mix4(qrc0, qrp0, *(const f32x4*)(I.mu + cb + c0));
-        const f32x4 r1 = mix4(qrc1, qrp1, *(const f32x4*)(I.mu + cb + c1));
-        const f32x4 kx0 = mix4(qkc0, qkp0, *(const f32x4*)(I.mu + RW + cb + c0));
-        const f32x4 kx1 = mix4(qkc1, qkp1, *(const f32x4*)(I.mu + RW + cb + c1));
-        const f32x4 k0 = kx0 * *(const f32x4*)(I.kkw + cb + c0) * rinv, k1 = kx1 * *(const f32x4*)(I.kkw + cb + c1) * rinv;
-        const f32x4 p0 = kx0 * ((a0 - 1.0f) * *(const f32x4*)(I.kaw + cb + c0) + 1.0f), p1 = kx1 * ((a1 - 1.0f) * *(const f32x4*)(I.kaw + cb + c1) + 1.0f);
+        const f32x4 r0 = mix4(qrc0, qrp0, *(const LAS f32x4*)(I.kc + c0));
+        const f32x4 r1 = mix4(qrc1, qrp1, *(const LAS f32x4*)(I.kc + c1));
+        const f32x4 kx0 = mix4(qkc0, qkp0, *(const LAS f32x4*)(I.kc + 64 + c0));
+        const f32x4 kx1 = mix4(qkc1, qkp1, *(const LAS f32x4*)(I.kc + 64 + c1));
+        const f32x4 k0 = kx0 * *(const LAS f32x4*)(I.kc + 128 + c0) * rinv, k1 = kx1 * *(const LAS f32x4*)(I.kc + 128 + c1) * rinv;
+        const f32x4 p0 = kx0 * ((a0 - 1.0f) * *(const LAS f32x4*)(I.kc + 192 + c0) + 1.0f), p1 = kx1 * ((a1 - 1.0f) * *(const LAS f32x4*)(I.kc + 192 + c1) + 1.0f);
         const f32x4 b0 = k0 * a0, b1 = k1 * a1;
-        { const f32x4 q0 = r0 * p0 * *(const f32x4*)(I.rkw + cb + c0), q1 = r1 * p1 * *(const f32x4*)(I.rkw + cb + c1); bon += (q0.x + q0.y + q0.z + q0.w) + (q1.x + q1.y + q1.z + q1.w); }
+        { const f32x4 q0 = r0 * p0 * *(const LAS f32x4*)(I.kc + 256 + c0), q1 = r1 * p1 * *(const LAS f32x4*)(I.kc + 256 + c1); bon += (q0.x + q0.y + q0.z + q0.w) + (q1.x + q1.y + q1.z + q1.w); }
         const bf16x8 kkg_ = pack8((f32x4){k0.x * ep[0], k0.y * ep[1], k0.z * ep[2], k0.w * ep[3]}, (f32x4){k1.x * ep[4], k1.y * ep[5], k1.z * ep[6], k1.w * ep[7]});
         const bf16x8 bi_ = pack8((f32x4){b0.x * en[0], b0.y * en[1], b0.z * en[2], b0.w * en[3]}, (f32x4){b1.x * en[4], b1.y * en[5], b1.z * en[6], b1.w * en[7]});
         const bf16x8 kpi_ = pack8((f32x4){p0.x * en[0], p0.y * en[1], p0.z * en[2], p0.w * en[3]}, (f32x4){p1.x * en[4], p1.y * en[5], p1.z * en[6], p1.w * en[7]});
@@ -981,14 +1033,14 @@
         const unsigned char* rk = RKD + (size_t)ch * RK_BYTES;
         const float* gcp = GC + (size_t)ch * 64 + 4 * h;
         f32x16 c, o;
-        { const u32x4 u0 = ((const u32x4*)(rk + RK_UC))[(vs * 64 + lane) * 2], u1 = ((const u32x4*)(rk + RK_UC))[(vs * 64 + lane) * 2 + 1];
+        { const u32x4 u0 = __builtin_nontemporal_load((const u32x4*)(rk + RK_UC) + (vs * 64 + lane) * 2), u1 = __builtin_nontemporal_load((const u32x4*)(rk + RK_UC) + (vs * 64 + lane) * 2 + 1);
           c[0] = bflo(u0.x); c[1] = bfhi(u0.x); c[2] = bflo(u0.y); c[3] = bfhi(u0.y); c[4] = bflo(u0.z); c[5] = bfhi(u0.z); c[6] = bflo(u0.w); c[7] = bfhi(u0.w);
           c[8] = bflo(u1.x); c[9] = bfhi(u1.x); c[10] = bflo(u1.y); c[11] = bfhi(u1.y); c[12] = bflo(u1.z); c[13] = bfhi(u1.z); c[14] = bflo(u1.w); c[15] = bfhi(u1.w); }
 #pragma unroll
         for (int i = 0; i < 16; ++i) o[i] = 0.f;
         bf16x8 vf[2];
 #pragma unroll
-        for (int s = 0; s < 2; ++s) vf[s] = ((const bf16x8*)(VF + (size_t)ch * 4096))[(vs * 2 + s) * 64 + lane];
+        for (int s = 0; s < 2; ++s) vf[s] = __builtin_nontemporal_load((const bf16x8*)(VF + (size_t)ch * 4096) + (vs * 2 + s) * 64 + lane);
 #pragma unroll
         for (int kb = 0; kb < 2; ++kb)
 #pragma unroll
@@ -1077,7 +1129,7 @@
         const float* wp = W + (size_t)(kb + 8 * h) * NMOD + n0 + r;
         const LAS unsigned char* sl = lds + kh * 2 * SLB + r * 80 + h * 16;
         float x0[16], x1[16], x2[16], x3[16];
-#define AD_LOADW(x, g) do { const float* p_ = wp + (size_t)(32 * (g)) * NMOD; _Pragma("unroll") for (int j_ = 0; j_ < 16; ++j_) x[j_] = p_[(size_t)((j_ >> 3) * 16 + (j_ & 7)) * NMOD]; } while (0)
+#define AD_LOADW(x, g) do { const float* p_ = wp + (size_t)(32 * (g)) * NMOD; _Pragma("unroll") for (int j_ = 0; j_ < 16; ++j_) x[j_] = __builtin_nontemporal_load(p_ + (size_t)((j_ >> 3) * 16 + (j_ & 7)) * NMOD); } while (0)
 #define AD_COMP(x, g) do { const LAS unsigned char* b_ = sl + ((g) & 1) * SLB; _Pragma("unroll") for (int q_ = 0; q_ < 2; ++q_) { \
         const bf16x8 wf_ = pack8((f32x4){x[q_ * 8], x[q_ * 8 + 1], x[q_ * 8 + 2], x[q_ * 8 + 3]}, (f32x4){x[q_ * 8 + 4], x[q_ * 8 + 5], x[q_ * 8 + 6], x[q_ * 8 + 7]}); \
         _Pragma("unroll") for (int sb_ = 0; sb_ < 5; ++sb_) acc[sb_] = MFMA32(wf_, *(const LAS bf16x8*)(b_ + sb_ * 32 * 80 + q_ * 32), acc[sb_]); } } while (0)
@@ -1155,7 +1207,7 @@
         constexpr int I0 = (D / 64) * (NMOD / 32), I1 = (D / 64) * (INCOLS / 32), I2 = (RW / 64) * (D / 32), I3 = I2, I4 = (D / 64) * (D / 32), I5 = (D / 64) * (DFF / 32), I6 = (DFF / 64) * (D / 32),
                       I7 = 1 * (RW / 32), I8 = I7, I9 = 4 * (RW / 32), NITEMS = I1 + I2 + I3 + I4 + I7 + I8 + I9;
         for (int it = gw; it < NITEMS; it += NGW) {
-            int r = it;
+            int r = it + I1; if (r >= NITEMS) r -= NITEMS;
             if (r < I1) { const int nb = INCOLS / 32; const int n0 = 32 * (r % nb); transpose_item(in[I_WIN], INCOLS, 64 * (r / nb), n0, WT_IN, n0 < 14752 ? n0 : n0 + 96, D, 0, scr, lane); continue; } r -= I1;
             if (r < I2) { const int nb = D / 32; transpose_item(in[I_WOA], D, 64 * (r / nb), 32 * (r % nb), WT_OAB, 32 * (r % nb), D, 0, scr, lane); continue; } r -= I2;
             if (r < I3) { const int nb = D / 32; transpose_item(in[I_WOB], D, 64 * (r / nb), 32 * (r % nb), WT_OAB, 32 * (r % nb), D, RW, scr, lane); continue; } r -= I3;
@@ -1178,7 +1230,7 @@
         if (BOTH(1) || rep + 1 < REPS(1)) GRID_BAR();
     }
     if (IN(2)) for (int rep = 0; rep < REPS(2); ++rep) {
-        norm_rows<0, false>(in[I_XP], in[I_XS], in[I_N1W], MOD, 0, D, H, nullptr, gw, NGW, lane);
+        norm_rows_blk<false>(lds, in[I_XP], in[I_XS], in[I_N1W], MOD, 0, D, H, bx, G, wave, lane, tid);
         if (BOTH(2) || rep + 1 < REPS(2)) GRID_BAR();
     }
     if (IN(3)) for (int rep = 0; rep < REPS(3); ++rep) {
@@ -1332,8 +1384,13 @@
                         *(f32x4*)(pr ? (float*)(recb + 768) : rec + 384) = (f32x4){__expf(la), beta, qk, la}; } }
             }
         }
-        if (args.sub & 2) { LAS unsigned char* wl = lds + wave * 16384; const RwPrepIn rin{P, LWAG, in[I_RMU], in[I_RKK], in[I_RKA], in[I_RRK], BON, (unsigned char*)RSCAN}; unsigned char* RKDb = (unsigned char*)RSCAN + 68 * MiB;
-          for (int ch = gw; ch < NRCHUNK; ch += NGW) rwkv_chunk_prep(wl, rin, ch >> 6, ch & 63, RKDb + (size_t)ch * RK_BYTES, (float*)(ws + WS_BON + 3 * MiB) + (size_t)ch * 64, lane); }
+        if (args.sub & 2) { LAS unsigned char* wl = lds + wave * 16384; LAS float* kcw = (LAS float*)(lds + 133120 + wave * 1536);
+          const RwPrepIn rin{P, LWAG, in[I_RMU], in[I_RKK], in[I_RKA], in[I_RRK], BON, (unsigned char*)RSCAN, kcw}; unsigned char* RKDb = (unsigned char*)RSCAN + 68 * MiB; int staged = -1;
+          for (int ch = gw; ch < NRCHUNK; ch += NGW) { const int hd = (ch >> 6) & 31;
+              if (hd != staged) { const int cbh = hd * RH + lane; asm volatile("s_waitcnt lgkmcnt(0)" ::: "memory");
+                  kcw[lane] = in[I_RMU][cbh]; kcw[64 + lane] = in[I_RMU][RW + cbh]; kcw[128 + lane] = in[I_RKK][cbh]; kcw[192 + lane] = in[I_RKA][cbh]; kcw[256 + lane] = in[I_RRK][cbh];
+                  asm volatile("s_waitcnt lgkmcnt(0)" ::: "memory"); staged = hd; }
+              rwkv_chunk_prep(wl, rin, ch >> 6, ch & 63, RKDb + (size_t)ch * RK_BYTES, (float*)(ws + WS_BON + 3 * MiB) + (size_t)ch * 64, lane); } }
         if (args.sub & 4) { LAS unsigned char* wl = lds + wave * 16384;
           unsigned char* FRb = (unsigned char*)out; unsigned char* UBb = FRb + (size_t)NCHUNK * CK_FR; float* CDb = (float*)(ws + WS_BON + 2 * MiB);
           for (int ch = gw; ch < NCHUNK; ch += NGW) gdn_chunk_prep(wl, (const unsigned char*)GSCAN + (size_t)ch * 32 * GRB, FRb + (size_t)ch * CK_FR, UBb + (size_t)ch * CK_UB, CDb + ch, lane); }
@@ -1361,6 +1418,9 @@
                 R.o[bi] = *(const u32x2*)(OA + (size_t)m_ * RW + c_); R.g[bi] = *(const u32x2*)(LWAG + (size_t)m_ * LORA_N + 2 * RW + c_); \
                 R.cv[bi] = *(const u32x2*)(cur_ + 2 * RW + c_); R.pv[bi] = t_ > 0 ? *(const u32x2*)(cur_ - LDP + 2 * RW + c_) : (u32x2){0u, 0u}; R.bon[bi] = BON[(size_t)m_ * RHEADS + h_]; } } while (0)
           constexpr int NA = MTOK * 4;
+          f32x4 kmu[2], klw[2], klb[2];
+#pragma unroll
+          for (int bi = 0; bi < 2; ++bi) { const int c = (8 * (gw & 3) + 4 * bi + hh) * RH + 4 * cq; kmu[bi] = *(const f32x4*)(mu + 2 * RW + c); klw[bi] = *(const f32x4*)(in[I_LNXW] + c); klb[bi] = *(const f32x4*)(in[I_LNXB] + c); }
           if (gw < NA) P9_LOADA(ca, gw);
           for (int u = gw; u < NA; u += NGW) {
             { const int un = u + NGW < NA ? u + NGW : u; P9_LOADA(na, un); }
@@ -1372,8 +1432,8 @@
                 const float var = row16_sum(d.x * d.x + d.y * d.y + d.z * d.z + d.w * d.w) * (1.0f / 64.0f);
                 const f32x4 vc = cvt4(ca.cv[bi]); f32x4 vp = cvt4(ca.pv[bi]);
                 if (t == 0 && !pr) vp = *(const f32x4*)(in[I_SSHIFT] + (size_t)b * RCOLS + 2 * RW + c);
-                const f32x4 v4 = vc + (vp - vc) * *(const f32x4*)(mu + 2 * RW + c);
-                f32x4 on = d * __builtin_amdgcn_rsqf(var + 64e-5f) * *(const f32x4*)(in[I_LNXW] + c) + *(const f32x4*)(in[I_LNXB] + c);
+                const f32x4 v4 = vc + (vp - vc) * kmu[bi];
+                f32x4 on = d * __builtin_amdgcn_rsqf(var + 64e-5f) * klw[bi] + klb[bi];
                 on = (on + v4 * ca.bon[bi]) * cvt4(ca.g[bi]);
                 u32x2 w; w.x = pk2(on.x, on.y); w.y = pk2(on.z, on.w); *(u32x2*)(YAB + (size_t)m * D + c) = w; }
             ca = na; }
@@ -1417,7 +1477,7 @@
         if (BOTH(11) || rep + 1 < REPS(11)) GRID_BAR();
     }
     if (IN(12)) for (int rep = 0; rep < REPS(12); ++rep) {
-        norm_rows<0, true>((const float*)X1, nullptr, in[I_N2W], MOD, 3 * D, 4 * D, H, nullptr, gw, NGW, lane);
+        norm_rows_blk<true>(lds, (const float*)X1, nullptr, in[I_N2W], MOD, 3 * D, 4 * D, H, bx, G, wave, lane, tid);
         if (BOTH(12) || rep + 1 < REPS(12)) GRID_BAR();
     }
     if (IN(13)) for (int rep = 0; rep < REPS(13); ++rep) {
```
